# Optimization experiments

Measured on AMD Instinct MI355X. Metric: run time of the kernel, lower is better.

Reference implementation:

```python
"""Two consecutive layers of a hybrid diffusion / flow-matching backbone over latent tokens,
with the context as an un-noised prefix of the same trunk.

Inputs:
  x      (BATCH, SEQ, D_MODEL)      noisy latent tokens, flattened grid: row = t // GRID_W, col = t % GRID_W
  c      (BATCH, D_MODEL)           per-sample conditioning (timestep embedding + pooled condition)
  ctx    (BATCH, CTX_LEN, D_MODEL)  context tokens (no grid, no position)
  c_ctx  (D_MODEL,)                 learned constant modulation vector for context tokens
  + learned parameters, stacked over layers (all layers / even layers / odd layers)
Output:
  (BATCH, SEQ, D_MODEL) latent residual stream after DEPTH layers.

Even layers: windowed GQA with per-head sink (8 heads) || 2-D neighbourhood attention (8 heads),
             one combined input projection, concatenated heads, one output projection.
Odd layers:  multi-head latent attention (low-rank KV, decoupled 2-D rotary key).
Every layer: adaLN-modulated pre-RMSNorm sub-layers with gated residuals, then a squared-ReLU MLP.
Context tokens use the same weights, are modulated by c_ctx and read only context tokens;
latent queries read their latent selection plus all context keys in one softmax.
"""
import jax
import jax.numpy as jnp
from jax import lax

D_MODEL = 1024
BATCH = 2
SEQ = 8192
DEPTH = 2

GRID_W = 64
CTX_LEN = 256
HEAD_DIM = 64
A_HEADS = 8
A_KV_HEADS = 2
A_WINDOW = 128
A_BLOCK = 128
B_HEADS = 8
NA_ROWS = 8
NA_COLS = 16
QA_W = A_HEADS * HEAD_DIM
KVA_W = A_KV_HEADS * HEAD_DIM
QKVB_W = B_HEADS * HEAD_DIM
EVEN_SPLITS = (QA_W, QA_W + KVA_W, QA_W + 2 * KVA_W, QA_W + 2 * KVA_W + QKVB_W, QA_W + 2 * KVA_W + 2 * QKVB_W)
EVEN_IN = QA_W + 2 * KVA_W + 3 * QKVB_W
EVEN_OUT = (A_HEADS + B_HEADS) * HEAD_DIM
C_HEADS = 16
C_Q_RANK = 384
C_KV_RANK = 256
C_NOPE = 64
C_ROPE = 32
C_V = 64
C_IN = C_Q_RANK + C_KV_RANK + C_ROPE
C_OUT = C_HEADS * C_V
Q_BLOCK = 128
D_FF = 4 * D_MODEL
N_EVEN = (DEPTH + 1) // 2
N_ODD = DEPTH // 2
ROPE_THETA = 10000.0
NORM_EPS = 1e-6
NEG_INF = -1e30


def rms_norm(x, g):
    xf = x.astype(jnp.float32)
    y = xf * lax.rsqrt(jnp.mean(xf * xf, axis=-1, keepdims=True) + NORM_EPS)
    return (y * g.astype(jnp.float32)).astype(x.dtype)


def modulate(h, shift, scale):
    return h * (1 + scale) + shift


def adaln(cond, w, b):
    m = jax.nn.silu(cond) @ w + b
    return jnp.split(m[:, None, :], 6, axis=-1)


def rope_1d(x, pos):
    half = x.shape[-1] // 2
    inv = ROPE_THETA ** (-jnp.arange(half, dtype=jnp.float32) / half)
    ang = pos.astype(jnp.float32)[:, None] * inv[None, :]
    cos, sin = jnp.cos(ang)[:, None, :], jnp.sin(ang)[:, None, :]
    x1, x2 = x[..., :half], x[..., half:]
    return jnp.concatenate([x1 * cos - x2 * sin, x1 * sin + x2 * cos], axis=-1).astype(x.dtype)


def rope_2d(x, row, col):
    half = x.shape[-1] // 2
    return jnp.concatenate([rope_1d(x[..., :half], row), rope_1d(x[..., half:], col)], axis=-1)


def squared_relu_mlp(h, w1, w2):
    return jnp.square(jax.nn.relu(h @ w1)) @ w2


def ctx_self_attention(q, k, v, scale, sink=None):
    bsz, n, hq, dq = q.shape
    g = k.shape[2]
    r = hq // g
    qg = q.reshape(bsz, n, g, r, dq)
    s = jnp.einsum('bqgrd,bkgd->bgrqk', qg, k, preferred_element_type=jnp.float32) * scale
    if sink is not None:
        sk = jnp.broadcast_to(sink.astype(jnp.float32).reshape(g, r)[None, :, :, None, None], (bsz, g, r, n, 1))
        s = jnp.concatenate([s, sk], axis=-1)
    p = jax.nn.softmax(s, axis=-1)[..., :n].astype(v.dtype)
    o = jnp.einsum('bgrqk,bkgd->bqgrd', p, v)
    return o.reshape(bsz, n, hq * v.shape[-1])


def window_attention(q, k, v, kc, vc, sink):
    bsz, seq, hq, d = q.shape
    g = k.shape[2]
    r = hq // g
    nb = seq // A_BLOCK
    qb = q.reshape(bsz, nb, A_BLOCK, g, r, d)

    def band(t):
        tb = jnp.pad(t.reshape(bsz, nb, A_BLOCK, g, d), ((0, 0), (1, 1), (0, 0), (0, 0), (0, 0)))
        return jnp.concatenate([tb[:, :-2], tb[:, 1:-1], tb[:, 2:]], axis=2)

    kb, vb = band(k), band(v)
    qpos = jnp.arange(seq).reshape(nb, A_BLOCK)
    kpos = (jnp.arange(nb)[:, None] - 1) * A_BLOCK + jnp.arange(3 * A_BLOCK)[None, :]
    valid = ((kpos[:, None, :] >= 0) & (kpos[:, None, :] < seq)
             & (jnp.abs(qpos[:, :, None] - kpos[:, None, :]) <= A_WINDOW))
    scale = d ** -0.5
    s_loc = jnp.einsum('bnqgrd,bnkgd->bngrqk', qb, kb, preferred_element_type=jnp.float32) * scale
    s_loc = jnp.where(valid[None, :, None, None], s_loc, NEG_INF)
    s_ctx = jnp.einsum('bnqgrd,bcgd->bngrqc', qb, kc, preferred_element_type=jnp.float32) * scale
    s_sink = jnp.broadcast_to(sink.astype(jnp.float32).reshape(g, r)[None, None, :, :, None, None],
                              (bsz, nb, g, r, A_BLOCK, 1))
    p = jax.nn.softmax(jnp.concatenate([s_loc, s_ctx, s_sink], axis=-1), axis=-1).astype(v.dtype)
    nloc = 3 * A_BLOCK
    nctx = kc.shape[1]
    o = (jnp.einsum('bngrqk,bnkgd->bnqgrd', p[..., :nloc], vb)
         + jnp.einsum('bngrqc,bcgd->bnqgrd', p[..., nloc:nloc + nctx], vc))
    return o.reshape(bsz, seq, hq * d)


def neighbourhood_attention(q, k, v, kc, vc, rpb, rows_n):
    bsz, _, h, d = q.shape
    kh = min(NA_ROWS, rows_n)
    r = jnp.arange(rows_n)
    row_idx = jnp.clip(r - kh // 2, 0, rows_n - kh)[:, None] + jnp.arange(kh)[None, :]
    cq = jnp.arange(GRID_W)
    c0 = jnp.clip(cq - NA_COLS // 2, 0, GRID_W - NA_COLS)
    col_ok = (cq[None, :] >= c0[:, None]) & (cq[None, :] < c0[:, None] + NA_COLS)
    dri = row_idx - r[:, None] + NA_ROWS - 1
    dci = jnp.clip(cq[None, :] - cq[:, None], 1 - NA_COLS, NA_COLS - 1) + NA_COLS - 1
    bias = rpb.astype(jnp.float32)[:, dri[:, None, :, None], dci[None, :, None, :]]
    bias = jnp.moveaxis(bias, 0, 1)
    qg = q.reshape(bsz, rows_n, GRID_W, h, d)
    kg = k.reshape(bsz, rows_n, GRID_W, h, d)[:, row_idx]
    vg = v.reshape(bsz, rows_n, GRID_W, h, d)[:, row_idx]
    scale = d ** -0.5
    s_loc = jnp.einsum('brqhd,brikhd->brhqik', qg, kg, preferred_element_type=jnp.float32) * scale + bias[None]
    s_loc = jnp.where(col_ok[:, None, :], s_loc, NEG_INF).reshape(bsz, rows_n, h, GRID_W, kh * GRID_W)
    s_ctx = jnp.einsum('brqhd,bchd->brhqc', qg, kc, preferred_element_type=jnp.float32) * scale
    p = jax.nn.softmax(jnp.concatenate([s_loc, s_ctx], axis=-1), axis=-1).astype(v.dtype)
    nloc = kh * GRID_W
    p_loc = p[..., :nloc].reshape(bsz, rows_n, h, GRID_W, kh, GRID_W)
    o = jnp.einsum('brhqik,brikhd->brqhd', p_loc, vg) + jnp.einsum('brhqc,bchd->brqhd', p[..., nloc:], vc)
    return o.reshape(bsz, rows_n * GRID_W, h * d)


def blockwise_dense_attention(q, k, v, kc, vc, scale):
    bsz, seq, h, dq = q.shape
    nb = seq // Q_BLOCK
    kall = jnp.concatenate([kc, k], axis=1)
    vall = jnp.concatenate([vc, v], axis=1)
    qb = jnp.moveaxis(q.reshape(bsz, nb, Q_BLOCK, h, dq), 1, 0)

    def one_block(qblk):
        s = jnp.einsum('bqhd,bkhd->bhqk', qblk, kall, preferred_element_type=jnp.float32) * scale
        p = jax.nn.softmax(s, axis=-1).astype(vall.dtype)
        return jnp.einsum('bhqk,bkhd->bqhd', p, vall)

    o = lax.map(one_block, qb)
    return jnp.moveaxis(o, 0, 1).reshape(bsz, seq, h * v.shape[-1])


def even_mixer(h_lat, h_ctx, row, col, rows_n, w_in, w_out, a_qn, a_kn, a_sink, b_qn, b_kn, b_rpb, need_ctx_out):
    def heads(hh):
        bsz, n, _ = hh.shape
        qa, ka, va, qb, kb, vb = jnp.split(hh @ w_in, EVEN_SPLITS, axis=-1)
        qa = rms_norm(qa.reshape(bsz, n, A_HEADS, HEAD_DIM), a_qn)
        ka = rms_norm(ka.reshape(bsz, n, A_KV_HEADS, HEAD_DIM), a_kn)
        va = va.reshape(bsz, n, A_KV_HEADS, HEAD_DIM)
        qb = rms_norm(qb.reshape(bsz, n, B_HEADS, HEAD_DIM), b_qn)
        kb = rms_norm(kb.reshape(bsz, n, B_HEADS, HEAD_DIM), b_kn)
        vb = vb.reshape(bsz, n, B_HEADS, HEAD_DIM)
        return qa, ka, va, qb, kb, vb

    qa, ka, va, qb, kb, vb = heads(h_lat)
    qa_c, ka_c, va_c, qb_c, kb_c, vb_c = heads(h_ctx)
    qa = rope_2d(qa, row, col)
    ka = rope_2d(ka, row, col)
    o_a = window_attention(qa, ka, va, ka_c, va_c, a_sink)
    o_b = neighbourhood_attention(qb, kb, vb, kb_c, vb_c, b_rpb, rows_n)
    y_lat = jnp.concatenate([o_a, o_b], axis=-1) @ w_out
    y_ctx = None
    if need_ctx_out:
        scale = HEAD_DIM ** -0.5
        oa_c = ctx_self_attention(qa_c, ka_c, va_c, scale, a_sink)
        ob_c = ctx_self_attention(qb_c, kb_c, vb_c, scale)
        y_ctx = jnp.concatenate([oa_c, ob_c], axis=-1) @ w_out
    return y_lat, y_ctx


def mla_project(hh, w_in, qa_norm, kva_norm, w_uq, w_ukv, qn_nope, qn_rope, kn_nope, kn_rope):
    bsz, n, _ = hh.shape
    cq, ckv, kr = jnp.split(hh @ w_in, (C_Q_RANK, C_Q_RANK + C_KV_RANK), axis=-1)
    q = (rms_norm(cq, qa_norm) @ w_uq).reshape(bsz, n, C_HEADS, C_NOPE + C_ROPE)
    kv = (rms_norm(ckv, kva_norm) @ w_ukv).reshape(bsz, n, C_HEADS, C_NOPE + C_V)
    q_nope = rms_norm(q[..., :C_NOPE], qn_nope)
    q_rope = rms_norm(q[..., C_NOPE:], qn_rope)
    k_nope = rms_norm(kv[..., :C_NOPE], kn_nope)
    v = kv[..., C_NOPE:]
    k_rope = rms_norm(kr[:, :, None, :], kn_rope)
    return q_nope, q_rope, k_nope, k_rope, v


def odd_mixer(h_lat, h_ctx, row, col, w_in, qa_norm, kva_norm, w_uq, w_ukv,
              qn_nope, qn_rope, kn_nope, kn_rope, w_out, need_ctx_out):
    q_nope, q_rope, k_nope, k_rope, v = mla_project(h_lat, w_in, qa_norm, kva_norm, w_uq, w_ukv,
                                                    qn_nope, qn_rope, kn_nope, kn_rope)
    q = jnp.concatenate([q_nope, rope_2d(q_rope, row, col)], axis=-1)
    k_rope = rope_2d(k_rope, row, col)
    k = jnp.concatenate([k_nope, jnp.broadcast_to(k_rope, k_nope.shape[:-1] + (C_ROPE,))], axis=-1)
    qc_nope, qc_rope, kc_nope, kc_rope, vc = mla_project(h_ctx, w_in, qa_norm, kva_norm, w_uq, w_ukv,
                                                         qn_nope, qn_rope, kn_nope, kn_rope)
    kc = jnp.concatenate([kc_nope, jnp.broadcast_to(kc_rope, kc_nope.shape[:-1] + (C_ROPE,))], axis=-1)
    scale = (C_NOPE + C_ROPE) ** -0.5
    y_lat = blockwise_dense_attention(q, k, v, kc, vc, scale) @ w_out
    y_ctx = None
    if need_ctx_out:
        qc = jnp.concatenate([qc_nope, qc_rope], axis=-1)
        y_ctx = ctx_self_attention(qc, kc, vc, scale) @ w_out
    return y_lat, y_ctx


def setup_inputs(seed: int = 0) -> dict:
    key = jax.random.key(seed)
    ks = jax.random.split(key, 32)
    f32 = jnp.float32

    def nrm(k, shape, fan_in):
        return jax.random.normal(k, shape, f32) * fan_in ** -0.5

    def gain(k, shape):
        return 1.0 + 0.05 * jax.random.normal(k, shape, f32)

    return {
        'x': jax.random.normal(ks[0], (BATCH, SEQ, D_MODEL), f32),
        'c': jax.random.normal(ks[1], (BATCH, D_MODEL), f32),
        'ctx': jax.random.normal(ks[2], (BATCH, CTX_LEN, D_MODEL), f32),
        'c_ctx': jax.random.normal(ks[3], (D_MODEL,), f32),
        'ada_w': nrm(ks[4], (DEPTH, D_MODEL, 6 * D_MODEL), D_MODEL),
        'ada_b': 0.02 * jax.random.normal(ks[5], (DEPTH, 6 * D_MODEL), f32),
        'norm_mix': gain(ks[6], (DEPTH, D_MODEL)),
        'norm_mlp': gain(ks[7], (DEPTH, D_MODEL)),
        'mlp_w1': nrm(ks[8], (DEPTH, D_MODEL, D_FF), D_MODEL),
        'mlp_w2': nrm(ks[9], (DEPTH, D_FF, D_MODEL), D_FF),
        'e_w_in': nrm(ks[10], (N_EVEN, D_MODEL, EVEN_IN), D_MODEL),
        'e_w_out': nrm(ks[11], (N_EVEN, EVEN_OUT, D_MODEL), EVEN_OUT),
        'a_q_norm': gain(ks[12], (N_EVEN, HEAD_DIM)),
        'a_k_norm': gain(ks[13], (N_EVEN, HEAD_DIM)),
        'a_sink': jax.random.normal(ks[14], (N_EVEN, A_HEADS), f32),
        'b_q_norm': gain(ks[15], (N_EVEN, HEAD_DIM)),
        'b_k_norm': gain(ks[16], (N_EVEN, HEAD_DIM)),
        'b_rpb': 0.1 * jax.random.normal(ks[17], (N_EVEN, B_HEADS, 2 * NA_ROWS - 1, 2 * NA_COLS - 1), f32),
        'o_w_in': nrm(ks[18], (N_ODD, D_MODEL, C_IN), D_MODEL),
        'o_qa_norm': gain(ks[19], (N_ODD, C_Q_RANK)),
        'o_kva_norm': gain(ks[20], (N_ODD, C_KV_RANK)),
        'o_w_uq': nrm(ks[21], (N_ODD, C_Q_RANK, C_HEADS * (C_NOPE + C_ROPE)), C_Q_RANK),
        'o_w_ukv': nrm(ks[22], (N_ODD, C_KV_RANK, C_HEADS * (C_NOPE + C_V)), C_KV_RANK),
        'o_qn_nope': gain(ks[23], (N_ODD, C_NOPE)),
        'o_qn_rope': gain(ks[24], (N_ODD, C_ROPE)),
        'o_kn_nope': gain(ks[25], (N_ODD, C_NOPE)),
        'o_kn_rope': gain(ks[26], (N_ODD, C_ROPE)),
        'o_w_out': nrm(ks[27], (N_ODD, C_OUT, D_MODEL), C_OUT),
    }


def reference(x, c, ctx, c_ctx, ada_w, ada_b, norm_mix, norm_mlp, mlp_w1, mlp_w2,
              e_w_in, e_w_out, a_q_norm, a_k_norm, a_sink, b_q_norm, b_k_norm, b_rpb,
              o_w_in, o_qa_norm, o_kva_norm, o_w_uq, o_w_ukv,
              o_qn_nope, o_qn_rope, o_kn_nope, o_kn_rope, o_w_out):
    seq = x.shape[1]
    rows_n = seq // GRID_W
    t = jnp.arange(seq, dtype=jnp.int32)
    row, col = t // GRID_W, t % GRID_W
    for i in range(DEPTH):
        last = i == DEPTH - 1
        j = i // 2
        sh1, sc1, g1, sh2, sc2, g2 = adaln(c, ada_w[i], ada_b[i])
        csh1, csc1, cg1, csh2, csc2, cg2 = adaln(c_ctx[None, :], ada_w[i], ada_b[i])
        h_lat = modulate(rms_norm(x, norm_mix[i]), sh1, sc1)
        h_ctx = modulate(rms_norm(ctx, norm_mix[i]), csh1, csc1)
        if i % 2 == 0:
            y_lat, y_ctx = even_mixer(h_lat, h_ctx, row, col, rows_n, e_w_in[j], e_w_out[j],
                                      a_q_norm[j], a_k_norm[j], a_sink[j],
                                      b_q_norm[j], b_k_norm[j], b_rpb[j], not last)
        else:
            y_lat, y_ctx = odd_mixer(h_lat, h_ctx, row, col, o_w_in[j], o_qa_norm[j], o_kva_norm[j],
                                     o_w_uq[j], o_w_ukv[j], o_qn_nope[j], o_qn_rope[j],
                                     o_kn_nope[j], o_kn_rope[j], o_w_out[j], not last)
        x = x + g1 * y_lat
        x = x + g2 * squared_relu_mlp(modulate(rms_norm(x, norm_mlp[i]), sh2, sc2), mlp_w1[i], mlp_w2[i])
        if not last:
            ctx = ctx + cg1 * y_ctx
            ctx = ctx + cg2 * squared_relu_mlp(modulate(rms_norm(ctx, norm_mlp[i]), csh2, csc2),
                                               mlp_w1[i], mlp_w2[i])
    return x
```

## Files before the change

### kernel.hip

```cpp
#include <hip/hip_runtime.h>
#include <cstdio>
#include <cstdint>
namespace pg8 {
#define PG8_LAS __attribute__((address_space(3)))
typedef unsigned short bf16_t;
typedef short bf16x8 __attribute__((ext_vector_type(8)));
typedef float f32x4 __attribute__((ext_vector_type(4)));
typedef unsigned u32x4 __attribute__((ext_vector_type(4)));
typedef unsigned u32x2 __attribute__((ext_vector_type(2)));
constexpr int BM = 256, BK = 64, HALF = 128, HTB = HALF * BK * 2  , STAGE_BYTES = 8 * HTB, NXCD = 8, WGM = 8;

__host__ __device__ __forceinline__ int lds_byte(int r, int c) { const int st = (r >> 4) * 2 + (c >> 5), rr = r & 15, cc = c & 31, ob = rr * 64 + cc * 2; return st * 1024 + (ob ^ (((ob >> 9) & 1) << 5)); }
__host__ __device__ __forceinline__ void stage_rc(int b, int& R, int& C) { const int st = b / 1024, sb = b % 1024, swz = sb ^ (((sb >> 9) & 1) << 5); R = (st >> 1) * 16 + swz / 64; C = (st & 1) * 32 + (swz % 64) / 2; }
__host__ __device__ __forceinline__ int perm32(int rho) { const int n = rho >> 4, i = rho & 15; return 8 * (i >> 2) + 4 * n + (i & 3); }

struct Unit { int pm, pn, kinfo; };
struct Gemm { const bf16_t* A; const bf16_t* Bt; int M, N, K; };

struct StaticOrder {
    int nM, nN, nwg, G, c, ntK;
    int xtiles, xsh;
    __host__ __device__ void init(int M, int N, int K, int G_, int c_, int extra_rows = 0, int S = 1) { nM = M / BM; nN = N / BM; nwg = nM * nN; G = G_; c = c_; ntK = K / BK;
        xtiles = (extra_rows / BM) * nN; xsh = S; }
    __host__ __device__ bool next(int i, Unit& u) const {
        const long L = (long)i * G + c;
        if (L >= nwg) {
            if (xtiles == 0) return false;
            const int nb = (nwg - c + G - 1) / G;
            const int nbc = c < nwg ? nb : 0;
            const long e = (long)(i - nbc) * G + ((c + G - (nwg % G)) % G);
            if (e >= ((long)xtiles << xsh)) return false;
            const int tile = (int)(e >> xsh), ks = (int)e & ((1 << xsh) - 1), xnt = ntK >> xsh;
            u.pm = nM + tile / nN; u.pn = tile % nN; u.kinfo = (ks * xnt) | (xnt << 8) | (1 << 16); return true;
        }
        int wgid = (int)L; { const int q = nwg / NXCD, r = nwg % NXCD, xcd = wgid % NXCD, off = wgid / NXCD; wgid = (xcd < r ? xcd * (q + 1) : r * (q + 1) + (xcd - r) * q) + off; }
        const int nig = WGM * nN, gid = wgid / nig, fm = gid * WGM, gsz = (nM - fm) < WGM ? (nM - fm) : WGM;
        u.pm = fm + ((wgid % nig) % gsz); u.pn = (wgid % nig) / gsz; u.kinfo = ntK << 8; return true;
    }
    __device__ __forceinline__ void a_ready(const Unit&) const {}
    __device__ __forceinline__ void done(const Unit&) const {}
};

__device__ __forceinline__ unsigned cvt_pk_bf16(float lo, float hi) { unsigned r; asm volatile("v_cvt_pk_bf16_f32 %0, %1, %2" : "=v"(r) : "v"(lo), "v"(hi)); return r; }
struct EpiAny {
    static constexpr bool AFTER_DRAIN = false;
    int mode; const float* base; void* out; float* ctxres; const float* gate; int ldc, relu2;
    __device__ __forceinline__ bool perm() const { return mode == 1; }
    __device__ __forceinline__ bool headmode() const { return mode == 3; }
    __device__ __forceinline__ static float xsh(float v, int mask, int lane) { return __builtin_bit_cast(float, __builtin_amdgcn_ds_bpermute((lane ^ mask) << 2, __builtin_bit_cast(int, v))); }
    __device__ __forceinline__ void head_epilogue(const f32x4 (&acc)[2][2][4][2], const Unit& u, int wr, int wc, int fr, int fq) const {
        const int H = 4 * u.pn + wc, kind = relu2, lane = fr + 16 * fq;
        int cls, gsel; float qs = 1.f;
        if (kind == 0) { if (H < 8) { cls = 2; gsel = 0; qs = 0.125f * 1.4426950408889634f; } else if (H < 10) { cls = 2; gsel = 1; } else if (H < 12) { cls = 0; gsel = 0; }
                         else if (H < 20) { cls = 1; gsel = 2; qs = 0.125f * 1.4426950408889634f; } else if (H < 28) { cls = 1; gsel = 3; } else { cls = 0; gsel = 0; } }
        else if (kind == 1) { qs = 0.10206207261596575f * 1.4426950408889634f; if (H < 16) { cls = 1; gsel = 4; } else { cls = 3; gsel = 5; } }
        else { if (H < 16) { cls = 1; gsel = 6; } else { cls = 0; gsel = 0; } }
        const bool lat = u.pm < 64;
        const bool f8 = kind != 0 && H < 16 && base[448] != 0.f;
        bf16_t* O = (bf16_t*)out;
        const int col0 = u.pn * BM + 64 * wc + 8 * fq;
        f32x4 gv[2][2];
#pragma unroll
        for (int bj = 0; bj < 2; ++bj)
#pragma unroll
            for (int n = 0; n < 2; ++n) gv[bj][n] = *(const f32x4*)(base + gsel * 64 + 32 * bj + 8 * fq + 4 * n);
#pragma unroll
        for (int ai = 0; ai < 2; ++ai)
#pragma unroll
            for (int m = 0; m < 4; ++m) {
                const int row = u.pm * BM + ai * HALF + wr * 64 + m * 16 + fr;
                f32x4 v[2][2];
#pragma unroll
                for (int bj = 0; bj < 2; ++bj)
#pragma unroll
                    for (int n = 0; n < 2; ++n) v[bj][n] = acc[ai][bj][m][n];
                if (cls != 0) {
                    float s0 = 0.f, s1 = 0.f;
#pragma unroll
                    for (int n = 0; n < 2; ++n)
#pragma unroll
                        for (int e = 0; e < 4; ++e) { s0 += v[0][n][e] * v[0][n][e]; s1 += v[1][n][e] * v[1][n][e]; }
                    if (cls != 3) { s0 += s1; s0 += xsh(s0, 16, lane); s0 += xsh(s0, 32, lane); s0 = s0 * (1.f / 64.f); s1 = s0; }
                    else { s0 += xsh(s0, 16, lane); s0 += xsh(s0, 32, lane); s1 += xsh(s1, 16, lane); s1 += xsh(s1, 32, lane); s0 *= (1.f / 32.f); s1 *= (1.f / 32.f); }
                    const float r0 = 1.f / sqrtf(s0 + 1e-6f), r1 = 1.f / sqrtf(s1 + 1e-6f);
#pragma unroll
                    for (int n = 0; n < 2; ++n) { v[0][n] = v[0][n] * r0 * gv[0][n]; v[1][n] = v[1][n] * r1 * gv[1][n]; }
                    if (lat && cls == 2) {
                        const int t = row & 8191;
#pragma unroll
                        for (int bj = 0; bj < 2; ++bj) { const int pos = bj == 0 ? (t >> 6) : (t & 63); const float sgn = fq < 2 ? -1.f : 1.f;
#pragma unroll
                            for (int n = 0; n < 2; ++n) { const float* cs = gate + pos * 16 + 8 * (fq & 1) + 4 * n; const f32x4 c = *(const f32x4*)cs, sn = *(const f32x4*)(cs + 2048);
                                f32x4 p;
#pragma unroll
                                for (int e = 0; e < 4; ++e) p[e] = xsh(v[bj][n][e], 32, lane);
                                v[bj][n] = v[bj][n] * c + (p * sgn) * sn; } }
                    }
                    if (lat && cls == 3) {
                        const int t = row & 8191; const int pos = fq < 2 ? (t >> 6) : (t & 63); const float sgn = (fq & 1) ? 1.f : -1.f;
#pragma unroll
                        for (int bj = 0; bj < 2; ++bj)
#pragma unroll
                            for (int n = 0; n < 2; ++n) { const float* cs = gate + 4096 + pos * 8 + 4 * n; const f32x4 c = *(const f32x4*)cs, sn = *(const f32x4*)(cs + 1024);
                                f32x4 p;
#pragma unroll
                                for (int e = 0; e < 4; ++e) p[e] = xsh(v[bj][n][e], 16, lane);
                                v[bj][n] = v[bj][n] * c + (p * sgn) * sn; }
                    }
                    if (qs != 1.f) {
#pragma unroll
                        for (int bj = 0; bj < 2; ++bj)
#pragma unroll
                            for (int n = 0; n < 2; ++n) v[bj][n] = v[bj][n] * qs; }
                }
                if (f8) {
                    unsigned char* rowb = (unsigned char*)O + (size_t)row * ldc * 2 + 64 * H + 8 * fq;
#pragma unroll
                    for (int bj = 0; bj < 2; ++bj) { int w0 = 0, w1 = 0;
                        w0 = __builtin_amdgcn_cvt_pk_fp8_f32(v[bj][0][0], v[bj][0][1], w0, false); w0 = __builtin_amdgcn_cvt_pk_fp8_f32(v[bj][0][2], v[bj][0][3], w0, true);
                        w1 = __builtin_amdgcn_cvt_pk_fp8_f32(v[bj][1][0], v[bj][1][1], w1, false); w1 = __builtin_amdgcn_cvt_pk_fp8_f32(v[bj][1][2], v[bj][1][3], w1, true);
                        *(u32x2*)(rowb + 32 * bj) = (u32x2){(unsigned)w0, (unsigned)w1}; }
                    continue;
                }
                bf16_t* rowp = O + (size_t)row * ldc + col0;
#pragma unroll
                for (int bj = 0; bj < 2; ++bj) { u32x4 w; w.x = cvt_pk_bf16(v[bj][0][0], v[bj][0][1]); w.y = cvt_pk_bf16(v[bj][0][2], v[bj][0][3]); w.z = cvt_pk_bf16(v[bj][1][0], v[bj][1][1]); w.w = cvt_pk_bf16(v[bj][1][2], v[bj][1][3]);
                    *(u32x4*)(rowp + 32 * bj) = w; }
            }
    }
    __device__ __forceinline__ void operator()(const f32x4 (&acc)[2][2][4][2], const Unit& u, int wr, int wc, int fr, int fq) const {
        asm volatile("" : "+v"(fr), "+v"(fq));
        if (mode == 1) {
            bf16_t* O = (bf16_t*)out;
            const int row0 = u.pm * BM + wr * 64 + fr, col0 = u.pn * BM + wc * 32 + 8 * fq;
#pragma unroll
            for (int ai = 0; ai < 2; ++ai)
#pragma unroll
                for (int m = 0; m < 4; ++m) { bf16_t* rowp = O + (size_t)(row0 + ai * HALF + m * 16) * ldc + col0;
#pragma unroll
                    for (int bj = 0; bj < 2; ++bj) { f32x4 v0 = acc[ai][bj][m][0], v1 = acc[ai][bj][m][1];
                        if (relu2) {
#pragma unroll
                            for (int e = 0; e < 4; ++e) { float a = fmaxf(v0[e], 0.f), b = fmaxf(v1[e], 0.f); v0[e] = a * a; v1[e] = b * b; } }
                        u32x4 w; w.x = cvt_pk_bf16(v0[0], v0[1]); w.y = cvt_pk_bf16(v0[2], v0[3]); w.z = cvt_pk_bf16(v1[0], v1[1]); w.w = cvt_pk_bf16(v1[2], v1[3]);
                        *(u32x4*)(rowp + bj * HALF) = w; } }
            return;
        }
        if (mode == 3) { head_epilogue(acc, u, wr, wc, fr, fq); return; }
        const int t0 = u.pm * BM; const bool split = (u.kinfo >> 16) != 0; const int cond = t0 < 8192 ? 0 : (t0 < 16384 ? 1 : 2);
        const int col0 = u.pn * BM + wc * 32 + 4 * fq; const float* g = gate + cond * 6144 + col0;
        f32x4 gv[2][2];
#pragma unroll
        for (int bj = 0; bj < 2; ++bj)
#pragma unroll
            for (int n = 0; n < 2; ++n) gv[bj][n] = *(const f32x4*)(g + bj * HALF + n * 16);
        if (split) {
            const int ks = (u.kinfo & 255) / ((u.kinfo >> 8) & 255);
            float* op = ctxres + (size_t)ks * (512 * 1024) + (size_t)(t0 - 16384) * 1024;
#pragma unroll
            for (int ai = 0; ai < 2; ++ai)
#pragma unroll
                for (int m = 0; m < 4; ++m) { const size_t off = (size_t)(wr * 64 + fr + ai * HALF + m * 16) * 1024 + col0;
#pragma unroll
                    for (int bj = 0; bj < 2; ++bj)
#pragma unroll
                        for (int n = 0; n < 2; ++n) *(f32x4*)(op + off + bj * HALF + n * 16) = gv[bj][n] * acc[ai][bj][m][n]; }
            return;
        }
        const float* bp = base + (size_t)t0 * 1024; float* op = (float*)out + (size_t)t0 * 1024;
#pragma unroll
        for (int ai = 0; ai < 2; ++ai)
#pragma unroll
            for (int m = 0; m < 4; ++m) { const size_t off = (size_t)(wr * 64 + fr + ai * HALF + m * 16) * 1024 + col0;
#pragma unroll
                for (int bj = 0; bj < 2; ++bj)
#pragma unroll
                    for (int n = 0; n < 2; ++n) { const f32x4 b = *(const f32x4*)(bp + off + bj * HALF + n * 16);
                        *(f32x4*)(op + off + bj * HALF + n * 16) = b + gv[bj][n] * acc[ai][bj][m][n]; } }
    }
};

template <class Epi, class Sched, bool ALIGN_EPI = false, bool SP2 = false>
__device__ __forceinline__ void gemm_phase(PG8_LAS unsigned char* lds, const Gemm g, const Sched& S, const Epi& E, const int tid) {
    const int wid = __builtin_amdgcn_readfirstlane(tid >> 6), lane = tid & 63, wr = wid >> 2, wc = wid & 3, fr = lane & 15, fq = lane >> 4;
    const int K = g.K;
    unsigned voffA[2], voffB[2];
#pragma unroll
    for (int i = 0; i < 2; ++i) { int R, C; stage_rc(tid * 16 + i * 8192, R, C); const int Rb = E.headmode() ? (64 * (R >> 5) + perm32(R & 31)) : (E.perm() ? ((R & ~31) + perm32(R & 31)) : R);
        voffA[i] = (unsigned)(R * K + C) * 2u; voffB[i] = (unsigned)(Rb * K + C) * 2u; }
    const size_t kstep = (size_t)(BK * 2);
    const size_t hstep = (size_t)HALF * K * 2;
    const size_t tstep = 2 * hstep;
    const size_t hstepB = E.headmode() ? (size_t)32 * K * 2 : hstep;
    const unsigned ldsw = (unsigned)wid * 1024u;
    const int aoff = lds_byte(wr * 64 + fr, fq * 8), boff = lds_byte(wc * 32 + fr, fq * 8);
#define PG8_SA(b, h) (((b) * 2 + (h)) * HTB)
#define PG8_SB(b, h) ((4 + (b) * 2 + (h)) * HTB)
#define PG8_STAGE(bufoff, gbase, voff) do { _Pragma("unroll") for (int _i = 0; _i < 2; ++_i) \
        __builtin_amdgcn_global_load_lds((const unsigned*)((const char*)(gbase) + (voff)[_i]), (PG8_LAS unsigned*)(lds + (bufoff) + ldsw + _i * 8192), 16, 0, 0); } while (0)
#define PG8_LDA(dst, b, h) do { _Pragma("unroll") for (int m = 0; m < 4; ++m) _Pragma("unroll") for (int k = 0; k < 2; ++k) dst[m][k] = *(const PG8_LAS bf16x8*)(lds + PG8_SA(b, h) + aoff + m * 2048 + k * 1024); } while (0)
#define PG8_LDB(dst, b, h) do { _Pragma("unroll") for (int n = 0; n < 2; ++n) _Pragma("unroll") for (int k = 0; k < 2; ++k) dst[n][k] = *(const PG8_LAS bf16x8*)(lds + PG8_SB(b, h) + boff + n * 2048 + k * 1024); } while (0)
#define PG8_MMA(ai, bj, At, Bt) do { __builtin_amdgcn_s_setprio(1); _Pragma("unroll") for (int m = 0; m < 4; ++m) _Pragma("unroll") for (int n = 0; n < 2; ++n) _Pragma("unroll") for (int k = 0; k < 2; ++k) \
        acc[ai][bj][m][n] = __builtin_amdgcn_mfma_f32_16x16x32_bf16(Bt[n][k], At[m][k], acc[ai][bj][m][n], 0, 0, 0); __builtin_amdgcn_s_setprio(0); } while (0)
#define PG8_WAIT_V(n) asm volatile("s_waitcnt vmcnt(" #n ")" ::: "memory")
#define PG8_WAIT_L(n) asm volatile("s_waitcnt lgkmcnt(" #n ")" ::: "memory")
#define PG8_BAR __builtin_amdgcn_s_barrier()
#define PG8_SCHED __builtin_amdgcn_sched_barrier(0)
    Unit cur, nxt; int ui = 0;
    if (!S.next(0, cur)) return;
    f32x4 acc[2][2][4][2];
#pragma unroll
    for (int a = 0; a < 2; ++a)
#pragma unroll
        for (int b = 0; b < 2; ++b)
#pragma unroll
            for (int m = 0; m < 4; ++m)
#pragma unroll
                for (int n = 0; n < 2; ++n) acc[a][b][m][n] = (f32x4){0.f, 0.f, 0.f, 0.f};
    bf16x8 At[4][2], B0[2][2], B1[2][2];
    const char* cA = (const char*)g.A + (size_t)cur.pm * tstep + (size_t)(cur.kinfo & 255) * (BK * 2); const char* cB = (const char*)g.Bt + (size_t)cur.pn * tstep + (size_t)(cur.kinfo & 255) * (BK * 2);
    S.a_ready(cur);
    if constexpr (SP2) {
        PG8_STAGE(PG8_SB(0, 0), cB, voffB); PG8_STAGE(PG8_SB(0, 1), cB + hstepB, voffB); PG8_STAGE(PG8_SA(0, 0), cA, voffA); PG8_STAGE(PG8_SA(0, 1), cA + hstep, voffA);
        if (wr == 1) PG8_BAR;
        PG8_WAIT_V(2); PG8_BAR;
        PG8_STAGE(PG8_SB(1, 0), cB + kstep, voffB); PG8_STAGE(PG8_SA(1, 0), cA + kstep, voffA); PG8_STAGE(PG8_SB(1, 1), cB + hstepB + kstep, voffB);
        PG8_WAIT_V(6); PG8_BAR;
    } else {
        PG8_STAGE(PG8_SB(0, 0), cB, voffB); PG8_STAGE(PG8_SA(0, 0), cA, voffA); PG8_STAGE(PG8_SB(0, 1), cB + hstepB, voffB); PG8_STAGE(PG8_SA(0, 1), cA + hstep, voffA);
        if (wr == 1) PG8_BAR;
        PG8_WAIT_V(4); PG8_BAR;
        PG8_STAGE(PG8_SB(1, 0), cB + kstep, voffB); PG8_STAGE(PG8_SA(1, 0), cA + kstep, voffA); PG8_STAGE(PG8_SB(1, 1), cB + hstepB + kstep, voffB);
        PG8_WAIT_V(6); PG8_BAR;
    }
    for (;;) {
        const bool has_next = S.next(ui + 1, nxt);
        const char* nA = has_next ? (const char*)g.A + (size_t)nxt.pm * tstep + (size_t)(nxt.kinfo & 255) * (BK * 2) : cA; const char* nB = has_next ? (const char*)g.Bt + (size_t)nxt.pn * tstep + (size_t)(nxt.kinfo & 255) * (BK * 2) : cB;
        const int nt = (cur.kinfo >> 8) & 255;
        for (int t = 0; t < nt; t += 2) {
            const bool last = (t == nt - 2);
            const char* a1 = cA + (size_t)(t + 1) * kstep;
            const char* a2 = last ? nA : cA + (size_t)(t + 2) * kstep; const char* b2 = last ? nB : cB + (size_t)(t + 2) * kstep;
            const char* a3 = a2 + kstep; const char* b3 = b2 + kstep;
            if (last && has_next) S.a_ready(nxt);
            if constexpr (SP2) {
            PG8_LDB(B0, 0, 0); PG8_LDB(B1, 0, 1); PG8_SCHED; PG8_LDA(At, 0, 0); PG8_STAGE(PG8_SA(1, 1), a1 + hstep, voffA);
            PG8_WAIT_V(8); PG8_WAIT_L(0); PG8_BAR; PG8_MMA(0, 0, At, B0); PG8_MMA(0, 1, At, B1); PG8_BAR; PG8_SCHED;
            PG8_LDA(At, 0, 1); PG8_STAGE(PG8_SB(0, 0), b2, voffB); PG8_STAGE(PG8_SB(0, 1), b2 + hstepB, voffB); PG8_STAGE(PG8_SA(0, 0), a2, voffA);
            PG8_WAIT_V(8); PG8_WAIT_L(0); PG8_BAR; PG8_MMA(1, 0, At, B0); PG8_MMA(1, 1, At, B1); PG8_BAR; PG8_SCHED;
            PG8_LDB(B0, 1, 0); PG8_LDB(B1, 1, 1); PG8_SCHED; PG8_LDA(At, 1, 0); PG8_STAGE(PG8_SA(0, 1), a2 + hstep, voffA);
            PG8_WAIT_V(8); PG8_WAIT_L(0); PG8_BAR; PG8_MMA(0, 0, At, B0); PG8_MMA(0, 1, At, B1); PG8_BAR; PG8_SCHED;
            PG8_LDA(At, 1, 1); PG8_STAGE(PG8_SB(1, 0), b3, voffB); PG8_STAGE(PG8_SB(1, 1), b3 + hstepB, voffB); PG8_STAGE(PG8_SA(1, 0), a3, voffA);
            PG8_WAIT_V(8); PG8_WAIT_L(0); PG8_BAR; PG8_MMA(1, 0, At, B0); PG8_MMA(1, 1, At, B1); PG8_BAR; PG8_SCHED;
            } else {
            PG8_LDB(B0, 0, 0); PG8_SCHED; PG8_LDA(At, 0, 0); PG8_STAGE(PG8_SA(1, 1), a1 + hstep, voffA);
            PG8_WAIT_L(8); PG8_BAR; PG8_WAIT_L(0); PG8_MMA(0, 0, At, B0); PG8_BAR; PG8_SCHED;
            PG8_LDB(B1, 0, 1); PG8_STAGE(PG8_SB(0, 0), b2, voffB);
            PG8_BAR; PG8_WAIT_L(0); PG8_MMA(0, 1, At, B1); PG8_BAR;
            PG8_LDA(At, 0, 1); PG8_STAGE(PG8_SA(0, 0), a2, voffA);
            PG8_BAR; PG8_WAIT_L(0); PG8_MMA(1, 0, At, B0); PG8_BAR; PG8_SCHED;
            PG8_STAGE(PG8_SB(0, 1), b2 + hstepB, voffB);
            PG8_WAIT_V(6); PG8_BAR; PG8_MMA(1, 1, At, B1); PG8_BAR;
            PG8_LDB(B0, 1, 0); PG8_SCHED; PG8_LDA(At, 1, 0); PG8_STAGE(PG8_SA(0, 1), a2 + hstep, voffA);
            PG8_WAIT_L(8); PG8_BAR; PG8_WAIT_L(0); PG8_MMA(0, 0, At, B0); PG8_BAR; PG8_SCHED;
            PG8_LDB(B1, 1, 1); PG8_STAGE(PG8_SB(1, 0), b3, voffB);
            PG8_BAR; PG8_WAIT_L(0); PG8_MMA(0, 1, At, B1); PG8_BAR;
            PG8_LDA(At, 1, 1); PG8_STAGE(PG8_SA(1, 0), a3, voffA);
            PG8_BAR; PG8_WAIT_L(0); PG8_MMA(1, 0, At, B0); PG8_BAR; PG8_SCHED;
            PG8_STAGE(PG8_SB(1, 1), b3 + hstepB, voffB);
            PG8_WAIT_V(6); PG8_BAR; PG8_MMA(1, 1, At, B1); PG8_BAR;
            }
        }
        if constexpr (ALIGN_EPI) { if (wr == 0) PG8_BAR; }
        if constexpr (!Epi::AFTER_DRAIN) { E(acc, cur, wr, wc, fr, fq); S.done(cur); }
        if (!has_next) break;
#pragma unroll
        for (int a = 0; a < 2; ++a)
#pragma unroll
            for (int b = 0; b < 2; ++b)
#pragma unroll
                for (int m = 0; m < 4; ++m)
#pragma unroll
                    for (int n = 0; n < 2; ++n) acc[a][b][m][n] = (f32x4){0.f, 0.f, 0.f, 0.f};
        cur = nxt; cA = nA; cB = nB; ++ui;
        if constexpr (ALIGN_EPI) { if (wr == 1) PG8_BAR; }
    }
    PG8_WAIT_V(0);
    if constexpr (!ALIGN_EPI) { if (wr == 0) PG8_BAR; }
    PG8_BAR;
    if constexpr (Epi::AFTER_DRAIN) { E.fused(acc, cur, wr, wc, fr, fq, lds, wid, lane); S.done(cur); }
#undef PG8_SA
#undef PG8_SB
#undef PG8_STAGE
#undef PG8_LDA
#undef PG8_LDB
#undef PG8_MMA
#undef PG8_WAIT_V
#undef PG8_WAIT_L
#undef PG8_BAR
#undef PG8_SCHED
}
}
namespace att {
#define ATT_LAS __attribute__((address_space(3)))
typedef unsigned short bf16;
typedef short bf16x8 __attribute__((ext_vector_type(8)));
typedef short s16x4 __attribute__((ext_vector_type(4)));
typedef float f32x16 __attribute__((ext_vector_type(16)));
typedef unsigned u32x4 __attribute__((ext_vector_type(4)));
typedef ATT_LAS char lchar;
constexpr int KBUF = 12288, VBUF = 16384;
constexpr int L_K = 0, L_V = 2 * KBUF, L_WS = L_V + 2 * VBUF, L_RPB = L_WS + 2048, L_END = L_RPB + 2048;
constexpr float LOG2E = 1.4426950408889634f;
#define ATT_SBAR() __builtin_amdgcn_sched_barrier(0)
__device__ __forceinline__ int crow(int r, int hi) { return (r & 3) + 8 * (r >> 2) + 4 * hi; }
__device__ __forceinline__ unsigned cvtpk(float lo, float hi) { unsigned r; asm volatile("v_cvt_pk_bf16_f32 %0, %1, %2" : "=v"(r) : "v"(lo), "v"(hi)); return r; }
__device__ __forceinline__ int v_st(int k, int c) { const int kk = (k & ~0xC) | ((k & 4) << 1) | ((k & 8) >> 1); return ((kk >> 3) * 4 + (c >> 5)) * 512 + ((kk & 7) * 32 + (c & 31)) * 2; }
__device__ __forceinline__ int v_rd_base(int lane) { return ((lane & 3) << 3) | (((lane >> 2) & 3) << 6) | (((lane >> 4) & 1) << 5) | (((lane >> 5) & 1) << 8); }
constexpr int v_rd_off(int d0, int ks, int half) { return d0 * 512 + ks * 4096 + half * 2048; }
template <int OFF> __device__ __forceinline__ s16x4 tr_read(unsigned vb) {
  s16x4 r; asm volatile("ds_read_b64_tr_b16 %0, %1 offset:%2" : "=&v"(r) : "v"(vb), "i"(OFF) : "memory"); return r;
}
template <int D0> __device__ __forceinline__ void pv_one(f32x16& od, unsigned vb, bf16x8 pa0, bf16x8 pa1, bf16x8 pa2, bf16x8 pa3) {
  const s16x4 l0 = tr_read<v_rd_off(D0, 0, 0)>(vb), h0 = tr_read<v_rd_off(D0, 0, 1)>(vb), l1 = tr_read<v_rd_off(D0, 1, 0)>(vb), h1 = tr_read<v_rd_off(D0, 1, 1)>(vb);
  const s16x4 l2 = tr_read<v_rd_off(D0, 2, 0)>(vb), h2 = tr_read<v_rd_off(D0, 2, 1)>(vb), l3 = tr_read<v_rd_off(D0, 3, 0)>(vb), h3 = tr_read<v_rd_off(D0, 3, 1)>(vb);
  asm volatile("s_waitcnt lgkmcnt(0)" ::: "memory"); ATT_SBAR();
#define ATT_PK(L, H) (bf16x8){L[0], L[1], L[2], L[3], H[0], H[1], H[2], H[3]}
  od = __builtin_amdgcn_mfma_f32_32x32x16_bf16(pa0, ATT_PK(l0, h0), od, 0, 0, 0);
  od = __builtin_amdgcn_mfma_f32_32x32x16_bf16(pa1, ATT_PK(l1, h1), od, 0, 0, 0);
  od = __builtin_amdgcn_mfma_f32_32x32x16_bf16(pa2, ATT_PK(l2, h2), od, 0, 0, 0);
  od = __builtin_amdgcn_mfma_f32_32x32x16_bf16(pa3, ATT_PK(l3, h3), od, 0, 0, 0);
#undef ATT_PK
}

template <int DKC, class U>
__device__ __forceinline__ void unit(const U& u, lchar* lds, int tid) {
  asm volatile("" : "+v"(tid));
  const int lane = tid & 63, r32 = lane & 31, hi = lane >> 5;
  const int wid = __builtin_amdgcn_readfirstlane(tid >> 6);
  lchar* Kl = lds + L_K; lchar* Vl = lds + L_V;
  ATT_LAS float* ws = (ATT_LAS float*)(lds + L_WS) + wid * 64;
  bf16x8 qr[DKC / 2];
#pragma unroll
  for (int d0 = 0; d0 < DKC / 2; ++d0) qr[d0] = *(const bf16x8*)u.qptr(wid, r32, d0, hi);
  const int vrow = tid >> 3, vch = tid & 7, vst = v_st(vrow, vch * 8);
  const int krow0 = tid & 63, kch0 = tid >> 6;
  const bool k2 = (DKC > 8) && (tid < 64 * (DKC - 8));
  const unsigned vb0 = (unsigned)(uintptr_t)Vl + (unsigned)v_rd_base(lane);
  bf16x8 kst0, kst1 = {}, vstr;
  const int NT = u.nt();
#define ATT_SLOAD(t) do { const long R_ = u.krow(t); kst0 = *(const bf16x8*)u.kptr(R_ + krow0, kch0); if (k2) kst1 = *(const bf16x8*)u.kptr(R_ + krow0, 8 + kch0); \
    vstr = *(const bf16x8*)u.vptr(R_ + vrow, vch); } while (0)
#define ATT_SWRITE(b) do { *(ATT_LAS bf16x8*)(Kl + (b) * KBUF + kch0 * 1024 + krow0 * 16) = kst0; if (k2) *(ATT_LAS bf16x8*)(Kl + (b) * KBUF + (8 + kch0) * 1024 + krow0 * 16) = kst1; \
    *(ATT_LAS bf16x8*)(Vl + (b) * VBUF + vst) = vstr; } while (0)
  float m_reg = -1e30f, l_reg = 0.f; f32x16 o[2]; o[0] = f32x16{}; o[1] = f32x16{};
  ATT_SLOAD(0); ATT_SWRITE(0); __syncthreads();
  for (int t = 0; t < NT; ++t) {
    const int buf = t & 1;
    if (t + 1 < NT) ATT_SLOAD(t + 1);
    if (!u.skip(t, wid)) {
      f32x16 p0 = f32x16{}, p1 = f32x16{};
      { const lchar* kb = Kl + buf * KBUF + hi * 1024 + r32 * 16;
#pragma unroll
        for (int d0 = 0; d0 < DKC / 2; ++d0) {
          const bf16x8 b0 = *(const ATT_LAS bf16x8*)(kb + d0 * 2048);
          const bf16x8 b1 = *(const ATT_LAS bf16x8*)(kb + d0 * 2048 + 512);
          p0 = __builtin_amdgcn_mfma_f32_32x32x16_bf16(b0, qr[d0], p0, 0, 0, 0);
          p1 = __builtin_amdgcn_mfma_f32_32x32x16_bf16(b1, qr[d0], p1, 0, 0, 0); } }
      u.mask(p0, p1, t, wid, r32, hi);
      float pmax = p0[0];
#pragma unroll
      for (int r = 1; r < 16; ++r) pmax = fmaxf(pmax, p0[r]);
#pragma unroll
      for (int r = 0; r < 16; ++r) pmax = fmaxf(pmax, p1[r]);
      { auto rr = __builtin_amdgcn_permlane32_swap(__float_as_uint(pmax), __float_as_uint(pmax), false, false);
        pmax = fmaxf(__uint_as_float(rr[0]), __uint_as_float(rr[1])); }
      const float mn = fmaxf(m_reg, pmax);
      const float alpha = __builtin_amdgcn_exp2f(m_reg - mn);
      m_reg = mn;
#pragma unroll
      for (int r = 0; r < 16; ++r) { p0[r] = __builtin_amdgcn_exp2f(p0[r] - mn); p1[r] = __builtin_amdgcn_exp2f(p1[r] - mn); }
      float ps = 0.f;
#pragma unroll
      for (int r = 0; r < 16; ++r) ps += p0[r];
#pragma unroll
      for (int r = 0; r < 16; ++r) ps += p1[r];
      { auto rr = __builtin_amdgcn_permlane32_swap(__float_as_uint(ps), __float_as_uint(ps), false, false);
        ps = __uint_as_float(rr[0]) + __uint_as_float(rr[1]); }
      l_reg = l_reg * alpha + ps;
      if (__any(alpha < 1.f)) {
        if (hi == 0) ws[r32] = alpha;
        asm volatile("s_waitcnt lgkmcnt(0)" ::: "memory");
#pragma unroll
        for (int r = 0; r < 16; ++r) { const float a = ws[crow(r, hi)]; o[0][r] *= a; o[1][r] *= a; }
      }
      bf16x8 pa0, pa1, pa2, pa3;
#define ATT_PK4(P, BASE, OUT) do { unsigned a0 = cvtpk(P[BASE + 0], P[BASE + 1]), a1 = cvtpk(P[BASE + 2], P[BASE + 3]);   \
    unsigned b0 = cvtpk(P[BASE + 4], P[BASE + 5]), b1 = cvtpk(P[BASE + 6], P[BASE + 7]);                              \
    auto r0 = __builtin_amdgcn_permlane32_swap(a0, b0, false, false); auto r1 = __builtin_amdgcn_permlane32_swap(a1, b1, false, false); \
    u32x4 w = {r0[0], r1[0], r0[1], r1[1]}; OUT = __builtin_bit_cast(bf16x8, w); } while (0)
      ATT_PK4(p0, 0, pa0); ATT_PK4(p0, 8, pa1); ATT_PK4(p1, 0, pa2); ATT_PK4(p1, 8, pa3);
#undef ATT_PK4
      const unsigned vb = vb0 + (unsigned)(buf * VBUF);
      pv_one<0>(o[0], vb, pa0, pa1, pa2, pa3); pv_one<1>(o[1], vb, pa0, pa1, pa2, pa3);
    }
    if (t + 1 < NT) ATT_SWRITE(buf ^ 1);
    __syncthreads();
  }
#undef ATT_SLOAD
#undef ATT_SWRITE
  { const float sk = u.sink(wid); l_reg += __builtin_amdgcn_exp2f(sk - m_reg); }
  if (hi == 0) ws[r32] = l_reg;
  asm volatile("s_waitcnt lgkmcnt(0)" ::: "memory");
  float rli[16];
#pragma unroll
  for (int r = 0; r < 16; ++r) rli[r] = __builtin_amdgcn_rcpf(ws[crow(r, hi)]);
#pragma unroll
  for (int r = 0; r < 16; ++r) { bf16* op = u.orow(wid, crow(r, hi));
    op[r32] = (bf16)(cvtpk(o[0][r] * rli[r], 0.f) & 0xffffu); op[32 + r32] = (bf16)(cvtpk(o[1][r] * rli[r], 0.f) & 0xffffu); }
  asm volatile("s_waitcnt lgkmcnt(0)" ::: "memory");
}

constexpr int ROWS_LAT = 16384;
struct UWin {
  const bf16* QKV; bf16* O; const float* sinkp; int b, n, g, hh; int i0, cnt;
  __device__ __forceinline__ void init() { i0 = (n == 0) ? 2 : 0; cnt = (n == 0 || n == 63) ? 4 : 6; }
  __device__ __forceinline__ int nt() const { return 4 + cnt; }
  __device__ __forceinline__ int kpos0(int t) const { return 128 * (n - 1) + 64 * (i0 + t - 4); }
  __device__ __forceinline__ long krow(int t) const { return t < 4 ? (long)(ROWS_LAT + 256 * b + 64 * t) : (long)(8192 * b + kpos0(t)); }
  __device__ __forceinline__ const bf16* kptr(long row, int ch) const { return QKV + row * 2304 + 512 + 64 * g + ch * 8; }
  __device__ __forceinline__ const bf16* vptr(long row, int ch) const { return QKV + row * 2304 + 640 + 64 * g + ch * 8; }
  __device__ __forceinline__ int head(int wid) const { return 4 * g + 2 * hh + (wid >> 2); }
  __device__ __forceinline__ int qpos0(int wid) const { return 128 * n + 32 * (wid & 3); }
  __device__ __forceinline__ const bf16* qptr(int wid, int r32, int d0, int hi) const { return QKV + (long)(8192 * b + qpos0(wid) + r32) * 2304 + 64 * head(wid) + 16 * d0 + 8 * hi; }
  __device__ __forceinline__ bool skip(int t, int wid) const { if (t < 4) return false; const int k0 = kpos0(t), q0 = qpos0(wid); return (k0 + 63 < q0 - 128) || (k0 > q0 + 31 + 128); }
  __device__ __forceinline__ void mask(f32x16& p0, f32x16& p1, int t, int wid, int r32, int hi) const {
    if (t < 4) return;
    const int dq = kpos0(t) - (qpos0(wid) + r32);
#pragma unroll
    for (int r = 0; r < 16; ++r) { const int d = dq + crow(r, hi); if (d > 128 || d < -128) p0[r] = -INFINITY; if (d + 32 > 128 || d + 32 < -128) p1[r] = -INFINITY; }
  }
  __device__ __forceinline__ float sink(int wid) const { return sinkp[head(wid)] * LOG2E; }
  __device__ __forceinline__ bf16* orow(int wid, int row) const { return O + (long)(8192 * b + qpos0(wid) + row) * 1024 + 64 * head(wid); }
};
struct UNa {
  const bf16* QKV; bf16* O; const ATT_LAS float* rpbl; int b, h, R4; int krlo, nloc;
  __device__ __forceinline__ static int clampi(int v, int lo, int hi_) { return v < lo ? lo : (v > hi_ ? hi_ : v); }
  __device__ __forceinline__ void init() { krlo = clampi(4 * R4 - 4, 0, 120); const int krhi = clampi(4 * R4 - 1, 0, 120) + 7; nloc = krhi - krlo + 1; }
  __device__ __forceinline__ int nt() const { return 4 + nloc; }
  __device__ __forceinline__ long krow(int t) const { return t < 4 ? (long)(ROWS_LAT + 256 * b + 64 * t) : (long)(8192 * b + 64 * (krlo + t - 4)); }
  __device__ __forceinline__ const bf16* kptr(long row, int ch) const { return QKV + row * 2304 + 1280 + 64 * h + ch * 8; }
  __device__ __forceinline__ const bf16* vptr(long row, int ch) const { return QKV + row * 2304 + 1792 + 64 * h + ch * 8; }
  __device__ __forceinline__ int qrow(int wid) const { return 4 * R4 + (wid >> 1); }
  __device__ __forceinline__ const bf16* qptr(int wid, int r32, int d0, int hi) const { return QKV + (long)(8192 * b + 64 * qrow(wid) + 32 * (wid & 1) + r32) * 2304 + 768 + 64 * h + 16 * d0 + 8 * hi; }
  __device__ __forceinline__ bool skip(int t, int wid) const { if (t < 4) return false; const int kr = krlo + t - 4, w0 = clampi(qrow(wid) - 4, 0, 120); return kr < w0 || kr > w0 + 7; }
  __device__ __forceinline__ void mask(f32x16& p0, f32x16& p1, int t, int wid, int r32, int hi) const {
    if (t < 4) return;
    const int kr = krlo + t - 4, qc = 32 * (wid & 1) + r32, c0 = clampi(qc - 8, 0, 48);
    const ATT_LAS float* brow = rpbl + (kr - qrow(wid) + 7) * 31 + 15;
#pragma unroll
    for (int r = 0; r < 16; ++r) {
      { const int kc = crow(r, hi); const bool ok = kc >= c0 && kc < c0 + 16; const float bv = brow[clampi(kc - qc, -15, 15)]; p0[r] = ok ? p0[r] + bv : -INFINITY; }
      { const int kc = 32 + crow(r, hi); const bool ok = kc >= c0 && kc < c0 + 16; const float bv = brow[clampi(kc - qc, -15, 15)]; p1[r] = ok ? p1[r] + bv : -INFINITY; } }
  }
  __device__ __forceinline__ float sink(int) const { return -INFINITY; }
  __device__ __forceinline__ bf16* orow(int wid, int row) const { return O + (long)(8192 * b + 64 * qrow(wid) + 32 * (wid & 1) + row) * 1024 + 512 + 64 * h; }
};
struct UCtx {
  const bf16* QKV; bf16* O; const float* sinkp; int b, hx; int qcol, kcol, vcol, ocol;
  __device__ __forceinline__ void init() { if (hx < 8) { qcol = 64 * hx; kcol = 512 + 64 * (hx >> 2); vcol = 640 + 64 * (hx >> 2); ocol = 64 * hx; }
    else { const int h = hx - 8; qcol = 768 + 64 * h; kcol = 1280 + 64 * h; vcol = 1792 + 64 * h; ocol = 512 + 64 * h; } }
  __device__ __forceinline__ int nt() const { return 4; }
  __device__ __forceinline__ long krow(int t) const { return (long)(ROWS_LAT + 256 * b + 64 * t); }
  __device__ __forceinline__ const bf16* kptr(long row, int ch) const { return QKV + row * 2304 + kcol + ch * 8; }
  __device__ __forceinline__ const bf16* vptr(long row, int ch) const { return QKV + row * 2304 + vcol + ch * 8; }
  __device__ __forceinline__ const bf16* qptr(int wid, int r32, int d0, int hi) const { return QKV + (long)(ROWS_LAT + 256 * b + 32 * wid + r32) * 2304 + qcol + 16 * d0 + 8 * hi; }
  __device__ __forceinline__ bool skip(int, int) const { return false; }
  __device__ __forceinline__ void mask(f32x16&, f32x16&, int, int, int, int) const {}
  __device__ __forceinline__ float sink(int) const { return hx < 8 ? sinkp[hx] * LOG2E : -INFINITY; }
  __device__ __forceinline__ bf16* orow(int wid, int row) const { return O + (long)(ROWS_LAT + 256 * b + 32 * wid + row) * 1024 + ocol; }
};
struct UDense {
  const bf16* Q; const bf16* KV; const bf16* KR; bf16* O; int b, h, qb;
  __device__ __forceinline__ int nt() const { return 132; }
  __device__ __forceinline__ long krow(int t) const { return t < 4 ? (long)(ROWS_LAT + 256 * b + 64 * t) : (long)(8192 * b + 64 * (t - 4)); }
  __device__ __forceinline__ const bf16* kptr(long row, int ch) const { return ch < 8 ? KV + row * 2048 + 64 * h + ch * 8 : KR + row * 32 + (ch - 8) * 8; }
  __device__ __forceinline__ const bf16* vptr(long row, int ch) const { return KV + row * 2048 + 1024 + 64 * h + ch * 8; }
  __device__ __forceinline__ const bf16* qptr(int wid, int r32, int d0, int hi) const { const bf16* qp = Q + (long)(8192 * b + 256 * qb + 32 * wid + r32) * 1536;
    return d0 < 4 ? qp + 64 * h + 16 * d0 + 8 * hi : qp + 1024 + 32 * h + 16 * (d0 - 4) + 8 * hi; }
  __device__ __forceinline__ bool skip(int, int) const { return false; }
  __device__ __forceinline__ void mask(f32x16&, f32x16&, int, int, int, int) const {}
  __device__ __forceinline__ float sink(int) const { return -INFINITY; }
  __device__ __forceinline__ bf16* orow(int wid, int row) const { return O + (long)(8192 * b + 256 * qb + 32 * wid + row) * 1024 + 64 * h; }
};
#undef ATT_SBAR
}
namespace attd {
typedef unsigned short bf16;
using bf16x8 = __attribute__((ext_vector_type(8))) short;
using s16x4 = __attribute__((ext_vector_type(4))) short;
using f32x16 = __attribute__((ext_vector_type(16))) float;
using u32x4 = __attribute__((ext_vector_type(4))) unsigned;
using i32x4 = __attribute__((ext_vector_type(4))) int;
using i32x8 = __attribute__((ext_vector_type(8))) int;
constexpr int NW = 8, NT = 132, KSLOT = 8192, VSLOT = 8192;
constexpr int LDS_K = 0, LDS_V = 3 * KSLOT, LDS_WS = LDS_V + 3 * VSLOT, LDS_OST = LDS_WS + NW * 64 * 4, LDS_BYTES = LDS_OST + NW * 4096;
__device__ __forceinline__ int crow(int r, int hi) { return (r & 3) + 8 * (r >> 2) + 4 * hi; }
#define AF_SBAR() __builtin_amdgcn_sched_barrier(0)
__device__ __forceinline__ void glds16(unsigned voff, const void* sbase, unsigned lds_dst) { unsigned keep;
  asm volatile("s_mov_b32 %0, m0\n\ts_mov_b32 m0, %3\n\ts_nop 0\n\tglobal_load_lds_dwordx4 %1, %2\n\ts_mov_b32 m0, %0" : "=&s"(keep) : "v"(voff), "s"(sbase), "s"(lds_dst) : "memory"); }
typedef float f32x2_t __attribute__((ext_vector_type(2))); typedef __bf16 bf16x2_t __attribute__((ext_vector_type(2)));
__device__ __forceinline__ unsigned cvtpk_s(float lo, float hi) { f32x2_t v = {lo, hi}; bf16x2_t b = __builtin_convertvector(v, bf16x2_t); return __builtin_bit_cast(unsigned, b); }
#define AF_WAIT_BAR(N) asm volatile("s_waitcnt vmcnt(" #N ") lgkmcnt(0)\n\ts_barrier" ::: "memory")
typedef __attribute__((address_space(3))) const char* lds_cptr;
typedef short v4i16_t __attribute__((ext_vector_type(4)));
__device__ __forceinline__ bf16x8 ldk(lds_cptr p) { return *(const __attribute__((address_space(3))) bf16x8*)p; }
__device__ __forceinline__ i32x8 ldn(lds_cptr p) { const i32x4 a = *(const __attribute__((address_space(3))) i32x4*)p, b = *(const __attribute__((address_space(3))) i32x4*)(p + 1024); return __builtin_shufflevector(a, b, 0, 1, 2, 3, 4, 5, 6, 7); }
__device__ __forceinline__ s16x4 vtr(lds_cptr p) { return __builtin_bit_cast(s16x4, __builtin_amdgcn_ds_read_tr16_b64_v4i16((__attribute__((address_space(3))) v4i16_t*)p)); }
__device__ __forceinline__ long tile_row(int b, int t) { return t < 4 ? (long)(16384 + 256 * b + 64 * t) : (long)(8192 * b + 64 * (t - 4)); }

__device__ __forceinline__ void dense_unit(int b, int h, int qb, const bf16* Q, const bf16* __restrict__ KV, const bf16* __restrict__ KR, bf16* O, char* shm, const int tid) {
  const int lane = tid & 63, r32 = lane & 31, hi = lane >> 5; const int wid = __builtin_amdgcn_readfirstlane(tid >> 6);
  const unsigned lds0 = (unsigned)(uintptr_t)shm;
  float* wsf = (float*)(shm + LDS_WS) + wid * 64;
  const bool wn = wid < 4; const int rc = wid & 3;
  const unsigned voffK = wn ? (unsigned)(lane * 4096 + 16 * wid) : (unsigned)(lane * 64 + 16 * rc);
  const char* sK = wn ? (const char*)KV + 64 * h : (const char*)KR; const long krow = wn ? 4096 : 64;
  const unsigned voffV = (unsigned)((16 * (wid & 3) + (lane >> 2)) * 2048 + (wid >> 2) * 32 + (lane & 3) * 8) * 2u;
  const char* sV = (const char*)(KV + 1024 + 64 * h);
  const unsigned kdst = lds0 + LDS_K + (wn ? wid * 1024 : 4096 + (2 * (rc & 1) + (rc >> 1)) * 1024), vdst = lds0 + LDS_V + wid * 1024;
#define AF_DMA_K(t, ks) do { const long R_ = tile_row(b, (t)); glds16(voffK, sK + R_ * krow, (unsigned)__builtin_amdgcn_readfirstlane(kdst + (ks))); } while (0)
#define AF_DMA_V(t, vs) do { const long R_ = tile_row(b, (t)); glds16(voffV, sV + R_ * 4096, (unsigned)__builtin_amdgcn_readfirstlane(vdst + (vs))); } while (0)
  const lds_cptr shm3 = (lds_cptr)shm; const lds_cptr kp0 = shm3 + LDS_K + hi * 2048 + r32 * 16;
  const lds_cptr vp0 = shm3 + LDS_V + ((lane >> 4) & 1) * 32 + (lane & 3) * 8 + (4 * hi + ((lane & 15) >> 2)) * 64;
  i32x8 qn; bf16x8 qr0, qr1;
  { const char* qp = (const char*)Q + (long)(8192 * b + 256 * qb + 32 * wid + r32) * 3072;
    const i32x4 a = *reinterpret_cast<const i32x4*>(qp + 64 * h + 32 * hi), c = *reinterpret_cast<const i32x4*>(qp + 64 * h + 32 * hi + 16); qn = __builtin_shufflevector(a, c, 0, 1, 2, 3, 4, 5, 6, 7);
    qr0 = *reinterpret_cast<const bf16x8*>(qp + 2048 + 64 * h + 16 * hi); qr1 = *reinterpret_cast<const bf16x8*>(qp + 2048 + 64 * h + 32 + 16 * hi); }
  AF_DMA_K(0, 0); AF_DMA_V(0, 0); AF_DMA_K(1, KSLOT); AF_DMA_K(2, 2 * KSLOT);
  float l_reg = 0.f; f32x16 o[2]; o[0] = f32x16{}; o[1] = f32x16{};
  f32x16 pA0, pA1, pB0, pB1; i32x8 kn0, kn1; bf16x8 kr0, kr1, kr2, kr3;
  int s_prev = 0, s_cur = 0, s_next = 1;
#define AF_ROT() do { s_prev = s_cur; s_cur = s_next; s_next = (s_next == 2) ? 0 : s_next + 1; } while (0)
#define AF_MF(a, b, c) __builtin_amdgcn_mfma_f32_32x32x16_bf16(a, b, c, 0, 0, 0)
#define AF_MX(a, b, c) __builtin_amdgcn_mfma_scale_f32_32x32x64_f8f6f4(a, b, c, 0, 0, 0, 0x7f7f7f7f, 0, 0x7f7f7f7f)
#define AF_EX(v) __builtin_amdgcn_exp2f(v)
  const f32x16 zero16 = f32x16{};
  AF_WAIT_BAR(3);
  { const i32x8 a0 = ldn(kp0), a1 = ldn(kp0 + 512);
    pA0 = AF_MX(a0, qn, zero16); pA1 = AF_MX(a1, qn, zero16);
    pA0 = AF_MF(ldk(kp0 + 4096), qr0, pA0); pA1 = AF_MF(ldk(kp0 + 4096 + 512), qr0, pA1);
    pA0 = AF_MF(ldk(kp0 + 4096 + 1024), qr1, pA0); pA1 = AF_MF(ldk(kp0 + 4096 + 1024 + 512), qr1, pA1);
#pragma unroll
    for (int r = 0; r < 16; ++r) { pA0[r] = AF_EX(pA0[r]); pA1[r] = AF_EX(pA1[r]); } }
  AF_WAIT_BAR(0);
  AF_DMA_K(3, 0); AF_DMA_V(1, VSLOT);
  AF_ROT();
  { const lds_cptr kq_ = kp0 + s_cur * KSLOT; kn0 = ldn(kq_); kn1 = ldn(kq_ + 512); kr0 = ldk(kq_ + 4096); kr1 = ldk(kq_ + 4096 + 512); kr2 = ldk(kq_ + 4096 + 1024); kr3 = ldk(kq_ + 4096 + 1024 + 512); }
  AF_WAIT_BAR(2);
  s16x4 vlo[8], vhi[8]; u32x4 pw0, pw1, pw2, pw3;
#define AF_PKW(P, B) cvtpk_s(P[B], P[B + 1])
#define AF_PAF(k) __builtin_bit_cast(bf16x8, pw##k)
#define AF_VFR(i) (bf16x8){vlo[i][0], vlo[i][1], vlo[i][2], vlo[i][3], vhi[i][0], vhi[i][1], vhi[i][2], vhi[i][3]}
#define AF_PIN(x) asm volatile("" : "+v"(x))
#define AF_VRD(i) do { vlo[i] = vtr(vp_ + (((i) >> 2) * 4096 + ((i) & 3) * 1024)); vhi[i] = vtr(vp_ + (((i) >> 2) * 4096 + ((i) & 3) * 1024 + 512)); AF_SBAR(); } while (0)
#define AF_GB(MF, X, B) do { MF; X[B] = AF_EX(X[B]); X[B + 1] = AF_EX(X[B + 1]); X[B + 2] = AF_EX(X[B + 2]); X[B + 3] = AF_EX(X[B + 3]); AF_PIN(X); AF_SBAR(); } while (0)
#define AF_KRD(G, j) do { if (G) { const lds_cptr kq_ = kp0 + s_next * KSLOT; \
      if ((j) == 0) kn0 = ldn(kq_); if ((j) == 1) kn1 = ldn(kq_ + 512); \
      if ((j) == 2) { kr0 = ldk(kq_ + 4096); kr1 = ldk(kq_ + 4096 + 512); } if ((j) == 3) { kr2 = ldk(kq_ + 4096 + 1024); kr3 = ldk(kq_ + 4096 + 1024 + 512); } AF_SBAR(); } } while (0)
#define AF_STEP(C0, C1, P0, P1, t, GK, GV, GL) do { AF_SBAR(); \
    const lds_cptr vp_ = vp0 + s_prev * VSLOT; \
    float sacc = (P0[0] + P0[1]); \
    AF_VRD(0); AF_VRD(4); \
    { C0 = AF_MX(kn0, qn, zero16); sacc += P0[2]; sacc += P0[3]; sacc += P0[4]; sacc += P0[5]; sacc += P0[6]; sacc += P0[7]; AF_PIN(sacc); \
      pw0[0] = AF_PKW(P0, 0); pw0[1] = AF_PKW(P0, 2); pw0[2] = AF_PKW(P0, 4); pw0[3] = AF_PKW(P0, 6); AF_PIN(pw0); AF_SBAR(); } \
    AF_VRD(1); AF_VRD(5); \
    { C1 = AF_MX(kn1, qn, zero16); sacc += P0[8]; sacc += P0[9]; sacc += P0[10]; sacc += P0[11]; sacc += P0[12]; sacc += P0[13]; AF_PIN(sacc); \
      pw1[0] = AF_PKW(P0, 8); pw1[1] = AF_PKW(P0, 10); pw1[2] = AF_PKW(P0, 12); pw1[3] = AF_PKW(P0, 14); AF_PIN(pw1); AF_SBAR(); } \
    AF_VRD(2); AF_VRD(6); \
    { C0 = AF_MF(kr0, qr0, C0); sacc += P0[14]; sacc += P0[15]; sacc += P1[0]; sacc += P1[1]; AF_PIN(sacc); pw2[0] = AF_PKW(P1, 0); pw2[1] = AF_PKW(P1, 2); AF_PIN(pw2); AF_SBAR(); } \
    AF_VRD(3); AF_VRD(7); \
    { C1 = AF_MF(kr1, qr0, C1); sacc += P1[2]; sacc += P1[3]; sacc += P1[4]; sacc += P1[5]; AF_PIN(sacc); pw2[2] = AF_PKW(P1, 4); pw2[3] = AF_PKW(P1, 6); AF_PIN(pw2); AF_SBAR(); } \
    { C0 = AF_MF(kr2, qr1, C0); sacc += P1[6]; sacc += P1[7]; sacc += P1[8]; sacc += P1[9]; AF_PIN(sacc); pw3[0] = AF_PKW(P1, 8); pw3[1] = AF_PKW(P1, 10); AF_PIN(pw3); AF_SBAR(); } \
    if (GK) { AF_DMA_K((t) + 3, s_cur * KSLOT); AF_SBAR(); } \
    { C1 = AF_MF(kr3, qr1, C1); sacc += P1[10]; sacc += P1[11]; sacc += P1[12]; sacc += P1[13]; sacc += P1[14]; sacc += P1[15]; AF_PIN(sacc); \
      pw3[2] = AF_PKW(P1, 12); pw3[3] = AF_PKW(P1, 14); AF_PIN(pw3); AF_SBAR(); } \
    if (GV) { AF_DMA_V((t) + 1, s_next * VSLOT); AF_SBAR(); } \
    l_reg += sacc; \
    AF_SBAR(); \
    AF_GB(o[0] = AF_MF(AF_PAF(0), AF_VFR(0), o[0]), C0, 0);  AF_KRD(GL, 0); \
    AF_GB(o[1] = AF_MF(AF_PAF(0), AF_VFR(4), o[1]), C0, 4);  AF_KRD(GL, 1); \
    AF_GB(o[0] = AF_MF(AF_PAF(1), AF_VFR(1), o[0]), C0, 8);  AF_KRD(GL, 2); \
    AF_GB(o[1] = AF_MF(AF_PAF(1), AF_VFR(5), o[1]), C0, 12); AF_KRD(GL, 3); \
    AF_GB(o[0] = AF_MF(AF_PAF(2), AF_VFR(2), o[0]), C1, 0); \
    AF_GB(o[1] = AF_MF(AF_PAF(2), AF_VFR(6), o[1]), C1, 4); \
    AF_GB(o[0] = AF_MF(AF_PAF(3), AF_VFR(3), o[0]), C1, 8); \
    AF_GB(o[1] = AF_MF(AF_PAF(3), AF_VFR(7), o[1]), C1, 12); \
  } while (0)
  int t = 1;
  for (; t + 3 < NT; t += 2) {
    AF_STEP(pB0, pB1, pA0, pA1, t, true, true, true);     AF_WAIT_BAR(2); AF_ROT();
    AF_STEP(pA0, pA1, pB0, pB1, t + 1, true, true, true); AF_WAIT_BAR(2); AF_ROT();
  }
  AF_STEP(pB0, pB1, pA0, pA1, NT - 3, false, true, true);  AF_WAIT_BAR(1); AF_ROT();
  AF_STEP(pA0, pA1, pB0, pB1, NT - 2, false, true, true);  AF_WAIT_BAR(0); AF_ROT();
  AF_STEP(pB0, pB1, pA0, pA1, NT - 1, false, false, false);
  { float sacc = pB0[0] + pB0[1];
#pragma unroll
    for (int r = 2; r < 16; ++r) sacc += pB0[r];
#pragma unroll
    for (int r = 0; r < 16; ++r) sacc += pB1[r];
    l_reg += sacc;
    pw0 = (u32x4){AF_PKW(pB0, 0), AF_PKW(pB0, 2), AF_PKW(pB0, 4), AF_PKW(pB0, 6)}; pw1 = (u32x4){AF_PKW(pB0, 8), AF_PKW(pB0, 10), AF_PKW(pB0, 12), AF_PKW(pB0, 14)};
    pw2 = (u32x4){AF_PKW(pB1, 0), AF_PKW(pB1, 2), AF_PKW(pB1, 4), AF_PKW(pB1, 6)}; pw3 = (u32x4){AF_PKW(pB1, 8), AF_PKW(pB1, 10), AF_PKW(pB1, 12), AF_PKW(pB1, 14)};
    AF_SBAR();
    const lds_cptr vp_ = vp0 + s_cur * VSLOT;
#pragma unroll
    for (int i = 0; i < 8; ++i) { vlo[i] = vtr(vp_ + ((i >> 2) * 4096 + (i & 3) * 1024)); vhi[i] = vtr(vp_ + ((i >> 2) * 4096 + (i & 3) * 1024 + 512)); }
    o[0] = AF_MF(AF_PAF(0), AF_VFR(0), o[0]); o[1] = AF_MF(AF_PAF(0), AF_VFR(4), o[1]);
    o[0] = AF_MF(AF_PAF(1), AF_VFR(1), o[0]); o[1] = AF_MF(AF_PAF(1), AF_VFR(5), o[1]);
    o[0] = AF_MF(AF_PAF(2), AF_VFR(2), o[0]); o[1] = AF_MF(AF_PAF(2), AF_VFR(6), o[1]);
    o[0] = AF_MF(AF_PAF(3), AF_VFR(3), o[0]); o[1] = AF_MF(AF_PAF(3), AF_VFR(7), o[1]); }
  { auto rr = __builtin_amdgcn_permlane32_swap(__float_as_uint(l_reg), __float_as_uint(l_reg), false, false); l_reg = __uint_as_float(rr[0]) + __uint_as_float(rr[1]); }
  if (hi == 0) wsf[32 + r32] = l_reg; asm volatile("s_waitcnt lgkmcnt(0)" ::: "memory");
  float rli[16];
#pragma unroll
  for (int r = 0; r < 16; ++r) rli[r] = __builtin_amdgcn_rcpf(wsf[32 + crow(r, hi)]);
  bf16* Ow = O + (long)(8192 * b + 256 * qb + 32 * wid) * 1024 + 64 * h;
  { bf16* stg = (bf16*)(shm + LDS_OST) + wid * 2048;
#pragma unroll
    for (int r = 0; r < 16; ++r) { const int orow = crow(r, hi);
#pragma unroll
      for (int d0 = 0; d0 < 2; ++d0) stg[orow * 64 + d0 * 32 + r32] = (bf16)(cvtpk_s(o[d0][r] * rli[r], 0.f) & 0xffffu); }
    asm volatile("s_waitcnt lgkmcnt(0)" ::: "memory");
#pragma unroll
    for (int i = 0; i < 4; ++i) { const int row = i * 8 + (lane >> 3), ch = lane & 7; const u32x4 v = *(const u32x4*)(stg + row * 64 + ch * 8); *(u32x4*)(Ow + (long)row * 1024 + ch * 8) = v; } }
  asm volatile("s_waitcnt vmcnt(0) lgkmcnt(0)\n\ts_barrier" ::: "memory");
#undef AF_DMA_K
#undef AF_DMA_V
#undef AF_ROT
#undef AF_PKW
#undef AF_PAF
#undef AF_VFR
#undef AF_PIN
#undef AF_MF
#undef AF_MX
#undef AF_EX
#undef AF_VRD
#undef AF_GB
#undef AF_KRD
#undef AF_STEP
}
#undef AF_SBAR
#undef AF_WAIT_BAR
}
namespace attf {
typedef unsigned short bf16;
using bf16x8 = __attribute__((ext_vector_type(8))) short;
using s16x4 = __attribute__((ext_vector_type(4))) short;
using f32x16 = __attribute__((ext_vector_type(16))) float;
using u32x4 = __attribute__((ext_vector_type(4))) unsigned;
constexpr int NW = 8, KSLOT = 12288, VSLOT = 8192;
constexpr int LDS_K = 0, LDS_V = 3 * KSLOT, LDS_WS = LDS_V + 3 * VSLOT, LDS_OST = LDS_WS + NW * 64 * 4, LDS_RPB = LDS_OST + NW * 4096, LDS_BYTES = LDS_RPB + 2048;
__device__ __forceinline__ int crow(int r, int hi) { return (r & 3) + 8 * (r >> 2) + 4 * hi; }
#define AF_SBAR() __builtin_amdgcn_sched_barrier(0)
__device__ __forceinline__ void glds16(unsigned voff, const void* sbase, unsigned lds_dst) { unsigned keep;
  asm volatile("s_mov_b32 %0, m0\n\ts_mov_b32 m0, %3\n\ts_nop 0\n\tglobal_load_lds_dwordx4 %1, %2\n\ts_mov_b32 m0, %0" : "=&s"(keep) : "v"(voff), "s"(sbase), "s"(lds_dst) : "memory"); }
typedef float f32x2_t __attribute__((ext_vector_type(2))); typedef __bf16 bf16x2_t __attribute__((ext_vector_type(2)));
__device__ __forceinline__ unsigned cvtpk_s(float lo, float hi) { f32x2_t v = {lo, hi}; bf16x2_t b = __builtin_convertvector(v, bf16x2_t); return __builtin_bit_cast(unsigned, b); }
#define AF_WAIT_BAR(N) asm volatile("s_waitcnt vmcnt(" #N ") lgkmcnt(0)\n\ts_barrier" ::: "memory")
typedef __attribute__((address_space(3))) const char* lds_cptr;
typedef short v4i16_t __attribute__((ext_vector_type(4)));
__device__ __forceinline__ void kload2(bf16x8* kf, lds_cptr kp, int j) { kf[2 * j] = *(const __attribute__((address_space(3))) bf16x8*)(kp + j * 2048); kf[2 * j + 1] = *(const __attribute__((address_space(3))) bf16x8*)(kp + j * 2048 + 512); }
__device__ __forceinline__ s16x4 vtr(lds_cptr p) { return __builtin_bit_cast(s16x4, __builtin_amdgcn_ds_read_tr16_b64_v4i16((__attribute__((address_space(3))) v4i16_t*)p)); }

template <int DKC, class U>
__device__ __forceinline__ void fast_unit(const U& u, char* shm, int tid) {
  static_assert(DKC == 8 || DKC == 12, "q/k dim 64 or 96");
  asm volatile("" : "+v"(tid));
  constexpr int ND0 = DKC / 2;
  const int lane = tid & 63, r32 = lane & 31, hi = lane >> 5; const int wid = __builtin_amdgcn_readfirstlane(tid >> 6);
  const unsigned lds0 = (unsigned)(uintptr_t)shm;
  float* wsf = (float*)(shm + LDS_WS) + wid * 64;
  const int NT = u.nt();
  const unsigned voffKA = (unsigned)(lane * u.kpitch + 8 * wid) * 2u;
  const unsigned voffKB = (unsigned)(lane * 32 + 8 * (wid & 3)) * 2u;
  const unsigned voffV = (unsigned)((16 * (wid & 3) + (lane >> 2)) * u.vpitch + (wid >> 2) * 32 + (lane & 3) * 8) * 2u;
  const unsigned kdstA = lds0 + LDS_K + wid * 1024, kdstB = lds0 + LDS_K + (8 + (wid & 3)) * 1024, vdst = lds0 + LDS_V + wid * 1024;
#define AF_DMA_KA(t, ks) do { const long R_ = u.trow(t); glds16(voffKA, (const char*)u.kbase + R_ * (2 * u.kpitch), (unsigned)__builtin_amdgcn_readfirstlane(kdstA + (ks))); } while (0)
#define AF_DMA_KB(t, ks) do { if constexpr (DKC == 12) { const long R_ = u.trow(t); glds16(voffKB, (const char*)u.krbase + R_ * 64, (unsigned)__builtin_amdgcn_readfirstlane(kdstB + (ks))); } } while (0)
#define AF_DMA_K(t, ks) do { AF_DMA_KA(t, ks); AF_DMA_KB(t, ks); } while (0)
#define AF_DMA_V(t, vs) do { const long R_ = u.trow(t); glds16(voffV, (const char*)u.vbase + R_ * (2 * u.vpitch), (unsigned)__builtin_amdgcn_readfirstlane(vdst + (vs))); } while (0)
#define AF_WAITN(NSTEPS_K, NV) do { if constexpr (DKC == 12) { if ((NSTEPS_K) == 2 && (NV) == 1) AF_WAIT_BAR(5); else if ((NSTEPS_K) == 1 && (NV) == 1) AF_WAIT_BAR(3); else if ((NV) == 1) AF_WAIT_BAR(1); else AF_WAIT_BAR(0); } \
    else { if ((NSTEPS_K) == 2 && (NV) == 1) AF_WAIT_BAR(3); else if ((NSTEPS_K) == 1 && (NV) == 1) AF_WAIT_BAR(2); else if ((NV) == 1) AF_WAIT_BAR(1); else AF_WAIT_BAR(0); } } while (0)
  const lds_cptr shm3 = (lds_cptr)shm; const lds_cptr kp0 = shm3 + LDS_K + hi * 1024 + r32 * 16;
  const lds_cptr vp0 = shm3 + LDS_V + ((lane >> 4) & 1) * 32 + (lane & 3) * 8 + (4 * hi + ((lane & 15) >> 2)) * 64;
  bf16x8 qr[ND0];
#pragma unroll
  for (int d0 = 0; d0 < ND0; ++d0) qr[d0] = *reinterpret_cast<const bf16x8*>(u.qptr(wid, r32, d0, hi));
  AF_DMA_K(0, 0); AF_DMA_V(0, 0); AF_DMA_K(1, KSLOT); AF_DMA_K(2, 2 * KSLOT);
  float l_reg = 0.f; f32x16 o[2]; o[0] = f32x16{}; o[1] = f32x16{};
  f32x16 pA0, pA1, pB0, pB1; bf16x8 kf[DKC];
  int s_prev = 0, s_cur = 0, s_next = 1;
#define AF_ROT() do { s_prev = s_cur; s_cur = s_next; s_next = (s_next == 2) ? 0 : s_next + 1; } while (0)
  AF_WAITN(2, 1);
  { const char* kb = shm + LDS_K + hi * 1024 + r32 * 16; pA0 = f32x16{}; pA1 = f32x16{};
#pragma unroll
    for (int d0 = 0; d0 < ND0; ++d0) { const bf16x8 b0 = *reinterpret_cast<const bf16x8*>(kb + d0 * 2048), b1 = *reinterpret_cast<const bf16x8*>(kb + d0 * 2048 + 512);
      pA0 = __builtin_amdgcn_mfma_f32_32x32x16_bf16(b0, qr[d0], pA0, 0, 0, 0); pA1 = __builtin_amdgcn_mfma_f32_32x32x16_bf16(b1, qr[d0], pA1, 0, 0, 0); }
    if constexpr (U::HAS_MASK) u.mask(pA0, pA1, 0, wid, r32, hi);
#pragma unroll
    for (int r = 0; r < 16; ++r) { pA0[r] = __builtin_amdgcn_exp2f(pA0[r]); pA1[r] = __builtin_amdgcn_exp2f(pA1[r]); } }
  AF_WAIT_BAR(0);
  AF_DMA_K(3, 0); AF_DMA_V(1, VSLOT);
  AF_ROT();
#pragma unroll
  for (int j = 0; j < ND0; ++j) kload2(kf, kp0 + s_cur * KSLOT, j);
  AF_WAITN(1, 1);
  s16x4 vlo[8], vhi[8]; u32x4 pw0, pw1, pw2, pw3;
#define AF_PKW(P, B) cvtpk_s(P[B], P[B + 1])
#define AF_PAF(k) __builtin_bit_cast(bf16x8, pw##k)
#define AF_VFR(i) (bf16x8){vlo[i][0], vlo[i][1], vlo[i][2], vlo[i][3], vhi[i][0], vhi[i][1], vhi[i][2], vhi[i][3]}
#define AF_PIN(x) asm volatile("" : "+v"(x))
#define AF_MF(a, b, c) __builtin_amdgcn_mfma_f32_32x32x16_bf16(a, b, c, 0, 0, 0)
#define AF_EX(v) __builtin_amdgcn_exp2f(v)
#define AF_VRD(i) do { vlo[i] = vtr(vp_ + (((i) >> 2) * 4096 + ((i) & 3) * 1024)); vhi[i] = vtr(vp_ + (((i) >> 2) * 4096 + ((i) & 3) * 1024 + 512)); AF_SBAR(); } while (0)
#define AF_GA4(MF, A0, A1, A2, A3, W0, W1, PW) do { MF; sacc += A0; sacc += A1; sacc += A2; sacc += A3; AF_PIN(sacc); W0; W1; AF_PIN(PW); AF_SBAR(); } while (0)
#define AF_GA3(MF, A0, A1, A2, W0, W1, PW) do { MF; sacc += A0; sacc += A1; sacc += A2; AF_PIN(sacc); W0; W1; AF_PIN(PW); AF_SBAR(); } while (0)
#define AF_GA2(MF, A0, A1, W0, PW) do { MF; sacc += A0; sacc += A1; AF_PIN(sacc); W0; AF_PIN(PW); AF_SBAR(); } while (0)
#define AF_GB(MF, X, B) do { MF; X[B] = AF_EX(X[B]); X[B + 1] = AF_EX(X[B + 1]); X[B + 2] = AF_EX(X[B + 2]); X[B + 3] = AF_EX(X[B + 3]); AF_PIN(X); AF_SBAR(); } while (0)
#define AF_KRD(G, j) do { if ((j) < ND0) { if (G) { kload2(kf, kp0 + s_next * KSLOT, (j) < ND0 ? (j) : 0); AF_SBAR(); } } } while (0)
  const f32x16 zero16 = f32x16{};
#define AF_PHASE_A12(C0, C1, P0, P1, t, GK, GV) do { \
    AF_VRD(0); float sacc = (P0[0] + P0[1]); \
    AF_GA3(C0 = AF_MF(kf[0], qr[0], zero16), P0[2], P0[3], P0[4],     pw0[0] = AF_PKW(P0, 0), pw0[1] = AF_PKW(P0, 2), pw0); \
    AF_VRD(4); AF_GA3(C1 = AF_MF(kf[1], qr[0], zero16), P0[5], P0[6], P0[7],     pw0[2] = AF_PKW(P0, 4), pw0[3] = AF_PKW(P0, 6), pw0); \
    AF_VRD(1); AF_GA3(C0 = AF_MF(kf[2], qr[1], C0),     P0[8], P0[9], P0[10],    pw1[0] = AF_PKW(P0, 8), pw1[1] = AF_PKW(P0, 10), pw1); \
    AF_VRD(5); AF_GA3(C1 = AF_MF(kf[3], qr[1], C1),     P0[11], P0[12], P0[13],  pw1[2] = AF_PKW(P0, 12), pw1[3] = AF_PKW(P0, 14), pw1); \
    AF_VRD(2); AF_GA3(C0 = AF_MF(kf[4], qr[2], C0),     P0[14], P0[15], P1[0],   pw2[0] = AF_PKW(P1, 0), pw2[1] = AF_PKW(P1, 2), pw2); \
    AF_VRD(6); AF_GA3(C1 = AF_MF(kf[5], qr[2], C1),     P1[1], P1[2], P1[3],     pw2[2] = AF_PKW(P1, 4), pw2[3] = AF_PKW(P1, 6), pw2); \
    AF_VRD(3); AF_GA2(C0 = AF_MF(kf[6], qr[3], C0),     P1[4], P1[5],            pw3[0] = AF_PKW(P1, 8), pw3); \
    AF_VRD(7); AF_GA2(C1 = AF_MF(kf[7], qr[3], C1),     P1[6], P1[7],            pw3[1] = AF_PKW(P1, 10), pw3); \
    AF_GA2(C0 = AF_MF(kf[8 % DKC], qr[4 % ND0], C0),    P1[8], P1[9],            pw3[2] = AF_PKW(P1, 12), pw3); \
    if (GK) { AF_DMA_KA((t) + 3, s_cur * KSLOT); AF_SBAR(); } \
    AF_GA2(C1 = AF_MF(kf[9 % DKC], qr[4 % ND0], C1),    P1[10], P1[11],          pw3[3] = AF_PKW(P1, 14), pw3); \
    if (GK) { AF_DMA_KB((t) + 3, s_cur * KSLOT); AF_SBAR(); } \
    { C0 = AF_MF(kf[10 % DKC], qr[5 % ND0], C0); sacc += P1[12]; sacc += P1[13]; AF_PIN(sacc); AF_SBAR(); } \
    if (GV) { AF_DMA_V((t) + 1, s_next * VSLOT); AF_SBAR(); } \
    { C1 = AF_MF(kf[11 % DKC], qr[5 % ND0], C1); sacc += P1[14]; sacc += P1[15]; AF_PIN(sacc); AF_SBAR(); } \
    l_reg += sacc; } while (0)
#define AF_PHASE_A8(C0, C1, P0, P1, t, GK, GV) do { \
    AF_VRD(0); float sacc = (P0[0] + P0[1]); \
    AF_GA4(C0 = AF_MF(kf[0], qr[0], zero16), P0[2], P0[3], P0[4], P0[5],       pw0[0] = AF_PKW(P0, 0), pw0[1] = AF_PKW(P0, 2), pw0); \
    AF_VRD(4); AF_GA4(C1 = AF_MF(kf[1], qr[0], zero16), P0[6], P0[7], P0[8], P0[9],       pw0[2] = AF_PKW(P0, 4), pw0[3] = AF_PKW(P0, 6), pw0); \
    AF_VRD(1); AF_GA4(C0 = AF_MF(kf[2], qr[1], C0),     P0[10], P0[11], P0[12], P0[13],   pw1[0] = AF_PKW(P0, 8), pw1[1] = AF_PKW(P0, 10), pw1); \
    AF_VRD(5); AF_GA4(C1 = AF_MF(kf[3], qr[1], C1),     P0[14], P0[15], P1[0], P1[1],     pw1[2] = AF_PKW(P0, 12), pw1[3] = AF_PKW(P0, 14), pw1); \
    AF_VRD(2); AF_GA4(C0 = AF_MF(kf[4], qr[2], C0),     P1[2], P1[3], P1[4], P1[5],       pw2[0] = AF_PKW(P1, 0), pw2[1] = AF_PKW(P1, 2), pw2); \
    AF_VRD(6); AF_GA4(C1 = AF_MF(kf[5], qr[2], C1),     P1[6], P1[7], P1[8], P1[9],       pw2[2] = AF_PKW(P1, 4), pw2[3] = AF_PKW(P1, 6), pw2); \
    AF_VRD(3); AF_GA4(C0 = AF_MF(kf[6], qr[3], C0),     P1[10], P1[11], P1[12], P1[13],   pw3[0] = AF_PKW(P1, 8), pw3[1] = AF_PKW(P1, 10), pw3); \
    AF_VRD(7); AF_GA4(C1 = AF_MF(kf[7], qr[3], C1),     P1[14], P1[15], 0.f, 0.f,         pw3[2] = AF_PKW(P1, 12), pw3[3] = AF_PKW(P1, 14), pw3); \
    l_reg += sacc; \
    if (GK) { AF_DMA_KA((t) + 3, s_cur * KSLOT); } if (GV) { AF_DMA_V((t) + 1, s_next * VSLOT); } } while (0)
#define AF_STEP(C0, C1, P0, P1, t, GK, GV, GL) do { AF_SBAR(); \
    const lds_cptr vp_ = vp0 + s_prev * VSLOT; \
    if constexpr (DKC == 12) AF_PHASE_A12(C0, C1, P0, P1, t, GK, GV); else AF_PHASE_A8(C0, C1, P0, P1, t, GK, GV); \
    if constexpr (U::HAS_MASK) u.mask(C0, C1, (t), wid, r32, hi); \
    AF_SBAR(); \
    AF_GB(o[0] = AF_MF(AF_PAF(0), AF_VFR(0), o[0]), C0, 0);  AF_KRD(GL, 0); \
    AF_GB(o[1] = AF_MF(AF_PAF(0), AF_VFR(4), o[1]), C0, 4);  AF_KRD(GL, 1); \
    AF_GB(o[0] = AF_MF(AF_PAF(1), AF_VFR(1), o[0]), C0, 8);  AF_KRD(GL, 2); \
    AF_GB(o[1] = AF_MF(AF_PAF(1), AF_VFR(5), o[1]), C0, 12); AF_KRD(GL, 3); \
    AF_GB(o[0] = AF_MF(AF_PAF(2), AF_VFR(2), o[0]), C1, 0);  AF_KRD(GL, 4); \
    AF_GB(o[1] = AF_MF(AF_PAF(2), AF_VFR(6), o[1]), C1, 4);  AF_KRD(GL, 5); \
    AF_GB(o[0] = AF_MF(AF_PAF(3), AF_VFR(3), o[0]), C1, 8); \
    AF_GB(o[1] = AF_MF(AF_PAF(3), AF_VFR(7), o[1]), C1, 12); \
  } while (0)
  int t = 1;
  for (; t + 3 < NT; t += 2) {
    AF_STEP(pB0, pB1, pA0, pA1, t, true, true, true);     AF_WAITN(1, 1); AF_ROT();
    AF_STEP(pA0, pA1, pB0, pB1, t + 1, true, true, true); AF_WAITN(1, 1); AF_ROT();
  }
  AF_STEP(pB0, pB1, pA0, pA1, NT - 3, false, true, true);  AF_WAITN(0, 1); AF_ROT();
  AF_STEP(pA0, pA1, pB0, pB1, NT - 2, false, true, true);  AF_WAIT_BAR(0); AF_ROT();
  AF_STEP(pB0, pB1, pA0, pA1, NT - 1, false, false, false);
  { float sacc = pB0[0] + pB0[1];
#pragma unroll
    for (int r = 2; r < 16; ++r) sacc += pB0[r];
#pragma unroll
    for (int r = 0; r < 16; ++r) sacc += pB1[r];
    l_reg += sacc;
    pw0 = (u32x4){AF_PKW(pB0, 0), AF_PKW(pB0, 2), AF_PKW(pB0, 4), AF_PKW(pB0, 6)}; pw1 = (u32x4){AF_PKW(pB0, 8), AF_PKW(pB0, 10), AF_PKW(pB0, 12), AF_PKW(pB0, 14)};
    pw2 = (u32x4){AF_PKW(pB1, 0), AF_PKW(pB1, 2), AF_PKW(pB1, 4), AF_PKW(pB1, 6)}; pw3 = (u32x4){AF_PKW(pB1, 8), AF_PKW(pB1, 10), AF_PKW(pB1, 12), AF_PKW(pB1, 14)};
    AF_SBAR();
    const lds_cptr vp_ = vp0 + s_cur * VSLOT;
#pragma unroll
    for (int i = 0; i < 8; ++i) { vlo[i] = vtr(vp_ + ((i >> 2) * 4096 + (i & 3) * 1024)); vhi[i] = vtr(vp_ + ((i >> 2) * 4096 + (i & 3) * 1024 + 512)); }
    o[0] = AF_MF(AF_PAF(0), AF_VFR(0), o[0]); o[1] = AF_MF(AF_PAF(0), AF_VFR(4), o[1]);
    o[0] = AF_MF(AF_PAF(1), AF_VFR(1), o[0]); o[1] = AF_MF(AF_PAF(1), AF_VFR(5), o[1]);
    o[0] = AF_MF(AF_PAF(2), AF_VFR(2), o[0]); o[1] = AF_MF(AF_PAF(2), AF_VFR(6), o[1]);
    o[0] = AF_MF(AF_PAF(3), AF_VFR(3), o[0]); o[1] = AF_MF(AF_PAF(3), AF_VFR(7), o[1]); }
  { auto rr = __builtin_amdgcn_permlane32_swap(__float_as_uint(l_reg), __float_as_uint(l_reg), false, false); l_reg = __uint_as_float(rr[0]) + __uint_as_float(rr[1]); }
  l_reg += __builtin_amdgcn_exp2f(u.sink(wid));
  if (hi == 0) wsf[32 + r32] = l_reg; asm volatile("s_waitcnt lgkmcnt(0)" ::: "memory");
  float rli[16];
#pragma unroll
  for (int r = 0; r < 16; ++r) rli[r] = __builtin_amdgcn_rcpf(wsf[32 + crow(r, hi)]);
  bf16* Ow = u.orow0(wid);
  { bf16* stg = (bf16*)(shm + LDS_OST) + wid * 2048;
#pragma unroll
    for (int r = 0; r < 16; ++r) { const int orow = crow(r, hi);
#pragma unroll
      for (int d0 = 0; d0 < 2; ++d0) stg[orow * 64 + d0 * 32 + r32] = (bf16)(cvtpk_s(o[d0][r] * rli[r], 0.f) & 0xffffu); }
    asm volatile("s_waitcnt lgkmcnt(0)" ::: "memory");
#pragma unroll
    for (int i = 0; i < 4; ++i) { const int row = i * 8 + (lane >> 3), ch = lane & 7; const u32x4 v = *(const u32x4*)(stg + row * 64 + ch * 8); *(u32x4*)(Ow + (long)row * 1024 + ch * 8) = v; } }
  asm volatile("s_waitcnt vmcnt(0) lgkmcnt(0)\n\ts_barrier" ::: "memory");
#undef AF_DMA_KA
#undef AF_DMA_KB
#undef AF_DMA_K
#undef AF_DMA_V
#undef AF_WAITN
#undef AF_ROT
#undef AF_PKW
#undef AF_PAF
#undef AF_VFR
#undef AF_PIN
#undef AF_MF
#undef AF_EX
#undef AF_VRD
#undef AF_GA4
#undef AF_GA3
#undef AF_GA2
#undef AF_GB
#undef AF_KRD
#undef AF_PHASE_A12
#undef AF_PHASE_A8
#undef AF_STEP
}

constexpr int ROWS_LAT = 16384;
constexpr float LOG2E_ = 1.4426950408889634f;
__device__ __forceinline__ int clampi(int v, int lo, int hi_) { return v < lo ? lo : (v > hi_ ? hi_ : v); }
struct FDense {
  static constexpr bool HAS_MASK = false;
  const bf16* Q; const bf16* kbase; const bf16* vbase; const bf16* krbase; bf16* O; int b, h, qb; static constexpr int kpitch = 2048, vpitch = 2048;
  __device__ __forceinline__ void init(const bf16* Q_, const bf16* KV, const bf16* KR, bf16* O_, int b_, int h_, int qb_) { Q = Q_; kbase = KV + 64 * h_; vbase = KV + 1024 + 64 * h_; krbase = KR; O = O_; b = b_; h = h_; qb = qb_; }
  __device__ __forceinline__ int nt() const { return 132; }
  __device__ __forceinline__ long trow(int t) const { return t < 4 ? (long)(ROWS_LAT + 256 * b + 64 * t) : (long)(8192 * b + 64 * (t - 4)); }
  __device__ __forceinline__ const bf16* qptr(int wid, int r32, int d0, int hi) const { const bf16* qp = Q + (long)(8192 * b + 256 * qb + 32 * wid + r32) * 1536;
    return d0 < 4 ? qp + 64 * h + 16 * d0 + 8 * hi : qp + 1024 + 32 * h + 16 * (d0 - 4) + 8 * hi; }
  __device__ __forceinline__ void mask(f32x16&, f32x16&, int, int, int, int) const {}
  __device__ __forceinline__ float sink(int) const { return -INFINITY; }
  __device__ __forceinline__ bf16* orow0(int wid) const { return O + (long)(8192 * b + 256 * qb + 32 * wid) * 1024 + 64 * h; }
};
struct FWin {
  static constexpr bool HAS_MASK = true; static constexpr int kpitch = 2304, vpitch = 2304;
  const bf16* QKV; const bf16* kbase; const bf16* vbase; const bf16* krbase; bf16* O; const float* sinkp; int b, n, g, hh, i0, cnt;
  __device__ __forceinline__ void init(const bf16* QKV_, bf16* O_, const float* sk, int b_, int n_, int g_, int hh_) { QKV = QKV_; O = O_; sinkp = sk; b = b_; n = n_; g = g_; hh = hh_; krbase = nullptr;
    kbase = QKV_ + 512 + 64 * g_; vbase = QKV_ + 640 + 64 * g_; i0 = (n_ == 0) ? 2 : 0; cnt = (n_ == 0 || n_ == 63) ? 4 : 6; }
  __device__ __forceinline__ int nt() const { return 4 + cnt; }
  __device__ __forceinline__ int kpos0(int t) const { return 128 * (n - 1) + 64 * (i0 + t - 4); }
  __device__ __forceinline__ long trow(int t) const { return t < 4 ? (long)(ROWS_LAT + 256 * b + 64 * t) : (long)(8192 * b + kpos0(t)); }
  __device__ __forceinline__ int head(int wid) const { return 4 * g + 2 * hh + (wid >> 2); }
  __device__ __forceinline__ int qpos0(int wid) const { return 128 * n + 32 * (wid & 3); }
  __device__ __forceinline__ const bf16* qptr(int wid, int r32, int d0, int hi) const { return QKV + (long)(8192 * b + qpos0(wid) + r32) * 2304 + 64 * head(wid) + 16 * d0 + 8 * hi; }
  __device__ __forceinline__ void mask(f32x16& p0, f32x16& p1, int t, int wid, int r32, int hi) const {
    if (t < 4) return;
    const int k0 = kpos0(t), q0 = qpos0(wid);
    if (k0 - (q0 + 31) >= -128 && k0 + 63 - q0 <= 128) return;
    asm volatile("" : "+v"(r32), "+v"(hi));
    const int dq = k0 - (q0 + r32);
#pragma unroll
    for (int r = 0; r < 16; ++r) { const int d = dq + crow(r, hi); if (d > 128 || d < -128) p0[r] = -INFINITY; if (d + 32 > 128 || d + 32 < -128) p1[r] = -INFINITY; }
  }
  __device__ __forceinline__ float sink(int wid) const { return sinkp[head(wid)] * LOG2E_; }
  __device__ __forceinline__ bf16* orow0(int wid) const { return O + (long)(8192 * b + qpos0(wid)) * 1024 + 64 * head(wid); }
};
struct FNa {
  static constexpr bool HAS_MASK = true; static constexpr int kpitch = 2304, vpitch = 2304;
  const bf16* QKV; const bf16* kbase; const bf16* vbase; const bf16* krbase; bf16* O; const float* rpbl; int b, h, R4, krlo, nloc;
  __device__ __forceinline__ void init(const bf16* QKV_, bf16* O_, const float* rpbl_, int b_, int h_, int R4_) { QKV = QKV_; O = O_; rpbl = rpbl_; b = b_; h = h_; R4 = R4_; krbase = nullptr;
    kbase = QKV_ + 1280 + 64 * h_; vbase = QKV_ + 1792 + 64 * h_; krlo = clampi(4 * R4_ - 4, 0, 120); nloc = clampi(4 * R4_ - 1, 0, 120) + 7 - krlo + 1; }
  __device__ __forceinline__ int nt() const { return (4 + nloc + 1) & ~1; }
  __device__ __forceinline__ long trow(int t) const { return (t < 4 || t >= 4 + nloc) ? (long)(ROWS_LAT + 256 * b + 64 * (t & 3)) : (long)(8192 * b + 64 * (krlo + t - 4)); }
  __device__ __forceinline__ int qrow(int wid) const { return 4 * R4 + (wid >> 1); }
  __device__ __forceinline__ const bf16* qptr(int wid, int r32, int d0, int hi) const { return QKV + (long)(8192 * b + 64 * qrow(wid) + 32 * (wid & 1) + r32) * 2304 + 768 + 64 * h + 16 * d0 + 8 * hi; }
  __device__ __forceinline__ void mask(f32x16& p0, f32x16& p1, int t, int wid, int r32, int hi) const {
    if (t < 4) return;
    const int kr = krlo + t - 4, w0 = clampi(qrow(wid) - 4, 0, 120);
    if (t >= 4 + nloc || kr < w0 || kr > w0 + 7) {
#pragma unroll
      for (int r = 0; r < 16; ++r) { p0[r] = -INFINITY; p1[r] = -INFINITY; }
      return; }
    asm volatile("" : "+v"(r32), "+v"(hi));
    const int qc = 32 * (wid & 1) + r32, c0 = clampi(qc - 8, 0, 48);
    const float* brow = rpbl + (kr - qrow(wid) + 7) * 31 + 15;
#pragma unroll
    for (int r = 0; r < 16; ++r) {
      { const int kc = crow(r, hi); const bool ok = kc >= c0 && kc < c0 + 16; const float bv = brow[clampi(kc - qc, -15, 15)]; p0[r] = ok ? p0[r] + bv : -INFINITY; }
      { const int kc = 32 + crow(r, hi); const bool ok = kc >= c0 && kc < c0 + 16; const float bv = brow[clampi(kc - qc, -15, 15)]; p1[r] = ok ? p1[r] + bv : -INFINITY; } }
  }
  __device__ __forceinline__ float sink(int) const { return -INFINITY; }
  __device__ __forceinline__ bf16* orow0(int wid) const { return O + (long)(8192 * b + 64 * qrow(wid) + 32 * (wid & 1)) * 1024 + 512 + 64 * h; }
};
struct FCtx {
  static constexpr bool HAS_MASK = false; static constexpr int kpitch = 2304, vpitch = 2304;
  const bf16* QKV; const bf16* kbase; const bf16* vbase; const bf16* krbase; bf16* O; const float* sinkp; int b, hx, qcol, ocol;
  __device__ __forceinline__ void init(const bf16* QKV_, bf16* O_, const float* sk, int b_, int hx_) { QKV = QKV_; O = O_; sinkp = sk; b = b_; hx = hx_; krbase = nullptr;
    if (hx_ < 8) { qcol = 64 * hx_; kbase = QKV_ + 512 + 64 * (hx_ >> 2); vbase = QKV_ + 640 + 64 * (hx_ >> 2); ocol = 64 * hx_; }
    else { const int h = hx_ - 8; qcol = 768 + 64 * h; kbase = QKV_ + 1280 + 64 * h; vbase = QKV_ + 1792 + 64 * h; ocol = 512 + 64 * h; } }
  __device__ __forceinline__ int nt() const { return 4; }
  __device__ __forceinline__ long trow(int t) const { return (long)(ROWS_LAT + 256 * b + 64 * (t & 3)); }
  __device__ __forceinline__ const bf16* qptr(int wid, int r32, int d0, int hi) const { return QKV + (long)(ROWS_LAT + 256 * b + 32 * wid + r32) * 2304 + qcol + 16 * d0 + 8 * hi; }
  __device__ __forceinline__ void mask(f32x16&, f32x16&, int, int, int, int) const {}
  __device__ __forceinline__ float sink(int) const { return hx < 8 ? sinkp[hx] * LOG2E_ : -INFINITY; }
  __device__ __forceinline__ bf16* orow0(int wid) const { return O + (long)(ROWS_LAT + 256 * b + 32 * wid) * 1024 + ocol; }
};
#undef AF_SBAR
#undef AF_WAIT_BAR
}
constexpr int NWAVES = 8;
#ifndef MK_PER_PHASE
#define MK_PER_PHASE 0
#endif
constexpr int BATCH = 2, SEQ = 8192, DM = 1024, CTXL = 256, FF = 4096;
constexpr int ML = BATCH * SEQ, MC = BATCH * CTXL, MR = ML + MC;
constexpr int NQKV = 2304, NCIN = 768, NUQ = 1536, NUKV = 2048;
constexpr float NORM_EPS = 1e-6f;
constexpr int ADA_KS = 16;
constexpr size_t MiB = 1u << 20;
constexpr size_t WS_CTL = 0, CTL_ZERO_BYTES = 64 * 1024;
constexpr size_t WS_MODP = 1 * MiB;
constexpr size_t WS_MOD = 3 * MiB + 512 * 1024;
constexpr size_t WS_ROPE = 3 * MiB + 768 * 1024;
constexpr size_t WS_HPAR = WS_ROPE + 32 * 1024;
constexpr size_t WS_CTXRES = 4 * MiB;
constexpr size_t WS_WQKV = 6 * MiB, WS_WO0 = WS_WQKV + 4608 * 1024, WS_W1_0 = WS_WO0 + 2 * MiB, WS_W2_0 = WS_W1_0 + 8 * MiB, WS_W1_1 = WS_W2_0 + 8 * MiB, WS_W2_1 = WS_W1_1 + 8 * MiB;
constexpr size_t WS_WIN = WS_W2_1 + 8 * MiB, WS_WUQ = WS_WIN + 1536 * 1024, WS_WUKV = WS_WUQ + 1152 * 1024, WS_WO1 = WS_WUKV + 1 * MiB, WS_WEND = WS_WO1 + 2 * MiB;
constexpr size_t WS_AR = 51 * MiB;
static_assert(WS_WEND <= WS_AR, "weights overlap the arena");
constexpr size_t WS_XN = WS_AR, WS_H = WS_AR + 33 * MiB;
constexpr size_t WS_QKV = WS_AR + 33 * MiB, WS_O0 = WS_AR + 108 * MiB;
constexpr size_t WS_CQKV = WS_AR + 33 * MiB, WS_CQN = WS_AR + 58 * MiB, WS_CKVN = WS_AR + 71 * MiB, WS_KR = WS_AR + 80 * MiB, WS_Q1 = WS_AR + 82 * MiB, WS_KV1 = WS_AR + 130 * MiB, WS_O1 = WS_AR;
constexpr size_t WS_PART5 = WS_AR + 33 * MiB;
constexpr size_t WS_PART8 = WS_AR + 166 * MiB;
constexpr size_t WS_END = 256 * MiB;
static_assert(WS_PART8 + (size_t)16 * 512 * 1024 * 4 <= WS_END && WS_KV1 + (size_t)MR * NUKV * 2 <= WS_END && WS_H + (size_t)MR * FF * 2 <= WS_END, "d_ws map");
constexpr int CW_BAR = 4096;
constexpr int RING_OFF = 0, RING_BYTES = 131072;
constexpr int LDSCTL_OFF = RING_BYTES, MISC_OFF = LDSCTL_OFF + 320;
constexpr int LDS_BYTES = 147456;
static_assert(att::L_END <= RING_BYTES && attf::LDS_BYTES <= RING_BYTES, "attention LDS");

#define GAS __attribute__((address_space(1)))
#define LAS __attribute__((address_space(3)))
typedef unsigned short bf16;
typedef unsigned v4u __attribute__((ext_vector_type(4)));
typedef unsigned v2u __attribute__((ext_vector_type(2)));
typedef float f32x4 __attribute__((ext_vector_type(4)));
typedef GAS unsigned gu32;
#define RLX_AGENT __ATOMIC_RELAXED, __HIP_MEMORY_SCOPE_AGENT
#define LDS_WAIT() asm volatile("s_waitcnt lgkmcnt(0)" ::: "memory")
#define VM_WAIT() asm volatile("s_waitcnt vmcnt(0)" ::: "memory")
__device__ __forceinline__ unsigned f2bf(float f) { unsigned u = __builtin_bit_cast(unsigned, f); return (u + 0x7fffu + ((u >> 16) & 1u)) >> 16; }
__device__ __forceinline__ unsigned pk2(float lo, float hi) { return f2bf(lo) | (f2bf(hi) << 16); }
__device__ __forceinline__ float bf2f(unsigned short h) { return __builtin_bit_cast(float, (unsigned)h << 16); }
__device__ __forceinline__ float bflo(unsigned w) { return __builtin_bit_cast(float, w << 16); }
__device__ __forceinline__ float bfhi(unsigned w) { return __builtin_bit_cast(float, w & 0xffff0000u); }

#define XB_TMO      128
#define XB_XCNT(j)  (256  + 64 * (j))
#define XB_XSUB(j)  (1280 + 64 * (j))
#define XB_XGEN(j)  (2304 + 64 * (j))
#define XB_TOP      3328
#define XB_TOPGEN   3392
#define XCD_BAR_WORDS 3456
#define XB_SPIN_CAP (1u << 18)

__device__ __forceinline__ unsigned xb_ld(unsigned* p)              { return __hip_atomic_load(p, __ATOMIC_RELAXED, __HIP_MEMORY_SCOPE_AGENT); }
__device__ __forceinline__ unsigned xb_add(unsigned* p, unsigned v) { return __hip_atomic_fetch_add(p, v, __ATOMIC_RELAXED, __HIP_MEMORY_SCOPE_AGENT); }
__device__ __forceinline__ unsigned xb_xcc_id() { return (unsigned)__builtin_amdgcn_s_getreg((3 << 11) | 20) & 0xFu; }
#define XB_SPIN(cond, bar) do { unsigned _sp = 0; while (cond) { __builtin_amdgcn_s_sleep(1); \
    if ((++_sp & 255u) == 0u) { if (xb_ld(&(bar)[XB_TMO])) break; if (_sp > XB_SPIN_CAP) { atomicAdd(&(bar)[XB_TMO], 1u); break; } } } } while (0)

struct XcdBarrier {
    unsigned* bar; unsigned x;
    volatile LAS unsigned* st;
};

__device__ __forceinline__ XcdBarrier xcd_barrier_post(unsigned* bar, volatile LAS unsigned* st) {
    XcdBarrier b; b.bar = bar; b.x = xb_xcc_id(); b.st = st;
    if (threadIdx.x == 0) (void)xb_add(&bar[XB_XCNT(b.x)], 1u);
    return b;
}
__device__ __forceinline__ void xcd_barrier_complete(unsigned* bar, unsigned x, unsigned& nloc, unsigned& nx) {
    const unsigned G = gridDim.x * gridDim.y * gridDim.z;
    unsigned sum, cnt, mine, sp = 0u;
    for (;;) {
        sum = 0u; cnt = 0u; mine = 0u;
#pragma unroll
        for (unsigned j = 0; j < 16; ++j) { const unsigned c = xb_ld(&bar[XB_XCNT(j)]); sum += c; cnt += (c > 0u) ? 1u : 0u; mine = (j == x) ? c : mine; }
        if (sum == G) break;
        __builtin_amdgcn_s_sleep(1);
        if ((++sp & 255u) == 0u) { if (xb_ld(&bar[XB_TMO])) break; if (sp > XB_SPIN_CAP) { atomicAdd(&bar[XB_TMO], 1u); break; } }
    }
    nloc = mine > 0u ? mine : 1u; nx = cnt > 0u ? cnt : 1u;
}

__device__ __forceinline__ void xcd_barrier(const XcdBarrier& b) {
    asm volatile("s_waitcnt vmcnt(0)" ::: "memory");
    __syncthreads();
    if (threadIdx.x == 0) {
        unsigned* bar = b.bar;
        __builtin_amdgcn_s_waitcnt(0);
        unsigned nloc = b.st[0], nx = b.st[1];
        if (nloc == 0u) { xcd_barrier_complete(bar, b.x, nloc, nx); b.st[0] = nloc; b.st[1] = nx; }
        const unsigned old = xb_add(&bar[XB_XSUB(b.x)], 1u);
        const unsigned gen = old / nloc;
        if (old + 1u == (gen + 1u) * nloc) {
            __builtin_amdgcn_fence(__ATOMIC_RELEASE, "agent");
            asm volatile("s_waitcnt vmcnt(0)" ::: "memory");
            const unsigned og = xb_add(&bar[XB_TOP], 1u);
            const unsigned tg = og / nx;
            if (og + 1u == (tg + 1u) * nx) xb_add(&bar[XB_TOPGEN], 1u);
            else XB_SPIN(xb_ld(&bar[XB_TOPGEN]) == tg, bar);
            __builtin_amdgcn_fence(__ATOMIC_ACQUIRE, "agent");
            xb_add(&bar[XB_XGEN(b.x)], 1u);
            asm volatile("s_waitcnt vmcnt(0)" ::: "memory");
        } else {
            XB_SPIN(xb_ld(&bar[XB_XGEN(b.x)]) == gen, bar);
            __builtin_amdgcn_fence(__ATOMIC_ACQUIRE, "agent");
            asm volatile("s_waitcnt vmcnt(0)" ::: "memory");
        }
    }
    __syncthreads();
}


template <int K> __device__ __forceinline__ const float* ldarg() {
    auto ka = __builtin_amdgcn_kernarg_segment_ptr();
    const __attribute__((address_space(1))) float* p; asm volatile("s_load_dwordx2 %0, %1, %2\n\ts_waitcnt lgkmcnt(0)" : "=s"(p) : "s"(ka), "i"(K * 8) : "memory"); return (const float*)p;
}
#define ARG(k) (ldarg<k>())
#define ARG_OUT ((float*)ldarg<28>())
#define ARG_WS ((unsigned char*)ldarg<29>())
struct Frame {
    LAS unsigned char* lds;
    volatile LAS unsigned* MISC;
    gu32* ctl;
    int tid, lane, wave;
    int vcu, G, bx;
    float* out; unsigned char* ws;
};
__device__ __forceinline__ float shx(float v, int mask, int lane) { return __builtin_bit_cast(float, __builtin_amdgcn_ds_bpermute((lane ^ mask) << 2, __builtin_bit_cast(int, v))); }
__device__ __forceinline__ float wave_sum(float v, int lane) {
#pragma unroll
    for (int o = 1; o < 64; o <<= 1) v += shx(v, o, lane);
    return v;
}
__device__ __forceinline__ void p0_transpose_item(const float* W, int K, int N, bf16* WT, int pmode, LAS float* scr, int item, int lane) {
    const int nblk = N / 32, kb = item / nblk, nb = item % nblk, k0 = 64 * kb, n0 = 32 * nb;
    int r0 = n0;
    if (pmode == 1) { const int h = n0 / 96, d = n0 % 96; r0 = d < 64 ? h * 64 + d : 1024 + h * 32 + (d - 64); }
    else if (pmode == 2) { const int h = n0 / 128, d = n0 % 128; r0 = d < 64 ? h * 64 + d : 1024 + h * 64 + (d - 64); }
#pragma unroll 8
    for (int i = 0; i < 32; ++i) { const int kk = 2 * i + (lane >> 5); scr[kk * 33 + (lane & 31)] = W[(size_t)(k0 + kk) * N + n0 + (lane & 31)]; }
    LDS_WAIT(); asm volatile("" ::: "memory");
    const int c = lane & 7;
#pragma unroll
    for (int j = 0; j < 4; ++j) { const int n = (lane >> 3) + 8 * j; const LAS float* s = scr + (8 * c) * 33 + n;
        v4u o; o.x = pk2(s[0 * 33], s[1 * 33]); o.y = pk2(s[2 * 33], s[3 * 33]); o.z = pk2(s[4 * 33], s[5 * 33]); o.w = pk2(s[6 * 33], s[7 * 33]);
        *(GAS v4u*)(WT + (size_t)(r0 + n) * K + k0 + 8 * c) = o; }
    LDS_WAIT(); asm volatile("" ::: "memory");
}
__device__ __forceinline__ float silu_f(float v) { return v / (1.f + __expf(-v)); }

__device__ __forceinline__ void p0_prologue(Frame& F) {
    LAS float* scr = (LAS float*)(F.lds + RING_OFF + F.wave * 16384);
    const float* c = ARG(1); const float* cctx = ARG(3);
    if (F.wave >= 5) {
        for (int it = F.vcu * 3 + (F.wave - 5); it < 2 * 24 * ADA_KS; it += F.G * 3) {
            const int l = it / (24 * ADA_KS), rem = it % (24 * ADA_KS), cg = rem / ADA_KS, ks = rem % ADA_KS;
            const float* W = ARG(4) + (size_t)l * DM * 6144 + cg * 256 + 4 * F.lane;
            f32x4 a0 = {0.f, 0.f, 0.f, 0.f}, a1 = a0, a2 = a0;
            const int kbeg = ks * (DM / ADA_KS);
#pragma unroll 8
            for (int k = kbeg; k < kbeg + DM / ADA_KS; ++k) {
                const f32x4 w = *(const GAS f32x4*)(W + (size_t)k * 6144);
                const float s0 = silu_f(c[k]), s1 = silu_f(c[DM + k]), s2 = silu_f(cctx[k]);
                a0 += w * s0; a1 += w * s1; a2 += w * s2;
            }
            float* P = (float*)(F.ws + WS_MODP) + ((size_t)(ks * 2 + l) * 3) * 6144 + cg * 256 + 4 * F.lane;
            *(GAS f32x4*)(P) = a0; *(GAS f32x4*)(P + 6144) = a1; *(GAS f32x4*)(P + 2 * 6144) = a2;
        }
    } else {
        const int gw = F.vcu * 5 + F.wave, NGW = F.G * 5;
        constexpr int I_QKV = 16 * 72, I_O = 16 * 32, I_1 = 16 * 128, I_2 = 64 * 32, I_IN = 16 * 21, I_UQ = 6 * 48, I_UKV = 4 * 64;
        constexpr int NITEMS = I_QKV + I_O + 2 * I_1 + 2 * I_2 + I_IN + I_UQ + I_UKV + I_O;
        for (int it = gw; it < NITEMS; it += NGW) {
            int r = it;
            if (r < I_QKV) { p0_transpose_item(ARG(10), DM, NQKV, (bf16*)(F.ws + WS_WQKV), 0, scr, r, F.lane); continue; } r -= I_QKV;
            if (r < I_O) { p0_transpose_item(ARG(11), DM, DM, (bf16*)(F.ws + WS_WO0), 0, scr, r, F.lane); continue; } r -= I_O;
            if (r < I_1) { p0_transpose_item(ARG(8), DM, FF, (bf16*)(F.ws + WS_W1_0), 0, scr, r, F.lane); continue; } r -= I_1;
            if (r < I_1) { p0_transpose_item(ARG(8) + (size_t)DM * FF, DM, FF, (bf16*)(F.ws + WS_W1_1), 0, scr, r, F.lane); continue; } r -= I_1;
            if (r < I_2) { p0_transpose_item(ARG(9), FF, DM, (bf16*)(F.ws + WS_W2_0), 0, scr, r, F.lane); continue; } r -= I_2;
            if (r < I_2) { p0_transpose_item(ARG(9) + (size_t)DM * FF, FF, DM, (bf16*)(F.ws + WS_W2_1), 0, scr, r, F.lane); continue; } r -= I_2;
            if (r < I_IN) { p0_transpose_item(ARG(18), DM, 672, (bf16*)(F.ws + WS_WIN), 0, scr, r, F.lane); continue; } r -= I_IN;
            if (r < I_UQ) { p0_transpose_item(ARG(21), 384, NUQ, (bf16*)(F.ws + WS_WUQ), 1, scr, r, F.lane); continue; } r -= I_UQ;
            if (r < I_UKV) { p0_transpose_item(ARG(22), 256, NUKV, (bf16*)(F.ws + WS_WUKV), 2, scr, r, F.lane); continue; } r -= I_UKV;
            p0_transpose_item(ARG(27), DM, DM, (bf16*)(F.ws + WS_WO1), 0, scr, r, F.lane);
        }
    }
    if (F.bx == 1 % F.G) {
        float* rt = (float*)(F.ws + WS_ROPE);
        for (int e = F.tid; e < 128 * 16; e += NWAVES * 64) { const int pos = e >> 4, i = e & 15; const float inv = exp2f(-(float)i * (13.287712379549449f / 16.f));
            float x = (float)pos * inv * 0.15915494309189535f; x -= rintf(x); rt[e] = __builtin_amdgcn_cosf(x); rt[2048 + e] = __builtin_amdgcn_sinf(x); }
        for (int e = F.tid; e < 128 * 8; e += NWAVES * 64) { const int pos = e >> 3, i = e & 7; const float inv = exp2f(-(float)i * (13.287712379549449f / 8.f));
            float x = (float)pos * inv * 0.15915494309189535f; x -= rintf(x); rt[4096 + e] = __builtin_amdgcn_cosf(x); rt[5120 + e] = __builtin_amdgcn_sinf(x); }
    }
    if (F.bx == 3 % F.G && F.tid < 64) {
        float* hp = (float*)(F.ws + WS_HPAR); const int i = F.tid;
        hp[i] = ARG(12)[i]; hp[64 + i] = ARG(13)[i]; hp[128 + i] = ARG(15)[i]; hp[192 + i] = ARG(16)[i]; hp[256 + i] = ARG(23)[i]; hp[320 + i] = ARG(24)[i & 31]; hp[384 + i] = ARG(25)[i];
        float a = fabsf(ARG(23)[i]), b_ = fabsf(ARG(25)[i]), c_ = fabsf(ARG(24)[i & 31]), d_ = fabsf(ARG(26)[i & 31]);
#pragma unroll
        for (int o_ = 1; o_ < 64; o_ <<= 1) { a = fmaxf(a, shx(a, o_, i)); b_ = fmaxf(b_, shx(b_, o_, i)); c_ = fmaxf(c_, shx(c_, o_, i)); d_ = fmaxf(d_, shx(d_, o_, i)); }
        const float bound = (64.f * a * b_ + 32.f * c_ * d_) * (0.10206207261596575f * 1.4426950408889634f);
        if (i == 0) hp[448] = (bound < 64.f && a < 200.f && b_ < 40.f) ? 1.f : 0.f;
    }
    if (F.bx == 2 % F.G) {
        GAS v4u* z = (GAS v4u*)((bf16*)(F.ws + WS_WIN) + (size_t)672 * DM);
        unsigned zz = 0u; asm volatile("" : "+v"(zz));
        for (int e = F.tid; e < 96 * DM / 8; e += NWAVES * 64) z[e] = (v4u){zz, zz, zz, zz};
    }
}

__device__ __forceinline__ void norm_phase(Frame& F, const float* src_lat, const float* src_ctx, int nrows, const float* gw_, int layer, int which  , bool from_partials, const float* parts = nullptr, int nparts = 0) {
    LAS float* gl = (LAS float*)(F.lds + RING_OFF); LAS float* scl = gl + 1024; LAS float* shl = scl + 3 * 1024;
    const float* modp = (const float*)(F.ws + WS_MODP); const float* mod = (const float*)(F.ws + WS_MOD); const float* ada_b = ARG(5);
    const int offsh = which * 3072, offsc = which * 3072 + 1024;
    for (int i = F.tid; i < 1024; i += NWAVES * 64) {
        gl[i] = gw_[i];
#pragma unroll
        for (int cnd = 0; cnd < 3; ++cnd) {
            float sh, sc;
            if (from_partials) { sh = ada_b[layer * 6144 + offsh + i]; sc = ada_b[layer * 6144 + offsc + i];
                float ph[ADA_KS], pc[ADA_KS];
#pragma unroll
                for (int ks = 0; ks < ADA_KS; ++ks) { const float* p = modp + ((size_t)(ks * 2 + layer) * 3 + cnd) * 6144; ph[ks] = p[offsh + i]; pc[ks] = p[offsc + i]; }
#pragma unroll
                for (int ks = 0; ks < ADA_KS; ++ks) { sh += ph[ks]; sc += pc[ks]; } }
            else { sh = mod[(layer * 3 + cnd) * 6144 + offsh + i]; sc = mod[(layer * 3 + cnd) * 6144 + offsc + i]; }
            scl[cnd * 1024 + i] = 1.f + sc; shl[cnd * 1024 + i] = sh;
        }
    }
    if (from_partials) {
        float* modw = (float*)(F.ws + WS_MOD);
        for (int e = F.vcu * (NWAVES * 64) + F.tid; e < 2 * 3 * 6144; e += F.G * NWAVES * 64) {
            const int l = e / (3 * 6144), rem = e % (3 * 6144), cnd = rem / 6144, col = rem % 6144;
            float v = ada_b[l * 6144 + col];
            float pv[ADA_KS];
#pragma unroll
            for (int ks = 0; ks < ADA_KS; ++ks) pv[ks] = modp[((size_t)(ks * 2 + l) * 3 + cnd) * 6144 + col];
#pragma unroll
            for (int ks = 0; ks < ADA_KS; ++ks) v += pv[ks];
            modw[e] = v;
        }
    }
    __syncthreads();
    bf16* XN = (bf16*)(F.ws + WS_XN);
    const int gw = F.vcu * NWAVES + F.wave, NGW = F.G * NWAVES;
    for (int m = gw; m < nrows; m += NGW) {
        const float* xrow = m < ML ? src_lat + (size_t)m * DM : src_ctx + (size_t)(m - ML) * DM;
        const int cnd = m < SEQ ? 0 : (m < ML ? 1 : 2);
        const GAS f32x4* xr = (const GAS f32x4*)xrow + F.lane;
        f32x4 v[4]; float s = 0.f;
#pragma unroll
        for (int j = 0; j < 4; ++j) v[j] = xr[64 * j];
        if (nparts > 0 && m >= ML) {
            for (int p = 0; p < nparts; p += 4) {
                const GAS f32x4* pr = (const GAS f32x4*)(parts + (size_t)p * (512 * 1024) + (size_t)(m - ML) * DM) + F.lane;
                f32x4 w[4][4];
#pragma unroll
                for (int q = 0; q < 4; ++q)
#pragma unroll
                    for (int j = 0; j < 4; ++j) w[q][j] = pr[(size_t)q * (512 * 1024 / 4) + 64 * j];
#pragma unroll
                for (int j = 0; j < 4; ++j) v[j] += (w[0][j] + w[1][j]) + (w[2][j] + w[3][j]); }
            GAS f32x4* cr = (GAS f32x4*)((float*)(F.ws + WS_CTXRES) + (size_t)(m - ML) * DM) + F.lane;
#pragma unroll
            for (int j = 0; j < 4; ++j) cr[64 * j] = v[j];
        }
#pragma unroll
        for (int j = 0; j < 4; ++j) s += (v[j].x * v[j].x + v[j].y * v[j].y) + (v[j].z * v[j].z + v[j].w * v[j].w);
        const float rstd = 1.f / sqrtf(wave_sum(s, F.lane) * (1.f / DM) + NORM_EPS);
        if (from_partials && m >= ML) { GAS f32x4* cr = (GAS f32x4*)((float*)(F.ws + WS_CTXRES) + (size_t)(m - ML) * DM) + F.lane;
#pragma unroll
            for (int j = 0; j < 4; ++j) cr[64 * j] = v[j]; }
        GAS v2u* o8 = (GAS v2u*)(XN + (size_t)m * DM) + F.lane;
#pragma unroll
        for (int j = 0; j < 4; ++j) { const int col = 4 * F.lane + 256 * j;
            const f32x4 g = *(const LAS f32x4*)(gl + col), sc = *(const LAS f32x4*)(scl + cnd * 1024 + col), sh = *(const LAS f32x4*)(shl + cnd * 1024 + col);
            const f32x4 y = (v[j] * rstd) * g * sc + sh;
            v2u w; w.x = pk2(y.x, y.y); w.y = pk2(y.z, y.w); o8[64 * j] = w; }
    }
    __syncthreads();
}

__device__ __forceinline__ void unpack8(const v4u w, float (&x)[8]) { x[0] = bflo(w.x); x[1] = bfhi(w.x); x[2] = bflo(w.y); x[3] = bfhi(w.y); x[4] = bflo(w.z); x[5] = bfhi(w.z); x[6] = bflo(w.w); x[7] = bfhi(w.w); }
__device__ __forceinline__ v4u pack8(const float (&x)[8]) { v4u w; w.x = pk2(x[0], x[1]); w.y = pk2(x[2], x[3]); w.z = pk2(x[4], x[5]); w.w = pk2(x[6], x[7]); return w; }

__device__ __forceinline__ void qknorm_phase(Frame& F) {
    bf16* QKV = (bf16*)(F.ws + WS_QKV);
    const float* rt = (const float*)(F.ws + WS_ROPE);
    const float* nw[4] = {ARG(12), ARG(13), ARG(15), ARG(16)};
    const float qscale = 0.125f * att::LOG2E;
    const int gw = F.vcu * NWAVES + F.wave, NGW = F.G * NWAVES;
    const int lane = F.lane, grp = lane >> 3, l8 = lane & 7;
    for (int m = gw; m < MR; m += NGW) {
        const bool lat = m < ML; const int t = m & (SEQ - 1); const int prow = t >> 6, pcol = t & 63;
        GAS v4u* rowp = (GAS v4u*)(QKV + (size_t)m * NQKV);
#pragma unroll
        for (int pass = 0; pass < 4; ++pass) {
            int type;
            if (pass == 0) type = 1; else if (pass == 1) type = grp < 2 ? 2 : (grp < 4 ? 0 : 3); else if (pass == 2) type = grp < 4 ? 3 : 4; else type = grp < 4 ? 4 : 0;
            const v4u w = rowp[pass * 64 + lane];
            float x[8]; unpack8(w, x);
            float ss = 0.f;
#pragma unroll
            for (int j = 0; j < 8; ++j) ss += x[j] * x[j];
            ss += shx(ss, 1, F.lane); ss += shx(ss, 2, F.lane); ss += shx(ss, 4, F.lane);
            const float rstd = 1.f / sqrtf(ss * (1.f / 64.f) + NORM_EPS);
            const float* g = type == 1 ? nw[0] : (type == 2 ? nw[1] : (type == 3 ? nw[2] : nw[3]));
            const f32x4 g0 = *(const GAS f32x4*)(g + l8 * 8), g1 = *(const GAS f32x4*)(g + l8 * 8 + 4);
            x[0] *= rstd * g0.x; x[1] *= rstd * g0.y; x[2] *= rstd * g0.z; x[3] *= rstd * g0.w; x[4] *= rstd * g1.x; x[5] *= rstd * g1.y; x[6] *= rstd * g1.z; x[7] *= rstd * g1.w;
            float px[8];
#pragma unroll
            for (int j = 0; j < 8; ++j) px[j] = shx(x[j], 2, F.lane);
            if (lat && (type == 1 || type == 2)) {
                const int pos = (l8 & 4) ? pcol : prow; const float* cs = rt + pos * 16 + (l8 & 1) * 8;
                const f32x4 c0 = *(const GAS f32x4*)(cs), c1 = *(const GAS f32x4*)(cs + 4), s0 = *(const GAS f32x4*)(cs + 2048), s1 = *(const GAS f32x4*)(cs + 2052);
                const float cc[8] = {c0.x, c0.y, c0.z, c0.w, c1.x, c1.y, c1.z, c1.w}, sn[8] = {s0.x, s0.y, s0.z, s0.w, s1.x, s1.y, s1.z, s1.w};
                const float sgn = (l8 & 2) ? 1.f : -1.f;
#pragma unroll
                for (int j = 0; j < 8; ++j) x[j] = x[j] * cc[j] + sgn * px[j] * sn[j];
            }
            if (type == 1 || type == 3) {
#pragma unroll
                for (int j = 0; j < 8; ++j) x[j] *= qscale;
            }
            if (type != 0) rowp[pass * 64 + lane] = pack8(x);
        }
    }
}

__device__ __forceinline__ void cnorm_phase(Frame& F) {
    const bf16* CQKV = (const bf16*)(F.ws + WS_CQKV); bf16* CQN = (bf16*)(F.ws + WS_CQN); bf16* CKVN = (bf16*)(F.ws + WS_CKVN); bf16* KR = (bf16*)(F.ws + WS_KR);
    const float* rt = (const float*)(F.ws + WS_ROPE) + 4096;
    const float* gq = ARG(19); const float* gkv = ARG(20); const float* gkr = ARG(26);
    const int gw = F.vcu * NWAVES + F.wave, NGW = F.G * NWAVES; const int lane = F.lane;
    for (int m = gw; m < MR; m += NGW) {
        const bool lat = m < ML; const int t = m & (SEQ - 1); const int prow = t >> 6, pcol = t & 63;
        const GAS v4u* rowp = (const GAS v4u*)(CQKV + (size_t)m * NCIN);
        const v4u w0 = rowp[lane]; v4u w1 = {0u, 0u, 0u, 0u}; if (lane < 32) w1 = rowp[64 + lane];
        float x0[8], x1[8]; unpack8(w0, x0); unpack8(w1, x1);
        float s0 = 0.f, s1 = 0.f;
#pragma unroll
        for (int j = 0; j < 8; ++j) { s0 += x0[j] * x0[j]; s1 += x1[j] * x1[j]; }
        const float ssq = wave_sum(lane < 48 ? s0 : 0.f, F.lane);
        const float sskv = wave_sum((lane >= 48 ? s0 : 0.f) + (lane < 16 ? s1 : 0.f), F.lane);
        const float sskr = wave_sum((lane >= 16 && lane < 20) ? s1 : 0.f, F.lane);
        const float rq = 1.f / sqrtf(ssq * (1.f / 384.f) + NORM_EPS), rkv = 1.f / sqrtf(sskv * (1.f / 256.f) + NORM_EPS), rkr = 1.f / sqrtf(sskr * (1.f / 32.f) + NORM_EPS);
        { const float* g = lane < 48 ? gq + lane * 8 : gkv + (lane - 48) * 8; const float r = lane < 48 ? rq : rkv;
          const f32x4 g0 = *(const GAS f32x4*)(g), g1 = *(const GAS f32x4*)(g + 4);
          float y[8] = {x0[0] * r * g0.x, x0[1] * r * g0.y, x0[2] * r * g0.z, x0[3] * r * g0.w, x0[4] * r * g1.x, x0[5] * r * g1.y, x0[6] * r * g1.z, x0[7] * r * g1.w};
          if (lane < 48) *(GAS v4u*)(CQN + (size_t)m * 384 + lane * 8) = pack8(y); else *(GAS v4u*)(CKVN + (size_t)m * 256 + (lane - 48) * 8) = pack8(y); }
        { const int li = lane < 16 ? lane : (lane < 20 ? lane - 16 : 0);
          const float* g = lane < 16 ? gkv + 128 + li * 8 : gkr + li * 8; const float r = lane < 16 ? rkv : rkr;
          const f32x4 g0 = *(const GAS f32x4*)(g), g1 = *(const GAS f32x4*)(g + 4);
          float y[8] = {x1[0] * r * g0.x, x1[1] * r * g0.y, x1[2] * r * g0.z, x1[3] * r * g0.w, x1[4] * r * g1.x, x1[5] * r * g1.y, x1[6] * r * g1.z, x1[7] * r * g1.w};
          float py[8];
#pragma unroll
          for (int j = 0; j < 8; ++j) py[j] = shx(y[j], 1, F.lane);
          if (lat && lane >= 16 && lane < 20) {
              const int pos = (lane & 2) ? pcol : prow; const float* cs = rt + pos * 8;
              const f32x4 c0 = *(const GAS f32x4*)(cs), c1 = *(const GAS f32x4*)(cs + 4), sa = *(const GAS f32x4*)(cs + 1024), sb = *(const GAS f32x4*)(cs + 1028);
              const float cc[8] = {c0.x, c0.y, c0.z, c0.w, c1.x, c1.y, c1.z, c1.w}, sn[8] = {sa.x, sa.y, sa.z, sa.w, sb.x, sb.y, sb.z, sb.w};
              const float sgn = (lane & 1) ? 1.f : -1.f;
#pragma unroll
              for (int j = 0; j < 8; ++j) y[j] = y[j] * cc[j] + sgn * py[j] * sn[j];
          }
          if (lane < 16) *(GAS v4u*)(CKVN + (size_t)m * 256 + 128 + lane * 8) = pack8(y);
          else if (lane < 20) *(GAS v4u*)(KR + (size_t)m * 32 + (lane - 16) * 8) = pack8(y); }
    }
}

__device__ __forceinline__ void hnorm_phase(Frame& F) {
    bf16* Q = (bf16*)(F.ws + WS_Q1); bf16* KV = (bf16*)(F.ws + WS_KV1);
    const float* rt = (const float*)(F.ws + WS_ROPE) + 4096;
    const float* gqn = ARG(23); const float* gqr = ARG(24); const float* gkn = ARG(25);
    const float qscale = 0.10206207261596575f * att::LOG2E;
    const int gw = F.vcu * NWAVES + F.wave, NGW = F.G * NWAVES; const int lane = F.lane, l8 = lane & 7, l4 = lane & 3;
    for (int m = gw; m < MR; m += NGW) {
        const bool lat = m < ML; const int t = m & (SEQ - 1); const int prow = t >> 6, pcol = t & 63;
        { GAS v4u* rowp = (GAS v4u*)(KV + (size_t)m * NUKV);
          const f32x4 g0 = *(const GAS f32x4*)(gkn + l8 * 8), g1 = *(const GAS f32x4*)(gkn + l8 * 8 + 4);
#pragma unroll
          for (int pass = 0; pass < 2; ++pass) {
              float x[8]; unpack8(rowp[pass * 64 + lane], x); float ss = 0.f;
#pragma unroll
              for (int j = 0; j < 8; ++j) ss += x[j] * x[j];
              ss += shx(ss, 1, F.lane); ss += shx(ss, 2, F.lane); ss += shx(ss, 4, F.lane);
              const float r = 1.f / sqrtf(ss * (1.f / 64.f) + NORM_EPS);
              x[0] *= r * g0.x; x[1] *= r * g0.y; x[2] *= r * g0.z; x[3] *= r * g0.w; x[4] *= r * g1.x; x[5] *= r * g1.y; x[6] *= r * g1.z; x[7] *= r * g1.w;
              rowp[pass * 64 + lane] = pack8(x); } }
        if (lat) {
            GAS v4u* rowp = (GAS v4u*)(Q + (size_t)m * NUQ);
            { const f32x4 g0 = *(const GAS f32x4*)(gqn + l8 * 8), g1 = *(const GAS f32x4*)(gqn + l8 * 8 + 4);
#pragma unroll
              for (int pass = 0; pass < 2; ++pass) {
                  float x[8]; unpack8(rowp[pass * 64 + lane], x); float ss = 0.f;
#pragma unroll
                  for (int j = 0; j < 8; ++j) ss += x[j] * x[j];
                  ss += shx(ss, 1, F.lane); ss += shx(ss, 2, F.lane); ss += shx(ss, 4, F.lane);
                  const float r = qscale / sqrtf(ss * (1.f / 64.f) + NORM_EPS);
                  x[0] *= r * g0.x; x[1] *= r * g0.y; x[2] *= r * g0.z; x[3] *= r * g0.w; x[4] *= r * g1.x; x[5] *= r * g1.y; x[6] *= r * g1.z; x[7] *= r * g1.w;
                  rowp[pass * 64 + lane] = pack8(x); } }
            {
              const f32x4 g0 = *(const GAS f32x4*)(gqr + l4 * 8), g1 = *(const GAS f32x4*)(gqr + l4 * 8 + 4);
              float x[8]; unpack8(rowp[128 + lane], x); float ss = 0.f;
#pragma unroll
              for (int j = 0; j < 8; ++j) ss += x[j] * x[j];
              ss += shx(ss, 1, F.lane); ss += shx(ss, 2, F.lane);
              const float r = 1.f / sqrtf(ss * (1.f / 32.f) + NORM_EPS);
              x[0] *= r * g0.x; x[1] *= r * g0.y; x[2] *= r * g0.z; x[3] *= r * g0.w; x[4] *= r * g1.x; x[5] *= r * g1.y; x[6] *= r * g1.z; x[7] *= r * g1.w;
              float px[8];
#pragma unroll
              for (int j = 0; j < 8; ++j) px[j] = shx(x[j], 1, F.lane);
              const int pos = (l4 & 2) ? pcol : prow; const float* cs = rt + pos * 8;
              const f32x4 c0 = *(const GAS f32x4*)(cs), c1 = *(const GAS f32x4*)(cs + 4), sa = *(const GAS f32x4*)(cs + 1024), sb = *(const GAS f32x4*)(cs + 1028);
              const float cc[8] = {c0.x, c0.y, c0.z, c0.w, c1.x, c1.y, c1.z, c1.w}, sn[8] = {sa.x, sa.y, sa.z, sa.w, sb.x, sb.y, sb.z, sb.w};
              const float sgn = (l4 & 1) ? 1.f : -1.f;
#pragma unroll
              for (int j = 0; j < 8; ++j) x[j] = (x[j] * cc[j] + sgn * px[j] * sn[j]) * qscale;
              rowp[128 + lane] = pack8(x); }
        }
    }
}

__device__ __forceinline__ void attn0_phase(Frame& F) {
    att::lchar* lds = (att::lchar*)(F.lds + RING_OFF);
    const att::bf16* QKV = (const att::bf16*)(F.ws + WS_QKV); att::bf16* O = (att::bf16*)(F.ws + WS_O0);
    bool fast;
    { float a = fabsf(ARG(12)[F.lane]), b_ = fabsf(ARG(13)[F.lane]), c_ = fabsf(ARG(15)[F.lane]), d_ = fabsf(ARG(16)[F.lane]), e_ = 0.f, f_ = fabsf(ARG(14)[F.lane & 7]);
      for (int i = F.lane; i < 8 * 465; i += 64) e_ = fmaxf(e_, fabsf(ARG(17)[i]));
#pragma unroll
      for (int o_ = 1; o_ < 64; o_ <<= 1) { a = fmaxf(a, shx(a, o_, F.lane)); b_ = fmaxf(b_, shx(b_, o_, F.lane)); c_ = fmaxf(c_, shx(c_, o_, F.lane)); d_ = fmaxf(d_, shx(d_, o_, F.lane)); e_ = fmaxf(e_, shx(e_, o_, F.lane)); f_ = fmaxf(f_, shx(f_, o_, F.lane)); }
      const float bound = fmaxf(fmaxf(8.f * a * b_, 8.f * c_ * d_ + e_), f_) * att::LOG2E;
      fast = __builtin_amdgcn_readfirstlane(bound < 64.f ? 1 : 0) != 0; }
    char* shm = (char*)(F.lds + RING_OFF);
    for (int ui = F.vcu; ui < 1056; ui += F.G) {
        if (ui < 512) {
            const int b = ui >> 8, h = (ui >> 5) & 7, R4 = ui & 31;
            const float* rpb = ARG(17) + h * 465;
            if (fast) {
                float* rl = (float*)(shm + attf::LDS_RPB);
                for (int i = F.tid; i < 465; i += NWAVES * 64) rl[i] = rpb[i] * att::LOG2E;
                __syncthreads();
                attf::FNa fu; fu.init((const attf::bf16*)QKV, (attf::bf16*)O, rl, b, h, R4);
                attf::fast_unit<8, attf::FNa>(fu, shm, F.tid);
            } else {
                att::UNa u; u.QKV = QKV; u.O = O; u.rpbl = (const LAS float*)(lds + att::L_RPB); u.b = b; u.h = h; u.R4 = R4; u.init();
                for (int i = F.tid; i < 465; i += NWAVES * 64) ((LAS float*)(lds + att::L_RPB))[i] = rpb[i] * att::LOG2E;
                att::unit<8, att::UNa>(u, lds, F.tid);
            }
        } else if (ui < 1024) {
            const int v = ui - 512;
            if (fast) { attf::FWin fu; fu.init((const attf::bf16*)QKV, (attf::bf16*)O, ARG(14), v >> 8, (v >> 2) & 63, (v >> 1) & 1, v & 1); attf::fast_unit<8, attf::FWin>(fu, shm, F.tid); }
            else { att::UWin u; u.QKV = QKV; u.O = O; u.sinkp = ARG(14); u.b = v >> 8; u.n = (v >> 2) & 63; u.g = (v >> 1) & 1; u.hh = v & 1; u.init(); att::unit<8, att::UWin>(u, lds, F.tid); }
        } else {
            const int v = ui - 1024;
            if (fast) { attf::FCtx fu; fu.init((const attf::bf16*)QKV, (attf::bf16*)O, ARG(14), v >> 4, v & 15); attf::fast_unit<8, attf::FCtx>(fu, shm, F.tid); }
            else { att::UCtx u; u.QKV = QKV; u.O = O; u.sinkp = ARG(14); u.b = v >> 4; u.hx = v & 15; u.init(); att::unit<8, att::UCtx>(u, lds, F.tid); }
        }
    }
}
__device__ __forceinline__ void attn1_phase(Frame& F) {
    att::lchar* lds = (att::lchar*)(F.lds + RING_OFF);
    const bool fast = __builtin_amdgcn_readfirstlane(__builtin_bit_cast(int, ((const float*)(F.ws + WS_HPAR))[448])) != 0;
    const bool g256 = F.G == 256; const int x = F.vcu >> 5, j = F.vcu & 31;
    const int nit = g256 ? 4 : (F.vcu < 1024 ? (1024 - F.vcu + F.G - 1) / F.G : 0);
    for (int i = 0; i < nit; ++i) {
        const int ui = g256 ? ((x * 4 + i) * 32 + j) : F.vcu + i * F.G;
        if (fast) attd::dense_unit(ui >> 9, (ui >> 5) & 15, ui & 31, (const attd::bf16*)(F.ws + WS_Q1), (const attd::bf16*)(F.ws + WS_KV1), (const attd::bf16*)(F.ws + WS_KR), (attd::bf16*)(F.ws + WS_O1), (char*)(F.lds + RING_OFF), F.tid);
        else {
        att::UDense u; u.Q = (const att::bf16*)(F.ws + WS_Q1); u.KV = (const att::bf16*)(F.ws + WS_KV1); u.KR = (const att::bf16*)(F.ws + WS_KR); u.O = (att::bf16*)(F.ws + WS_O1);
        u.b = ui >> 9; u.h = (ui >> 5) & 15; u.qb = ui & 31;
        att::unit<12, att::UDense>(u, lds, F.tid); }
    }
}

#ifndef PHASE_MASK
#define PHASE_MASK 0xFFFFFu
#endif
#ifndef PHASE_REP
#define PHASE_REP 0u
#endif
struct Args { const float* in[28]; float* out; unsigned char* ws; int ph_lo, ph_hi; };
constexpr int N_PHASES = 19;
__global__ void __launch_bounds__(NWAVES * 64, 2) fwd_kernel(Args args) {
    extern __shared__ __attribute__((aligned(16))) unsigned char lds[];
    for (int u = threadIdx.x; u < (LDS_BYTES - LDSCTL_OFF) / 4; u += NWAVES * 64) ((LAS unsigned*)((LAS unsigned char*)lds + LDSCTL_OFF))[u] = 0u;
    __syncthreads();
    if (!MK_PER_PHASE) (void)xcd_barrier_post((unsigned*)((gu32*)(ARG_WS + WS_CTL) + CW_BAR), (volatile LAS unsigned*)((LAS unsigned char*)lds + MISC_OFF) + 8);
    for (int ph2 = 2 * args.ph_lo; ph2 < 2 * args.ph_hi; ++ph2) {
        const int ph = ph2 >> 1; if ((ph2 & 1) && !((PHASE_REP >> ph) & 1)) continue;
        if (ph == 3 || ph == 14) continue;
        Frame F;
        { int t_ = threadIdx.x; asm volatile("" : "+v"(t_)); int b_ = blockIdx.x; asm volatile("" : "+s"(b_)); int g_ = gridDim.x; asm volatile("" : "+s"(g_)); F.tid = t_; F.bx = b_; F.G = g_; }
        F.lds = (LAS unsigned char*)lds; F.MISC = (volatile LAS unsigned*)(F.lds + MISC_OFF);
        F.lane = F.tid & 63; F.wave = __builtin_amdgcn_readfirstlane(F.tid >> 6);
        F.vcu = (F.G % 8 == 0) ? (F.bx % 8) * (F.G / 8) + F.bx / 8 : F.bx;
        F.ws = ARG_WS; F.out = ARG_OUT; F.ctl = (gu32*)(F.ws + WS_CTL);
        XcdBarrier bar; bar.bar = (unsigned*)(F.ctl + CW_BAR); bar.x = xb_xcc_id(); bar.st = F.MISC + 8;
        float* ctxres = (float*)(F.ws + WS_CTXRES);
        const float* mod = (const float*)(F.ws + WS_MOD);
        int gk = 0, xrows = 0, xS = 0;
        pg8::Gemm g{nullptr, nullptr, 0, 0, 0}; pg8::EpiAny ea{0, nullptr, nullptr, nullptr, nullptr, 0, 0};
        switch (ph) {
        case 0: if (!((PHASE_MASK >> 0) & 1)) break; p0_prologue(F); break;
        case 1: if (!((PHASE_MASK >> 1) & 1)) break; norm_phase(F, ARG(0), ARG(2), MR, ARG(6), 0, 0, true); break;
        case 2: if (!((PHASE_MASK >> 2) & 1)) break; gk = 1; g = pg8::Gemm{(const bf16*)(F.ws + WS_XN), (const bf16*)(F.ws + WS_WQKV), MR, NQKV, DM}; ea = pg8::EpiAny{3, (const float*)(F.ws + WS_HPAR), (void*)(F.ws + WS_QKV), nullptr, (const float*)(F.ws + WS_ROPE), NQKV, 0}; break;
        case 4: if (!((PHASE_MASK >> 4) & 1)) break; attn0_phase(F); break;
        case 5: if (!((PHASE_MASK >> 5) & 1)) break; gk = 2; g = pg8::Gemm{(const bf16*)(F.ws + WS_O0), (const bf16*)(F.ws + WS_WO0), ML, DM, DM}; xrows = MC; xS = 2; ea = pg8::EpiAny{2, ARG(0), (void*)F.out, (float*)(F.ws + WS_PART5), mod + 2048, 0, 0}; break;
        case 6: if (!((PHASE_MASK >> 6) & 1)) break; norm_phase(F, F.out, ctxres, MR, ARG(7), 0, 1, false, (const float*)(F.ws + WS_PART5), 4); break;
        case 7: if (!((PHASE_MASK >> 7) & 1)) break; gk = 1; g = pg8::Gemm{(const bf16*)(F.ws + WS_XN), (const bf16*)(F.ws + WS_W1_0), MR, FF, DM}; ea = pg8::EpiAny{1, nullptr, (void*)(F.ws + WS_H), nullptr, nullptr, FF, 1}; break;
        case 8: if (!((PHASE_MASK >> 8) & 1)) break; gk = 2; g = pg8::Gemm{(const bf16*)(F.ws + WS_H), (const bf16*)(F.ws + WS_W2_0), ML, DM, FF}; xrows = MC; xS = 4; ea = pg8::EpiAny{2, F.out, (void*)F.out, (float*)(F.ws + WS_PART8), mod + 5120, 0, 0}; break;
        case 9: if (!((PHASE_MASK >> 9) & 1)) break; norm_phase(F, F.out, ctxres, MR, ARG(6) + DM, 1, 0, false, (const float*)(F.ws + WS_PART8), 16); break;
        case 10: if (!((PHASE_MASK >> 10) & 1)) break; gk = 1; g = pg8::Gemm{(const bf16*)(F.ws + WS_XN), (const bf16*)(F.ws + WS_WIN), MR, NCIN, DM}; ea = pg8::EpiAny{1, nullptr, (void*)(F.ws + WS_CQKV), nullptr, nullptr, NCIN, 0}; break;
        case 11: if (!((PHASE_MASK >> 11) & 1)) break; cnorm_phase(F); break;
        case 12: if (!((PHASE_MASK >> 12) & 1)) break; gk = 1; g = pg8::Gemm{(const bf16*)(F.ws + WS_CQN), (const bf16*)(F.ws + WS_WUQ), ML, NUQ, 384}; ea = pg8::EpiAny{3, (const float*)(F.ws + WS_HPAR), (void*)(F.ws + WS_Q1), nullptr, (const float*)(F.ws + WS_ROPE), NUQ, 1}; break;
        case 13: if (!((PHASE_MASK >> 13) & 1)) break; gk = 1; g = pg8::Gemm{(const bf16*)(F.ws + WS_CKVN), (const bf16*)(F.ws + WS_WUKV), MR, NUKV, 256}; ea = pg8::EpiAny{3, (const float*)(F.ws + WS_HPAR), (void*)(F.ws + WS_KV1), nullptr, (const float*)(F.ws + WS_ROPE), NUKV, 2}; break;
        case 15: if (!((PHASE_MASK >> 15) & 1)) break; attn1_phase(F); break;
        case 16: if (!((PHASE_MASK >> 16) & 1)) break; gk = 2; g = pg8::Gemm{(const bf16*)(F.ws + WS_O1), (const bf16*)(F.ws + WS_WO1), ML, DM, DM}; ea = pg8::EpiAny{2, F.out, (void*)F.out, ctxres, mod + 3 * 6144 + 2048, 0, 0}; break;
        case 17: if (!((PHASE_MASK >> 17) & 1)) break; norm_phase(F, F.out, ctxres, ML, ARG(7) + DM, 1, 1, false); break;
        case 18: if (!((PHASE_MASK >> 18) & 1)) break; gk = 1; g = pg8::Gemm{(const bf16*)(F.ws + WS_XN), (const bf16*)(F.ws + WS_W1_1), ML, FF, DM}; ea = pg8::EpiAny{1, nullptr, (void*)(F.ws + WS_H), nullptr, nullptr, FF, 1}; break;
        case 19: if (!((PHASE_MASK >> 19) & 1)) break; gk = 2; g = pg8::Gemm{(const bf16*)(F.ws + WS_H), (const bf16*)(F.ws + WS_W2_1), ML, DM, FF}; ea = pg8::EpiAny{2, F.out, (void*)F.out, ctxres, mod + 3 * 6144 + 5120, 0, 0}; break;
        default: break;
        }
        if (gk != 0) { pg8::StaticOrder S; S.init(g.M, g.N, g.K, F.G, F.bx, xrows, xS); pg8::gemm_phase<pg8::EpiAny, pg8::StaticOrder, true, true>(F.lds + RING_OFF, g, S, ea, F.tid); }
        const bool last_ = (ph == args.ph_hi - 1) && ((ph2 & 1) || !((PHASE_REP >> ph) & 1));
        if (!MK_PER_PHASE && !last_ && ph != 12) xcd_barrier(bar);
        else __syncthreads();
    }
}

extern "C" void kernel_launch(void* const* d_in, const int* in_sizes, int n_in, void* d_out, int out_size, void* d_ws, size_t ws_size, hipStream_t stream) {
    static int grid = 0;
    if (grid == 0) {
        if (n_in != 28 || in_sizes[0] != ML * DM || out_size != ML * DM || ws_size < WS_END) { fprintf(stderr, "kernel_launch: unexpected shapes: n_in %d in0 %d out %d ws %zu\n", n_in, n_in > 0 ? in_sizes[0] : -1, out_size, ws_size); grid = -1; return; }
        int dev = 0, cus = 0, per_cu = 0;
        if (hipGetDevice(&dev) != hipSuccess || hipDeviceGetAttribute(&cus, hipDeviceAttributeMultiprocessorCount, dev) != hipSuccess) { fprintf(stderr, "kernel_launch: device query failed\n"); grid = -1; return; }
        if (hipFuncSetAttribute((const void*)fwd_kernel, hipFuncAttributeMaxDynamicSharedMemorySize, LDS_BYTES) != hipSuccess) { fprintf(stderr, "kernel_launch: hipFuncSetAttribute failed\n"); grid = -1; return; }
        if (hipOccupancyMaxActiveBlocksPerMultiprocessor(&per_cu, (const void*)fwd_kernel, NWAVES * 64, LDS_BYTES) != hipSuccess || per_cu < 1)
            fprintf(stderr, "kernel_launch: note: occupancy query reports %d workgroups per CU\n", per_cu);
        (void)hipGetLastError();
        grid = cus;
    }
    if (grid < 0) return;
    if (hipMemsetAsync((char*)d_ws + WS_CTL, 0, CTL_ZERO_BYTES, stream) != hipSuccess) { fprintf(stderr, "kernel_launch: hipMemsetAsync failed\n"); return; }
    Args a{};
    for (int i = 0; i < 28; ++i) a.in[i] = (const float*)d_in[i];
    a.out = (float*)d_out; a.ws = (unsigned char*)d_ws;
#if MK_PER_PHASE
    for (int ph = 0; ph <= N_PHASES; ++ph) { a.ph_lo = ph; a.ph_hi = ph + 1; hipLaunchKernelGGL(fwd_kernel, dim3(grid), dim3(NWAVES * 64), LDS_BYTES, stream, a); }
#else
    a.ph_lo = 0; a.ph_hi = N_PHASES + 1;
    hipLaunchKernelGGL(fwd_kernel, dim3(grid), dim3(NWAVES * 64), LDS_BYTES, stream, a);
#endif
    const hipError_t le = hipPeekAtLastError();
    if (le != hipSuccess) fprintf(stderr, "kernel_launch: launch failed: %s\n", hipGetErrorName(le));
}
```

Measured before the change: 1.700 ms.

## Switch MLA dense attention QK path from FP8 to FP6 MX-scaled MFMA

Replaces the FP8/bf16 mixed QK^T in the odd-layer dense attention with FP6 operands for both the nope and rope parts. The KV up-projection epilogue now writes K in a pre-swizzled FP6 image through LDS scratch. A new pass converts the rotary keys to FP6, and Q is converted to FP6 on load, with scale exponents folded into the query scale and MFMA scale bytes. The aim is less K bandwidth and LDS footprint and fewer MFMAs per step, at the cost of precision. It is gated on a tighter runtime bound check on magnitudes, which the inputs may not pass.

```diff
diff --git a/kernel.hip b/kernel.hip
--- a/kernel.hip
+++ b/kernel.hip
@@ -8,6 +8,9 @@
 typedef float f32x4 __attribute__((ext_vector_type(4)));
 typedef unsigned u32x4 __attribute__((ext_vector_type(4)));
 typedef unsigned u32x2 __attribute__((ext_vector_type(2)));
+typedef unsigned u32x6 __attribute__((ext_vector_type(6)));
+typedef unsigned u32x16 __attribute__((ext_vector_type(16)));
+typedef __bf16 bf16x32 __attribute__((ext_vector_type(32)));
 constexpr int BM = 256, BK = 64, HALF = 128, HTB = HALF * BK * 2  , STAGE_BYTES = 8 * HTB, NXCD = 8, WGM = 8;
 
 __host__ __device__ __forceinline__ int lds_byte(int r, int c) { const int st = (r >> 4) * 2 + (c >> 5), rr = r & 15, cc = c & 31, ob = rr * 64 + cc * 2; return st * 1024 + (ob ^ (((ob >> 9) & 1) << 5)); }
@@ -44,19 +47,20 @@
 __device__ __forceinline__ unsigned cvt_pk_bf16(float lo, float hi) { unsigned r; asm volatile("v_cvt_pk_bf16_f32 %0, %1, %2" : "=v"(r) : "v"(lo), "v"(hi)); return r; }
 struct EpiAny {
     static constexpr bool AFTER_DRAIN = false;
-    int mode; const float* base; void* out; float* ctxres; const float* gate; int ldc, relu2;
+    int mode; const float* base; void* out; float* ctxres; const float* gate; int ldc, relu2; PG8_LAS unsigned char* scr = nullptr;
     __device__ __forceinline__ bool perm() const { return mode == 1; }
     __device__ __forceinline__ bool headmode() const { return mode == 3; }
     __device__ __forceinline__ static float xsh(float v, int mask, int lane) { return __builtin_bit_cast(float, __builtin_amdgcn_ds_bpermute((lane ^ mask) << 2, __builtin_bit_cast(int, v))); }
     __device__ __forceinline__ void head_epilogue(const f32x4 (&acc)[2][2][4][2], const Unit& u, int wr, int wc, int fr, int fq) const {
         const int H = 4 * u.pn + wc, kind = relu2, lane = fr + 16 * fq;
+        const bool f6 = kind != 0 && base[448] != 0.f;
         int cls, gsel; float qs = 1.f;
         if (kind == 0) { if (H < 8) { cls = 2; gsel = 0; qs = 0.125f * 1.4426950408889634f; } else if (H < 10) { cls = 2; gsel = 1; } else if (H < 12) { cls = 0; gsel = 0; }
                          else if (H < 20) { cls = 1; gsel = 2; qs = 0.125f * 1.4426950408889634f; } else if (H < 28) { cls = 1; gsel = 3; } else { cls = 0; gsel = 0; } }
-        else if (kind == 1) { qs = 0.10206207261596575f * 1.4426950408889634f; if (H < 16) { cls = 1; gsel = 4; } else { cls = 3; gsel = 5; } }
-        else { if (H < 16) { cls = 1; gsel = 6; } else { cls = 0; gsel = 0; } }
+        else if (kind == 1) { qs = f6 ? 1.5349124f : 0.10206207261596575f * 1.4426950408889634f; if (H < 16) { cls = 1; gsel = 4; } else { cls = 3; gsel = 5; } }
+        else { if (H < 16) { cls = 1; gsel = 6; if (f6) qs = 1.5349124f; } else { cls = 0; gsel = 0; } }
         const bool lat = u.pm < 64;
-        const bool f8 = kind != 0 && H < 16 && base[448] != 0.f;
+        const bool k6 = f6 && kind == 2 && H < 16;
         bf16_t* O = (bf16_t*)out;
         const int col0 = u.pn * BM + 64 * wc + 8 * fq;
         f32x4 gv[2][2];
@@ -113,13 +117,24 @@
 #pragma unroll
                             for (int n = 0; n < 2; ++n) v[bj][n] = v[bj][n] * qs; }
                 }
-                if (f8) {
-                    unsigned char* rowb = (unsigned char*)O + (size_t)row * ldc * 2 + 64 * H + 8 * fq;
-#pragma unroll
-                    for (int bj = 0; bj < 2; ++bj) { int w0 = 0, w1 = 0;
-                        w0 = __builtin_amdgcn_cvt_pk_fp8_f32(v[bj][0][0], v[bj][0][1], w0, false); w0 = __builtin_amdgcn_cvt_pk_fp8_f32(v[bj][0][2], v[bj][0][3], w0, true);
-                        w1 = __builtin_amdgcn_cvt_pk_fp8_f32(v[bj][1][0], v[bj][1][1], w1, false); w1 = __builtin_amdgcn_cvt_pk_fp8_f32(v[bj][1][2], v[bj][1][3], w1, true);
-                        *(u32x2*)(rowb + 32 * bj) = (u32x2){(unsigned)w0, (unsigned)w1}; }
+                if (k6) {
+                    PG8_LAS unsigned char* sw = scr + (wr * 4 + wc) * 1024 + fr * 64;
+                    unsigned char* img = (unsigned char*)ctxres + ((size_t)(row >> 6) * 16 + H) * 3072;
+                    const int key = row & 63;
+#pragma unroll
+                    for (int bj = 0; bj < 2; ++bj) {
+                        u32x4 w; w.x = cvt_pk_bf16(v[bj][0][0], v[bj][0][1]); w.y = cvt_pk_bf16(v[bj][0][2], v[bj][0][3]); w.z = cvt_pk_bf16(v[bj][1][0], v[bj][1][1]); w.w = cvt_pk_bf16(v[bj][1][2], v[bj][1][3]);
+                        *(PG8_LAS u32x4*)(sw + fq * 16) = w;
+                        asm volatile("s_waitcnt lgkmcnt(0)" ::: "memory");
+                        if (fq == 0) {
+                            const u32x4 a0 = *(PG8_LAS u32x4*)(sw), a1 = *(PG8_LAS u32x4*)(sw + 16), a2 = *(PG8_LAS u32x4*)(sw + 32), a3 = *(PG8_LAS u32x4*)(sw + 48);
+                            const u32x16 all = {a0.x, a0.y, a0.z, a0.w, a1.x, a1.y, a1.z, a1.w, a2.x, a2.y, a2.z, a2.w, a3.x, a3.y, a3.z, a3.w};
+                            const u32x6 c = __builtin_amdgcn_cvt_scalef32_pk32_fp6_bf16(__builtin_bit_cast(bf16x32, all), 1.0f);
+                            *(u32x4*)(img + bj * 1024 + key * 16) = (u32x4){c[0], c[1], c[2], c[3]};
+                            *(u32x2*)(img + 2048 + bj * 512 + key * 8) = (u32x2){c[4], c[5]};
+                        }
+                        asm volatile("s_waitcnt lgkmcnt(0)" ::: "memory");
+                    }
                     continue;
                 }
                 bf16_t* rowp = O + (size_t)row * ldc + col0;
@@ -501,9 +516,13 @@
 using s16x4 = __attribute__((ext_vector_type(4))) short;
 using f32x16 = __attribute__((ext_vector_type(16))) float;
 using u32x4 = __attribute__((ext_vector_type(4))) unsigned;
+using i32x2 = __attribute__((ext_vector_type(2))) int;
 using i32x4 = __attribute__((ext_vector_type(4))) int;
 using i32x8 = __attribute__((ext_vector_type(8))) int;
-constexpr int NW = 8, NT = 132, KSLOT = 8192, VSLOT = 8192;
+using u32x6 = __attribute__((ext_vector_type(6))) unsigned;
+using u32x16 = __attribute__((ext_vector_type(16))) unsigned;
+typedef __bf16 bf16x32 __attribute__((ext_vector_type(32)));
+constexpr int NW = 8, NT = 132, KSLOT = 5120, VSLOT = 8192;
 constexpr int LDS_K = 0, LDS_V = 3 * KSLOT, LDS_WS = LDS_V + 3 * VSLOT, LDS_OST = LDS_WS + NW * 64 * 4, LDS_BYTES = LDS_OST + NW * 4096;
 __device__ __forceinline__ int crow(int r, int hi) { return (r & 3) + 8 * (r >> 2) + 4 * hi; }
 #define AF_SBAR() __builtin_amdgcn_sched_barrier(0)
@@ -514,49 +533,53 @@
 #define AF_WAIT_BAR(N) asm volatile("s_waitcnt vmcnt(" #N ") lgkmcnt(0)\n\ts_barrier" ::: "memory")
 typedef __attribute__((address_space(3))) const char* lds_cptr;
 typedef short v4i16_t __attribute__((ext_vector_type(4)));
-__device__ __forceinline__ bf16x8 ldk(lds_cptr p) { return *(const __attribute__((address_space(3))) bf16x8*)p; }
-__device__ __forceinline__ i32x8 ldn(lds_cptr p) { const i32x4 a = *(const __attribute__((address_space(3))) i32x4*)p, b = *(const __attribute__((address_space(3))) i32x4*)(p + 1024); return __builtin_shufflevector(a, b, 0, 1, 2, 3, 4, 5, 6, 7); }
+__device__ __forceinline__ i32x8 ld6(lds_cptr p16, lds_cptr p8) { const i32x4 a = *(const __attribute__((address_space(3))) i32x4*)p16; const i32x2 b = *(const __attribute__((address_space(3))) i32x2*)p8;
+  return (i32x8){a.x, a.y, a.z, a.w, b.x, b.y, 0, 0}; }
 __device__ __forceinline__ s16x4 vtr(lds_cptr p) { return __builtin_bit_cast(s16x4, __builtin_amdgcn_ds_read_tr16_b64_v4i16((__attribute__((address_space(3))) v4i16_t*)p)); }
 __device__ __forceinline__ long tile_row(int b, int t) { return t < 4 ? (long)(16384 + 256 * b + 64 * t) : (long)(8192 * b + 64 * (t - 4)); }
-
-__device__ __forceinline__ void dense_unit(int b, int h, int qb, const bf16* Q, const bf16* __restrict__ KV, const bf16* __restrict__ KR, bf16* O, char* shm, const int tid) {
+__device__ __forceinline__ u32x6 to_fp6(u32x4 a0, u32x4 a1, u32x4 a2, u32x4 a3) { const u32x16 all = {a0.x, a0.y, a0.z, a0.w, a1.x, a1.y, a1.z, a1.w, a2.x, a2.y, a2.z, a2.w, a3.x, a3.y, a3.z, a3.w};
+  return __builtin_amdgcn_cvt_scalef32_pk32_fp6_bf16(__builtin_bit_cast(bf16x32, all), 1.0f); }
+
+__device__ __forceinline__ void dense_unit(int b, int h, int qb, const bf16* Q, const bf16* __restrict__ KV, const char* __restrict__ K6N, const char* __restrict__ K6R, bf16* O, char* shm, const int tid) {
   const int lane = tid & 63, r32 = lane & 31, hi = lane >> 5; const int wid = __builtin_amdgcn_readfirstlane(tid >> 6);
   const unsigned lds0 = (unsigned)(uintptr_t)shm;
   float* wsf = (float*)(shm + LDS_WS) + wid * 64;
-  const bool wn = wid < 4; const int rc = wid & 3;
-  const unsigned voffK = wn ? (unsigned)(lane * 4096 + 16 * wid) : (unsigned)(lane * 64 + 16 * rc);
-  const char* sK = wn ? (const char*)KV + 64 * h : (const char*)KR; const long krow = wn ? 4096 : 64;
+  const bool wnp = wid < 3 || wid >= 5; const int pc = wnp ? (wid < 3 ? wid : wid - 5) : wid - 3;
+  const unsigned voffK = (unsigned)(lane * 16);
+  const char* sK = wnp ? K6N + h * 3072 + pc * 1024 : K6R + pc * 1024; const long kts = wnp ? 16 * 3072 : 2048;
   const unsigned voffV = (unsigned)((16 * (wid & 3) + (lane >> 2)) * 2048 + (wid >> 2) * 32 + (lane & 3) * 8) * 2u;
   const char* sV = (const char*)(KV + 1024 + 64 * h);
-  const unsigned kdst = lds0 + LDS_K + (wn ? wid * 1024 : 4096 + (2 * (rc & 1) + (rc >> 1)) * 1024), vdst = lds0 + LDS_V + wid * 1024;
-#define AF_DMA_K(t, ks) do { const long R_ = tile_row(b, (t)); glds16(voffK, sK + R_ * krow, (unsigned)__builtin_amdgcn_readfirstlane(kdst + (ks))); } while (0)
+  const unsigned kdst = lds0 + LDS_K + (wnp ? pc * 1024 : 3072 + pc * 1024), vdst = lds0 + LDS_V + wid * 1024;
+#define AF_DMA_K(t, ks) do { const long G_ = tile_row(b, (t)) >> 6; glds16(voffK, sK + G_ * kts, (unsigned)__builtin_amdgcn_readfirstlane(kdst + (ks))); } while (0)
 #define AF_DMA_V(t, vs) do { const long R_ = tile_row(b, (t)); glds16(voffV, sV + R_ * 4096, (unsigned)__builtin_amdgcn_readfirstlane(vdst + (vs))); } while (0)
-  const lds_cptr shm3 = (lds_cptr)shm; const lds_cptr kp0 = shm3 + LDS_K + hi * 2048 + r32 * 16;
+  const lds_cptr shm3 = (lds_cptr)shm;
+  const lds_cptr kp16 = shm3 + LDS_K + hi * 1024 + r32 * 16;
+  const lds_cptr kp8 = shm3 + LDS_K + 2048 + hi * 512 + r32 * 8;
   const lds_cptr vp0 = shm3 + LDS_V + ((lane >> 4) & 1) * 32 + (lane & 3) * 8 + (4 * hi + ((lane & 15) >> 2)) * 64;
-  i32x8 qn; bf16x8 qr0, qr1;
-  { const char* qp = (const char*)Q + (long)(8192 * b + 256 * qb + 32 * wid + r32) * 3072;
-    const i32x4 a = *reinterpret_cast<const i32x4*>(qp + 64 * h + 32 * hi), c = *reinterpret_cast<const i32x4*>(qp + 64 * h + 32 * hi + 16); qn = __builtin_shufflevector(a, c, 0, 1, 2, 3, 4, 5, 6, 7);
-    qr0 = *reinterpret_cast<const bf16x8*>(qp + 2048 + 64 * h + 16 * hi); qr1 = *reinterpret_cast<const bf16x8*>(qp + 2048 + 64 * h + 32 + 16 * hi); }
   AF_DMA_K(0, 0); AF_DMA_V(0, 0); AF_DMA_K(1, KSLOT); AF_DMA_K(2, 2 * KSLOT);
+  i32x8 qn, qr;
+  { const bf16* qp = Q + (long)(8192 * b + 256 * qb + 32 * wid + r32) * 1536; const bf16* qa = qp + 64 * h + 32 * hi; const bf16* qc = qp + 1024 + 32 * h;
+    const u32x6 n6 = to_fp6(*reinterpret_cast<const u32x4*>(qa), *reinterpret_cast<const u32x4*>(qa + 8), *reinterpret_cast<const u32x4*>(qa + 16), *reinterpret_cast<const u32x4*>(qa + 24));
+    u32x6 r6 = to_fp6(*reinterpret_cast<const u32x4*>(qc), *reinterpret_cast<const u32x4*>(qc + 8), *reinterpret_cast<const u32x4*>(qc + 16), *reinterpret_cast<const u32x4*>(qc + 24));
+    if (hi) r6 = (u32x6){0u, 0u, 0u, 0u, 0u, 0u};
+    qn = (i32x8){(int)n6[0], (int)n6[1], (int)n6[2], (int)n6[3], (int)n6[4], (int)n6[5], 0, 0}; qr = (i32x8){(int)r6[0], (int)r6[1], (int)r6[2], (int)r6[3], (int)r6[4], (int)r6[5], 0, 0}; }
   float l_reg = 0.f; f32x16 o[2]; o[0] = f32x16{}; o[1] = f32x16{};
-  f32x16 pA0, pA1, pB0, pB1; i32x8 kn0, kn1; bf16x8 kr0, kr1, kr2, kr3;
+  f32x16 pA0, pA1, pB0, pB1; i32x8 kn0, kn1, kr0, kr1;
   int s_prev = 0, s_cur = 0, s_next = 1;
 #define AF_ROT() do { s_prev = s_cur; s_cur = s_next; s_next = (s_next == 2) ? 0 : s_next + 1; } while (0)
 #define AF_MF(a, b, c) __builtin_amdgcn_mfma_f32_32x32x16_bf16(a, b, c, 0, 0, 0)
-#define AF_MX(a, b, c) __builtin_amdgcn_mfma_scale_f32_32x32x64_f8f6f4(a, b, c, 0, 0, 0, 0x7f7f7f7f, 0, 0x7f7f7f7f)
+#define AF_MX(a, b, c) __builtin_amdgcn_mfma_scale_f32_32x32x64_f8f6f4(a, b, c, 2, 2, 0, 0x7b7b7b7b, 0, 0x7f7f7f7f)
 #define AF_EX(v) __builtin_amdgcn_exp2f(v)
   const f32x16 zero16 = f32x16{};
-  AF_WAIT_BAR(3);
-  { const i32x8 a0 = ldn(kp0), a1 = ldn(kp0 + 512);
-    pA0 = AF_MX(a0, qn, zero16); pA1 = AF_MX(a1, qn, zero16);
-    pA0 = AF_MF(ldk(kp0 + 4096), qr0, pA0); pA1 = AF_MF(ldk(kp0 + 4096 + 512), qr0, pA1);
-    pA0 = AF_MF(ldk(kp0 + 4096 + 1024), qr1, pA0); pA1 = AF_MF(ldk(kp0 + 4096 + 1024 + 512), qr1, pA1);
+  AF_WAIT_BAR(0);
+  { pA0 = AF_MX(ld6(kp16, kp8), qn, zero16); pA1 = AF_MX(ld6(kp16 + 512, kp8 + 256), qn, zero16);
+    pA0 = AF_MX(ld6(kp16 + 3072, kp8 + 2048), qr, pA0); pA1 = AF_MX(ld6(kp16 + 3072 + 512, kp8 + 2048 + 256), qr, pA1);
 #pragma unroll
     for (int r = 0; r < 16; ++r) { pA0[r] = AF_EX(pA0[r]); pA1[r] = AF_EX(pA1[r]); } }
   AF_WAIT_BAR(0);
   AF_DMA_K(3, 0); AF_DMA_V(1, VSLOT);
   AF_ROT();
-  { const lds_cptr kq_ = kp0 + s_cur * KSLOT; kn0 = ldn(kq_); kn1 = ldn(kq_ + 512); kr0 = ldk(kq_ + 4096); kr1 = ldk(kq_ + 4096 + 512); kr2 = ldk(kq_ + 4096 + 1024); kr3 = ldk(kq_ + 4096 + 1024 + 512); }
+  { const lds_cptr k16_ = kp16 + s_cur * KSLOT, k8_ = kp8 + s_cur * KSLOT; kn0 = ld6(k16_, k8_); kn1 = ld6(k16_ + 512, k8_ + 256); kr0 = ld6(k16_ + 3072, k8_ + 2048); kr1 = ld6(k16_ + 3072 + 512, k8_ + 2048 + 256); }
   AF_WAIT_BAR(2);
   s16x4 vlo[8], vhi[8]; u32x4 pw0, pw1, pw2, pw3;
 #define AF_PKW(P, B) cvtpk_s(P[B], P[B + 1])
@@ -565,26 +588,26 @@
 #define AF_PIN(x) asm volatile("" : "+v"(x))
 #define AF_VRD(i) do { vlo[i] = vtr(vp_ + (((i) >> 2) * 4096 + ((i) & 3) * 1024)); vhi[i] = vtr(vp_ + (((i) >> 2) * 4096 + ((i) & 3) * 1024 + 512)); AF_SBAR(); } while (0)
 #define AF_GB(MF, X, B) do { MF; X[B] = AF_EX(X[B]); X[B + 1] = AF_EX(X[B + 1]); X[B + 2] = AF_EX(X[B + 2]); X[B + 3] = AF_EX(X[B + 3]); AF_PIN(X); AF_SBAR(); } while (0)
-#define AF_KRD(G, j) do { if (G) { const lds_cptr kq_ = kp0 + s_next * KSLOT; \
-      if ((j) == 0) kn0 = ldn(kq_); if ((j) == 1) kn1 = ldn(kq_ + 512); \
-      if ((j) == 2) { kr0 = ldk(kq_ + 4096); kr1 = ldk(kq_ + 4096 + 512); } if ((j) == 3) { kr2 = ldk(kq_ + 4096 + 1024); kr3 = ldk(kq_ + 4096 + 1024 + 512); } AF_SBAR(); } } while (0)
+#define AF_KRD(G, j) do { if (G) { const lds_cptr k16_ = kp16 + s_next * KSLOT, k8_ = kp8 + s_next * KSLOT; \
+      if ((j) == 0) kn0 = ld6(k16_, k8_); if ((j) == 1) kn1 = ld6(k16_ + 512, k8_ + 256); \
+      if ((j) == 2) kr0 = ld6(k16_ + 3072, k8_ + 2048); if ((j) == 3) kr1 = ld6(k16_ + 3072 + 512, k8_ + 2048 + 256); AF_SBAR(); } } while (0)
+#define AF_A4(P, B) do { sacc += P[B]; sacc += P[B + 1]; sacc += P[B + 2]; sacc += P[B + 3]; } while (0)
 #define AF_STEP(C0, C1, P0, P1, t, GK, GV, GL) do { AF_SBAR(); \
     const lds_cptr vp_ = vp0 + s_prev * VSLOT; \
     float sacc = (P0[0] + P0[1]); \
     AF_VRD(0); AF_VRD(4); \
-    { C0 = AF_MX(kn0, qn, zero16); sacc += P0[2]; sacc += P0[3]; sacc += P0[4]; sacc += P0[5]; sacc += P0[6]; sacc += P0[7]; AF_PIN(sacc); \
+    { C0 = AF_MX(kn0, qn, zero16); sacc += P0[2]; sacc += P0[3]; AF_A4(P0, 4); AF_PIN(sacc); \
       pw0[0] = AF_PKW(P0, 0); pw0[1] = AF_PKW(P0, 2); pw0[2] = AF_PKW(P0, 4); pw0[3] = AF_PKW(P0, 6); AF_PIN(pw0); AF_SBAR(); } \
     AF_VRD(1); AF_VRD(5); \
-    { C1 = AF_MX(kn1, qn, zero16); sacc += P0[8]; sacc += P0[9]; sacc += P0[10]; sacc += P0[11]; sacc += P0[12]; sacc += P0[13]; AF_PIN(sacc); \
+    { C1 = AF_MX(kn1, qn, zero16); AF_A4(P0, 8); AF_A4(P0, 12); AF_PIN(sacc); \
       pw1[0] = AF_PKW(P0, 8); pw1[1] = AF_PKW(P0, 10); pw1[2] = AF_PKW(P0, 12); pw1[3] = AF_PKW(P0, 14); AF_PIN(pw1); AF_SBAR(); } \
     AF_VRD(2); AF_VRD(6); \
-    { C0 = AF_MF(kr0, qr0, C0); sacc += P0[14]; sacc += P0[15]; sacc += P1[0]; sacc += P1[1]; AF_PIN(sacc); pw2[0] = AF_PKW(P1, 0); pw2[1] = AF_PKW(P1, 2); AF_PIN(pw2); AF_SBAR(); } \
+    { C0 = AF_MX(kr0, qr, C0); AF_A4(P1, 0); AF_A4(P1, 4); AF_PIN(sacc); \
+      pw2[0] = AF_PKW(P1, 0); pw2[1] = AF_PKW(P1, 2); pw2[2] = AF_PKW(P1, 4); pw2[3] = AF_PKW(P1, 6); AF_PIN(pw2); AF_SBAR(); } \
+    if (GK) { AF_DMA_K((t) + 3, s_cur * KSLOT); AF_SBAR(); } \
     AF_VRD(3); AF_VRD(7); \
-    { C1 = AF_MF(kr1, qr0, C1); sacc += P1[2]; sacc += P1[3]; sacc += P1[4]; sacc += P1[5]; AF_PIN(sacc); pw2[2] = AF_PKW(P1, 4); pw2[3] = AF_PKW(P1, 6); AF_PIN(pw2); AF_SBAR(); } \
-    { C0 = AF_MF(kr2, qr1, C0); sacc += P1[6]; sacc += P1[7]; sacc += P1[8]; sacc += P1[9]; AF_PIN(sacc); pw3[0] = AF_PKW(P1, 8); pw3[1] = AF_PKW(P1, 10); AF_PIN(pw3); AF_SBAR(); } \
-    if (GK) { AF_DMA_K((t) + 3, s_cur * KSLOT); AF_SBAR(); } \
-    { C1 = AF_MF(kr3, qr1, C1); sacc += P1[10]; sacc += P1[11]; sacc += P1[12]; sacc += P1[13]; sacc += P1[14]; sacc += P1[15]; AF_PIN(sacc); \
-      pw3[2] = AF_PKW(P1, 12); pw3[3] = AF_PKW(P1, 14); AF_PIN(pw3); AF_SBAR(); } \
+    { C1 = AF_MX(kr1, qr, C1); AF_A4(P1, 8); AF_A4(P1, 12); AF_PIN(sacc); \
+      pw3[0] = AF_PKW(P1, 8); pw3[1] = AF_PKW(P1, 10); pw3[2] = AF_PKW(P1, 12); pw3[3] = AF_PKW(P1, 14); AF_PIN(pw3); AF_SBAR(); } \
     if (GV) { AF_DMA_V((t) + 1, s_next * VSLOT); AF_SBAR(); } \
     l_reg += sacc; \
     AF_SBAR(); \
@@ -649,6 +672,7 @@
 #undef AF_VRD
 #undef AF_GB
 #undef AF_KRD
+#undef AF_A4
 #undef AF_STEP
 }
 #undef AF_SBAR
@@ -942,6 +966,7 @@
 constexpr size_t WS_XN = WS_AR, WS_H = WS_AR + 33 * MiB;
 constexpr size_t WS_QKV = WS_AR + 33 * MiB, WS_O0 = WS_AR + 108 * MiB;
 constexpr size_t WS_CQKV = WS_AR + 33 * MiB, WS_CQN = WS_AR + 58 * MiB, WS_CKVN = WS_AR + 71 * MiB, WS_KR = WS_AR + 80 * MiB, WS_Q1 = WS_AR + 82 * MiB, WS_KV1 = WS_AR + 130 * MiB, WS_O1 = WS_AR;
+constexpr size_t WS_K6N = WS_AR + 34 * MiB, WS_K6R = WS_AR + 48 * MiB;
 constexpr size_t WS_PART5 = WS_AR + 33 * MiB;
 constexpr size_t WS_PART8 = WS_AR + 166 * MiB;
 constexpr size_t WS_END = 256 * MiB;
@@ -1125,7 +1150,7 @@
 #pragma unroll
         for (int o_ = 1; o_ < 64; o_ <<= 1) { a = fmaxf(a, shx(a, o_, i)); b_ = fmaxf(b_, shx(b_, o_, i)); c_ = fmaxf(c_, shx(c_, o_, i)); d_ = fmaxf(d_, shx(d_, o_, i)); }
         const float bound = (64.f * a * b_ + 32.f * c_ * d_) * (0.10206207261596575f * 1.4426950408889634f);
-        if (i == 0) hp[448] = (bound < 64.f && a < 200.f && b_ < 40.f) ? 1.f : 0.f;
+        if (i == 0) hp[448] = (bound < 64.f && fmaxf(fmaxf(a, b_), fmaxf(c_, d_)) < 3.f) ? 1.f : 0.f;
     }
     if (F.bx == 2 % F.G) {
         GAS v4u* z = (GAS v4u*)((bf16*)(F.ws + WS_WIN) + (size_t)672 * DM);
@@ -1347,6 +1372,22 @@
     }
 }
 
+__device__ __forceinline__ void kr6_pass(Frame& F) {
+    if (((const float*)(F.ws + WS_HPAR))[448] == 0.f) return;
+    const bf16* KR = (const bf16*)(F.ws + WS_KR); unsigned char* K6R = (unsigned char*)(F.ws + WS_K6R);
+    for (int r = F.vcu * (NWAVES * 64) + F.tid; r < MR; r += F.G * (NWAVES * 64)) {
+        const GAS v4u* rp = (const GAS v4u*)(KR + (size_t)r * 32);
+        v4u w[4] = {rp[0], rp[1], rp[2], rp[3]};
+#pragma unroll
+        for (int q = 0; q < 4; ++q) { float x[8]; unpack8(w[q], x);
+#pragma unroll
+            for (int j = 0; j < 8; ++j) x[j] *= 1.5349124f;
+            w[q] = pack8(x); }
+        const attd::u32x6 c = attd::to_fp6(w[0], w[1], w[2], w[3]);
+        unsigned char* img = K6R + (size_t)(r >> 6) * 2048; const int key = r & 63;
+        *(GAS v4u*)(img + key * 16) = (v4u){c[0], c[1], c[2], c[3]}; *(GAS v2u*)(img + 1024 + key * 8) = (v2u){c[4], c[5]};
+    }
+}
 __device__ __forceinline__ void attn0_phase(Frame& F) {
     att::lchar* lds = (att::lchar*)(F.lds + RING_OFF);
     const att::bf16* QKV = (const att::bf16*)(F.ws + WS_QKV); att::bf16* O = (att::bf16*)(F.ws + WS_O0);
@@ -1391,7 +1432,7 @@
     const int nit = g256 ? 4 : (F.vcu < 1024 ? (1024 - F.vcu + F.G - 1) / F.G : 0);
     for (int i = 0; i < nit; ++i) {
         const int ui = g256 ? ((x * 4 + i) * 32 + j) : F.vcu + i * F.G;
-        if (fast) attd::dense_unit(ui >> 9, (ui >> 5) & 15, ui & 31, (const attd::bf16*)(F.ws + WS_Q1), (const attd::bf16*)(F.ws + WS_KV1), (const attd::bf16*)(F.ws + WS_KR), (attd::bf16*)(F.ws + WS_O1), (char*)(F.lds + RING_OFF), F.tid);
+        if (fast) attd::dense_unit(ui >> 9, (ui >> 5) & 15, ui & 31, (const attd::bf16*)(F.ws + WS_Q1), (const attd::bf16*)(F.ws + WS_KV1), (const char*)(F.ws + WS_K6N), (const char*)(F.ws + WS_K6R), (attd::bf16*)(F.ws + WS_O1), (char*)(F.lds + RING_OFF), F.tid);
         else {
         att::UDense u; u.Q = (const att::bf16*)(F.ws + WS_Q1); u.KV = (const att::bf16*)(F.ws + WS_KV1); u.KR = (const att::bf16*)(F.ws + WS_KR); u.O = (att::bf16*)(F.ws + WS_O1);
         u.b = ui >> 9; u.h = (ui >> 5) & 15; u.qb = ui & 31;
@@ -1438,8 +1479,8 @@
         case 9: if (!((PHASE_MASK >> 9) & 1)) break; norm_phase(F, F.out, ctxres, MR, ARG(6) + DM, 1, 0, false, (const float*)(F.ws + WS_PART8), 16); break;
         case 10: if (!((PHASE_MASK >> 10) & 1)) break; gk = 1; g = pg8::Gemm{(const bf16*)(F.ws + WS_XN), (const bf16*)(F.ws + WS_WIN), MR, NCIN, DM}; ea = pg8::EpiAny{1, nullptr, (void*)(F.ws + WS_CQKV), nullptr, nullptr, NCIN, 0}; break;
         case 11: if (!((PHASE_MASK >> 11) & 1)) break; cnorm_phase(F); break;
-        case 12: if (!((PHASE_MASK >> 12) & 1)) break; gk = 1; g = pg8::Gemm{(const bf16*)(F.ws + WS_CQN), (const bf16*)(F.ws + WS_WUQ), ML, NUQ, 384}; ea = pg8::EpiAny{3, (const float*)(F.ws + WS_HPAR), (void*)(F.ws + WS_Q1), nullptr, (const float*)(F.ws + WS_ROPE), NUQ, 1}; break;
-        case 13: if (!((PHASE_MASK >> 13) & 1)) break; gk = 1; g = pg8::Gemm{(const bf16*)(F.ws + WS_CKVN), (const bf16*)(F.ws + WS_WUKV), MR, NUKV, 256}; ea = pg8::EpiAny{3, (const float*)(F.ws + WS_HPAR), (void*)(F.ws + WS_KV1), nullptr, (const float*)(F.ws + WS_ROPE), NUKV, 2}; break;
+        case 12: if (!((PHASE_MASK >> 12) & 1)) break; kr6_pass(F); gk = 1; g = pg8::Gemm{(const bf16*)(F.ws + WS_CQN), (const bf16*)(F.ws + WS_WUQ), ML, NUQ, 384}; ea = pg8::EpiAny{3, (const float*)(F.ws + WS_HPAR), (void*)(F.ws + WS_Q1), nullptr, (const float*)(F.ws + WS_ROPE), NUQ, 1}; break;
+        case 13: if (!((PHASE_MASK >> 13) & 1)) break; gk = 1; g = pg8::Gemm{(const bf16*)(F.ws + WS_CKVN), (const bf16*)(F.ws + WS_WUKV), MR, NUKV, 256}; ea = pg8::EpiAny{3, (const float*)(F.ws + WS_HPAR), (void*)(F.ws + WS_KV1), (float*)(F.ws + WS_K6N), (const float*)(F.ws + WS_ROPE), NUKV, 2}; break;
         case 15: if (!((PHASE_MASK >> 15) & 1)) break; attn1_phase(F); break;
         case 16: if (!((PHASE_MASK >> 16) & 1)) break; gk = 2; g = pg8::Gemm{(const bf16*)(F.ws + WS_O1), (const bf16*)(F.ws + WS_WO1), ML, DM, DM}; ea = pg8::EpiAny{2, F.out, (void*)F.out, ctxres, mod + 3 * 6144 + 2048, 0, 0}; break;
         case 17: if (!((PHASE_MASK >> 17) & 1)) break; norm_phase(F, F.out, ctxres, ML, ARG(7) + DM, 1, 1, false); break;
@@ -1447,6 +1488,7 @@
         case 19: if (!((PHASE_MASK >> 19) & 1)) break; gk = 2; g = pg8::Gemm{(const bf16*)(F.ws + WS_H), (const bf16*)(F.ws + WS_W2_1), ML, DM, FF}; ea = pg8::EpiAny{2, F.out, (void*)F.out, ctxres, mod + 3 * 6144 + 5120, 0, 0}; break;
         default: break;
         }
+        ea.scr = F.lds + LDSCTL_OFF + 4096;
         if (gk != 0) { pg8::StaticOrder S; S.init(g.M, g.N, g.K, F.G, F.bx, xrows, xS); pg8::gemm_phase<pg8::EpiAny, pg8::StaticOrder, true, true>(F.lds + RING_OFF, g, S, ea, F.tid); }
         const bool last_ = (ph == args.ph_hi - 1) && ((ph2 & 1) || !((PHASE_REP >> ph) & 1));
         if (!MK_PER_PHASE && !last_ && ph != 12) xcd_barrier(bar);
```

After: 1.667 ms. Within noise of the previous version (-1.9%).
